# Performance work log

Measured on AMD Instinct MI355X. Metric: run time of the kernel, lower is better.

## Reference

```python
"""Hybrid streaming encoder trunk (Hymba-style parallel head groups): one inference step for two request groups.

Every one of the DEPTH layers computes
  h  = RMSNorm(x);  p = h @ w_in            (one combined projection; columns split between two head groups)
  yA = RWKV-7 time mixing on p[..., :A_COLS]  (8 heads x 64: token shift, decay / in-context-rate / gate LoRAs,
       generalized delta-rule state S_t = S_{t-1}(diag(w_t) - kk^T (a*kk)) + v k^T, per-head groupnorm, bonus, gate)
  yB = mLSTM matrix memory on p[..., A_COLS:] (4 heads x 128: causal conv4 + SiLU on q/k, exponential input gate,
       sigmoid forget gate, running-max stabiliser, chunkwise-parallel form, per-head RMSNorm, sigmoid output gate)
  x  = x + concat(yA, yB) @ w_out
  x  = x + (SiLU(dwconv3_causal(h2 @ W_act)) * (h2 @ W_gate)) @ w_down,  h2 = RMSNorm(x)
then one final RMSNorm.  16 learned meta tokens are prepended to group (i) streams and dropped from y_prompt.
All mixers are forward recurrences / causal convolutions, so every frame reads only itself and earlier frames.

Inputs : x_prompt (BATCH, SEQ, D_MODEL), x_sample (DEC_BATCH, DEC_SEQ, D_MODEL),
         state_rwkv_shift (DEPTH, DEC_BATCH, A_COLS), state_rwkv_wkv (DEPTH, DEC_BATCH, A_HEADS, A_HEAD_DIM, A_HEAD_DIM),
         state_mlstm_conv (DEPTH, DEC_BATCH, B_CONV-1, 2*B_WIDTH), state_mlstm_C (DEPTH, DEC_BATCH, B_HEADS, B_HEAD_DIM, B_HEAD_DIM),
         state_mlstm_n (DEPTH, DEC_BATCH, B_HEADS, B_HEAD_DIM), state_mlstm_m (DEPTH, DEC_BATCH, B_HEADS),
         state_ffn_conv (DEPTH, DEC_BATCH, FFN_CONV-1, D_FF), then the weights.
Returns (y_prompt (BATCH, SEQ, D_MODEL), y_sample (DEC_BATCH, DEC_SEQ, D_MODEL),
         p_rwkv_shift, p_rwkv_wkv, p_mlstm_conv, p_mlstm_C, p_mlstm_n, p_mlstm_m, p_ffn_conv   [leading (DEPTH, BATCH)],
         s_rwkv_shift, s_rwkv_wkv, s_mlstm_conv, s_mlstm_C, s_mlstm_n, s_mlstm_m, s_ffn_conv   [leading (DEPTH, DEC_BATCH)])
each in the layout of the matching state input.
"""
import jax, jax.numpy as jnp
from jax import lax

D_MODEL = 1024
BATCH = 4
SEQ = 4096
DEPTH = 2
DEC_BATCH = 16
DEC_SEQ = 16

CHUNK = 64
N_META = 16
A_HEADS = 8
A_HEAD_DIM = 64
A_WIDTH = A_HEADS * A_HEAD_DIM
A_DECAY_LORA = 64
A_AAA_LORA = 64
A_GATE_LORA = 128
A_COLS = 3 * A_WIDTH + A_DECAY_LORA + A_AAA_LORA + A_GATE_LORA
B_HEADS = 4
B_HEAD_DIM = 128
B_WIDTH = B_HEADS * B_HEAD_DIM
B_CONV = 4
B_COLS = 4 * B_WIDTH + 2 * B_HEADS
D_MIX = A_WIDTH + B_WIDTH
D_IN = A_COLS + B_COLS
D_FF = 2816
FFN_CONV = 3
RMS_EPS = 1e-6
GN_EPS = 64e-5


def rmsnorm(x, g):
    xf = x.astype(jnp.float32)
    y = xf * lax.rsqrt(jnp.mean(xf * xf, axis=-1, keepdims=True) + RMS_EPS)
    return (y * g.astype(jnp.float32)).astype(x.dtype)


def causal_dwconv(x, buf, w, b):
    """Causal depthwise conv over positions. x (B,T,C), buf (B,K-1,C) previous rows, w (K,C) taps (last = current)."""
    K = w.shape[0]
    T = x.shape[1]
    xp = jnp.concatenate([buf.astype(x.dtype), x], axis=1)
    y = sum(w[j] * xp[:, j:j + T] for j in range(K)) + b
    return y, xp[:, T:]


def rwkv7_mix(p, shift_prev, S0, mu, w0, w2, a0, a2, g2, k_k, k_a, r_k, ln_w, ln_b):
    """RWKV-7 time mixing. p (B,T,A_COLS); shift_prev (B,A_COLS); S0 (B,H,dv,dk)."""
    Bn, T, _ = p.shape
    prev = jnp.concatenate([shift_prev[:, None].astype(p.dtype), p[:, :-1]], axis=1)
    pm = (p + (prev - p) * mu).astype(jnp.float32)
    i1, i2, i3 = A_WIDTH, 2 * A_WIDTH, 3 * A_WIDTH
    i4, i5 = i3 + A_DECAY_LORA, i3 + A_DECAY_LORA + A_AAA_LORA
    r, k, v = pm[..., :i1], pm[..., i1:i2], pm[..., i2:i3]
    wl, al, gl = pm[..., i3:i4], pm[..., i4:i5], pm[..., i5:]
    w = -jax.nn.softplus(-(w0 + jnp.tanh(wl) @ w2)) - 0.5
    decay = jnp.exp(-jnp.exp(w))
    a = jax.nn.sigmoid(a0 + al @ a2)
    g = jax.nn.sigmoid(gl) @ g2
    hd = lambda t: t.reshape(Bn, T, A_HEADS, A_HEAD_DIM)
    r, k, v, decay, a = hd(r), hd(k), hd(v), hd(decay), hd(a)
    kk = k * k_k.reshape(A_HEADS, A_HEAD_DIM)
    kk = kk * lax.rsqrt(jnp.sum(kk * kk, axis=-1, keepdims=True) + 1e-12)
    k = k * (1.0 + (a - 1.0) * k_a.reshape(A_HEADS, A_HEAD_DIM))

    def step(S, inp):
        r_t, k_t, v_t, w_t, kk_t, a_t = inp
        sa = jnp.einsum('bhvk,bhk->bhv', S, -kk_t)
        S = (S * w_t[:, :, None, :] + sa[..., None] * (kk_t * a_t)[:, :, None, :]
             + v_t[..., None] * k_t[:, :, None, :])
        return S, jnp.einsum('bhvk,bhk->bhv', S, r_t)

    xs = tuple(jnp.moveaxis(t, 1, 0) for t in (r, k, v, decay, kk, a))
    S_new, y = lax.scan(step, S0.astype(jnp.float32), xs)
    y = jnp.moveaxis(y, 0, 1)
    mean = jnp.mean(y, axis=-1, keepdims=True)
    var = jnp.mean(jnp.square(y - mean), axis=-1, keepdims=True)
    y = ((y - mean) * lax.rsqrt(var + GN_EPS)).reshape(Bn, T, A_WIDTH) * ln_w + ln_b
    bonus = jnp.sum(r * k * r_k.reshape(A_HEADS, A_HEAD_DIM), axis=-1, keepdims=True) * v
    y = (y + bonus.reshape(Bn, T, A_WIDTH)) * g
    return y, p[:, -1], S_new


def mlstm_block(state, blk):
    """One block of the chunkwise-parallel stabilised mLSTM (exact per-token result).
    state: C (B,H,dk,dv), n (B,H,dk), m (B,H); blk: q,k,v (B,H,L,d), log i, log f (B,H,L)."""
    C, n, m = state
    q, k, v, li, lf = blk
    L = q.shape[2]
    b = jnp.cumsum(lf, axis=-1)
    causal = jnp.tril(jnp.ones((L, L), dtype=bool))
    Dm = jnp.where(causal, b[..., :, None] - b[..., None, :] + li[..., None, :], -jnp.inf)
    inter = b + m[..., None]
    mt = jnp.maximum(inter, jnp.max(Dm, axis=-1))
    wi = jnp.exp(Dm - mt[..., None])
    wo = jnp.exp(inter - mt)
    s = jnp.einsum('bhtd,bhjd->bhtj', q, k) * wi
    num = wo[..., None] * jnp.einsum('bhtd,bhde->bhte', q, C) + jnp.einsum('bhtj,bhje->bhte', s, v)
    den = wo * jnp.einsum('bhtd,bhd->bht', q, n) + jnp.sum(s, axis=-1)
    h = num / jnp.maximum(jnp.abs(den), jnp.exp(-mt))[..., None]
    m_new = mt[..., -1]
    ws = jnp.exp(b[..., -1:] - b + li - m_new[..., None])
    dec = jnp.exp(b[..., -1] + m - m_new)
    C_new = dec[..., None, None] * C + jnp.einsum('bhj,bhjd,bhje->bhde', ws, k, v)
    n_new = dec[..., None] * n + jnp.einsum('bhj,bhjd->bhd', ws, k)
    return (C_new, n_new, m_new), h


def mlstm_seq(state, q, k, v, li, lf, lead):
    """Leading block of `lead` rows, then whole CHUNK-row blocks."""
    Bn, H, T, d = q.shape
    state, h0 = mlstm_block(state, (q[:, :, :lead], k[:, :, :lead], v[:, :, :lead], li[:, :, :lead], lf[:, :, :lead]))
    rest = T - lead
    if rest == 0:
        return state, h0
    nb = rest // CHUNK

    def blocks(t):
        t = t[:, :, lead:]
        t = t.reshape(t.shape[:2] + (nb, CHUNK) + t.shape[3:])
        return jnp.moveaxis(t, 2, 0)

    state, hs = lax.scan(mlstm_block, state, (blocks(q), blocks(k), blocks(v), blocks(li), blocks(lf)))
    hs = jnp.moveaxis(hs, 0, 2).reshape(Bn, H, rest, d)
    return state, jnp.concatenate([h0, hs], axis=2)


def mlstm_mix(p, conv_buf, C0, n0, m0, conv_w, conv_b, i_bias, f_bias, hn_w, lead):
    """mLSTM head group. p (B,T,B_COLS)."""
    Bn, T, _ = p.shape
    qk, conv_new = causal_dwconv(p[..., :2 * B_WIDTH], conv_buf, conv_w, conv_b)
    qk = jax.nn.silu(qk.astype(jnp.float32))
    pf = p.astype(jnp.float32)
    v = pf[..., 2 * B_WIDTH:3 * B_WIDTH]
    o = pf[..., 3 * B_WIDTH:4 * B_WIDTH]
    gates = pf[..., 4 * B_WIDTH:]
    li = gates[..., :B_HEADS] + i_bias
    lf = jax.nn.log_sigmoid(gates[..., B_HEADS:] + f_bias)
    hd = lambda t: jnp.moveaxis(t.reshape(Bn, T, B_HEADS, B_HEAD_DIM), 2, 1)
    q = hd(qk[..., :B_WIDTH])
    k = hd(qk[..., B_WIDTH:]) * (B_HEAD_DIM ** -0.5)
    v = hd(v)
    li, lf = jnp.moveaxis(li, 2, 1), jnp.moveaxis(lf, 2, 1)
    (C, n, m), h = mlstm_seq((C0.astype(jnp.float32), n0.astype(jnp.float32), m0.astype(jnp.float32)),
                             q, k, v, li, lf, lead)
    h = jnp.moveaxis(h, 1, 2)
    h = h * lax.rsqrt(jnp.mean(h * h, axis=-1, keepdims=True) + RMS_EPS)
    h = h.reshape(Bn, T, B_WIDTH) * hn_w * jax.nn.sigmoid(o)
    return h, conv_new, C, n, m


def layer(x, st, w, lead):
    shift0, S0, bconv0, C0, n0, m0, fconv0 = st
    (norm_mix, w_in, a_mu, a_w0, a_w2, a_a0, a_a2, a_g2, a_k_k, a_k_a, a_r_k, a_ln_w, a_ln_b,
     b_conv_w, b_conv_b, b_i_bias, b_f_bias, b_hn_w, w_out, norm_ffn, w_up, ffn_conv_w, ffn_conv_b, w_down) = w
    h = rmsnorm(x, norm_mix)
    p = h @ w_in
    ya, shift1, S1 = rwkv7_mix(p[..., :A_COLS], shift0, S0, a_mu, a_w0, a_w2, a_a0, a_a2, a_g2,
                               a_k_k, a_k_a, a_r_k, a_ln_w, a_ln_b)
    yb, bconv1, C1, n1, m1 = mlstm_mix(p[..., A_COLS:], bconv0, C0, n0, m0, b_conv_w, b_conv_b,
                                       b_i_bias, b_f_bias, b_hn_w, lead)
    x = x + jnp.concatenate([ya, yb], axis=-1).astype(x.dtype) @ w_out
    h2 = rmsnorm(x, norm_ffn)
    ug = h2 @ w_up
    u, fconv1 = causal_dwconv(ug[..., :D_FF], fconv0, ffn_conv_w, ffn_conv_b)
    x = x + (jax.nn.silu(u) * ug[..., D_FF:]) @ w_down
    return x, (shift1, S1, bconv1, C1, n1, m1, fconv1)


def zero_states(b, dtype):
    f32 = jnp.float32
    return (jnp.zeros((b, A_COLS), dtype), jnp.zeros((b, A_HEADS, A_HEAD_DIM, A_HEAD_DIM), f32),
            jnp.zeros((b, B_CONV - 1, 2 * B_WIDTH), dtype), jnp.zeros((b, B_HEADS, B_HEAD_DIM, B_HEAD_DIM), f32),
            jnp.zeros((b, B_HEADS, B_HEAD_DIM), f32), jnp.zeros((b, B_HEADS), f32),
            jnp.zeros((b, FFN_CONV - 1, D_FF), dtype))


def trunk(x, states, layer_weights, lead):
    outs = []
    for l in range(DEPTH):
        st = zero_states(x.shape[0], x.dtype) if states is None else tuple(s[l] for s in states)
        x, new_st = layer(x, st, tuple(t[l] for t in layer_weights), lead)
        outs.append(new_st)
    return x, tuple(jnp.stack([o[i] for o in outs]) for i in range(7))


def setup_inputs(seed: int = 0) -> dict:
    key = jax.random.key(seed)
    ks = iter(jax.random.split(key, 40))
    nrm = lambda shape, s=1.0: s * jax.random.normal(next(ks), shape, jnp.float32)
    uni = lambda shape, lo, hi: jax.random.uniform(next(ks), shape, jnp.float32, lo, hi)
    L = DEPTH
    return {
        "x_prompt": nrm((BATCH, SEQ, D_MODEL)),
        "x_sample": nrm((DEC_BATCH, DEC_SEQ, D_MODEL)),
        "state_rwkv_shift": nrm((L, DEC_BATCH, A_COLS)),
        "state_rwkv_wkv": nrm((L, DEC_BATCH, A_HEADS, A_HEAD_DIM, A_HEAD_DIM), 0.3),
        "state_mlstm_conv": nrm((L, DEC_BATCH, B_CONV - 1, 2 * B_WIDTH)),
        "state_mlstm_C": nrm((L, DEC_BATCH, B_HEADS, B_HEAD_DIM, B_HEAD_DIM), 0.1),
        "state_mlstm_n": nrm((L, DEC_BATCH, B_HEADS, B_HEAD_DIM), 0.3),
        "state_mlstm_m": nrm((L, DEC_BATCH, B_HEADS), 1.0),
        "state_ffn_conv": nrm((L, DEC_BATCH, FFN_CONV - 1, D_FF)),
        "meta_tokens": nrm((N_META, D_MODEL)),
        "norm_mix": 1.0 + nrm((L, D_MODEL), 0.02),
        "w_in": nrm((L, D_MODEL, D_IN), D_MODEL ** -0.5),
        "a_mu": uni((L, A_COLS), 0.0, 1.0),
        "a_w0": uni((L, A_WIDTH), -6.0, -1.0),
        "a_w2": nrm((L, A_DECAY_LORA, A_WIDTH), 0.1),
        "a_a0": nrm((L, A_WIDTH), 0.5),
        "a_a2": nrm((L, A_AAA_LORA, A_WIDTH), A_AAA_LORA ** -0.5),
        "a_g2": nrm((L, A_GATE_LORA, A_WIDTH), A_GATE_LORA ** -0.5),
        "a_k_k": 0.85 + nrm((L, A_WIDTH), 0.05),
        "a_k_a": 1.0 + nrm((L, A_WIDTH), 0.05),
        "a_r_k": nrm((L, A_WIDTH), 0.1),
        "a_ln_w": 1.0 + nrm((L, A_WIDTH), 0.02),
        "a_ln_b": nrm((L, A_WIDTH), 0.02),
        "b_conv_w": nrm((L, B_CONV, 2 * B_WIDTH), B_CONV ** -0.5),
        "b_conv_b": nrm((L, 2 * B_WIDTH), 0.02),
        "b_i_bias": nrm((L, B_HEADS), 0.1),
        "b_f_bias": 3.0 + nrm((L, B_HEADS), 0.5),
        "b_hn_w": 1.0 + nrm((L, B_WIDTH), 0.02),
        "w_out": nrm((L, D_MIX, D_MODEL), D_MIX ** -0.5),
        "norm_ffn": 1.0 + nrm((L, D_MODEL), 0.02),
        "w_up": nrm((L, D_MODEL, 2 * D_FF), D_MODEL ** -0.5),
        "ffn_conv_w": nrm((L, FFN_CONV, D_FF), FFN_CONV ** -0.5),
        "ffn_conv_b": nrm((L, D_FF), 0.02),
        "w_down": nrm((L, D_FF, D_MODEL), D_FF ** -0.5),
        "norm_final": 1.0 + nrm((D_MODEL,), 0.02),
    }


def reference(x_prompt, x_sample, state_rwkv_shift, state_rwkv_wkv, state_mlstm_conv, state_mlstm_C,
              state_mlstm_n, state_mlstm_m, state_ffn_conv, meta_tokens, norm_mix, w_in, a_mu, a_w0, a_w2,
              a_a0, a_a2, a_g2, a_k_k, a_k_a, a_r_k, a_ln_w, a_ln_b, b_conv_w, b_conv_b, b_i_bias, b_f_bias,
              b_hn_w, w_out, norm_ffn, w_up, ffn_conv_w, ffn_conv_b, w_down, norm_final):
    layer_weights = (norm_mix, w_in, a_mu, a_w0, a_w2, a_a0, a_a2, a_g2, a_k_k, a_k_a, a_r_k, a_ln_w, a_ln_b,
                     b_conv_w, b_conv_b, b_i_bias, b_f_bias, b_hn_w, w_out, norm_ffn, w_up, ffn_conv_w,
                     ffn_conv_b, w_down)
    meta = jnp.broadcast_to(meta_tokens[None].astype(x_prompt.dtype), (x_prompt.shape[0], N_META, D_MODEL))
    xp = jnp.concatenate([meta, x_prompt], axis=1)
    hp, (p_rwkv_shift, p_rwkv_wkv, p_mlstm_conv, p_mlstm_C, p_mlstm_n, p_mlstm_m, p_ffn_conv) = trunk(
        xp, None, layer_weights, N_META)
    y_prompt = rmsnorm(hp, norm_final)[:, N_META:]
    states = (state_rwkv_shift, state_rwkv_wkv, state_mlstm_conv, state_mlstm_C, state_mlstm_n,
              state_mlstm_m, state_ffn_conv)
    hs, (s_rwkv_shift, s_rwkv_wkv, s_mlstm_conv, s_mlstm_C, s_mlstm_n, s_mlstm_m, s_ffn_conv) = trunk(
        x_sample, states, layer_weights, x_sample.shape[1])
    y_sample = rmsnorm(hs, norm_final)
    return (y_prompt, y_sample,
            p_rwkv_shift, p_rwkv_wkv, p_mlstm_conv, p_mlstm_C, p_mlstm_n, p_mlstm_m, p_ffn_conv,
            s_rwkv_shift, s_rwkv_wkv, s_mlstm_conv, s_mlstm_C, s_mlstm_n, s_mlstm_m, s_ffn_conv)
```

## Files before the change

kernel.hip:

```cpp
#define PROBE_SYNC 0
#define PROBE_MIXA 0
#define PROBE_MIXC 0
#define PROBE_GEMM 0
#define PROBE_ML 0
#define PROBE_PRO 0
#define PROBE_OUT 0
#define PROBE_DOWN 0
#define PROBE_FIX 0
#define PROBE_P1 0
#define PROBE_P3 0
#define PROBE_SCAN 0
#include <hip/hip_runtime.h>
#include <hip/hip_cooperative_groups.h>
#include <cstdio>
#include <cstdint>
namespace cg = cooperative_groups;

#define LAS __attribute__((address_space(3)))
#define GAS __attribute__((address_space(1)))
typedef unsigned short bf16_t;
typedef short bf16x8 __attribute__((ext_vector_type(8)));
typedef float f32x4 __attribute__((ext_vector_type(4)));
typedef unsigned u32x4 __attribute__((ext_vector_type(4)));
typedef unsigned u32x2 __attribute__((ext_vector_type(2)));
// ... 28 lines not shown
constexpr size_t WS_WUP = WS_WOUT + 2 * (size_t)DM * DM * 2;
constexpr size_t WS_WDN = WS_WUP + 2 * (size_t)2 * DFF * DM * 2;
constexpr size_t WS_XB0 = WS_WDN + 2 * (size_t)2 * DM * HFF * 2;
constexpr size_t WS_BIG = WS_XB0 + (size_t)MPAD * DM * 2;
constexpr size_t WS_AUX = WS_BIG + (size_t)MPAD * PLD * 2;
constexpr size_t WS_XB1 = WS_AUX;
constexpr size_t WS_END = WS_AUX + (size_t)2208 * 16384 + (size_t)8 * 1024 * 1024;
static_assert(WS_END <= 268435456, "workspace");
constexpr size_t WS_SLAB_OUT = WS_AUX + (size_t)MPAD * DM * 2;
static_assert(WS_SLAB_OUT + (size_t)8 * 4 * 65536 * 4 <= 268435456, "slab_out");
constexpr size_t WS_BONUS = WS_AUX + (((size_t)2208 * 16384 + (size_t)208 * 33536 + 255) / 256) * 256;
static_assert(WS_BONUS + (size_t)2208 * 64 * 4 <= WS_END, "bonus scalars fit in AUX");

struct Params {
  const float* in[35];
  float* out;
  unsigned char* ws;
  int ph_lo, ph_hi;
};

typedef const GAS float* gcf_t;
struct Ctx { GAS float* out; GAS unsigned char* ws; const gcf_t GAS* in; int wv; int bid; int nblk; int pad_; };

__device__ __forceinline__ int opaque_tid(int wv) { unsigned z = 0u; asm volatile("" : "+v"(z)); int t = (wv << 6) | (int)__builtin_amdgcn_mbcnt_hi(~0u, __builtin_amdgcn_mbcnt_lo(~0u, z)); asm volatile("" : "+v"(t)); return t; }
__device__ __forceinline__ Ctx opaque_ctx(Ctx c) { asm volatile("" : "+s"(c.out), "+s"(c.ws), "+s"(c.in), "+s"(c.wv), "+s"(c.bid), "+s"(c.nblk)); return c; }

typedef float f32x2_t __attribute__((ext_vector_type(2)));
typedef __bf16 bf16x2_t __attribute__((ext_vector_type(2)));
__device__ __forceinline__ unsigned pk2(float lo, float hi) { const f32x2_t v = {lo, hi}; const bf16x2_t b = __builtin_convertvector(v, bf16x2_t); return __builtin_bit_cast(unsigned, b); }
__device__ __forceinline__ unsigned f2bf(float f) { return pk2(f, 0.f) & 0xffffu; }
__device__ __forceinline__ float bf2f(unsigned b) { return __builtin_bit_cast(float, b << 16); }
__device__ __forceinline__ float bflo(unsigned w) { return __builtin_bit_cast(float, w << 16); }
__device__ __forceinline__ float bfhi(unsigned w) { return __builtin_bit_cast(float, w & 0xffff0000u); }
__device__ __forceinline__ float wave_sum(float v) {
#pragma unroll
  for (int o = 1; o < 64; o <<= 1) v += __shfl_xor(v, o);
  return v;
}
__device__ __forceinline__ float sigmoidf_(float x) { return __builtin_amdgcn_rcpf(1.f + __expf(-x)); }
__device__ __forceinline__ float siluf_(float x) { return x * __builtin_amdgcn_rcpf(1.f + __expf(-x)); }
__device__ __forceinline__ float softplusf_(float x) { return fmaxf(x, 0.f) + __logf(1.f + __expf(-fabsf(x))); }
__device__ __forceinline__ void load8(const GAS bf16_t* p, float* o) {
  const u32x4 w = *(const GAS u32x4*)p;
  o[0] = bflo(w.x); o[1] = bfhi(w.x); o[2] = bflo(w.y); o[3] = bfhi(w.y); o[4] = bflo(w.z); o[5] = bfhi(w.z); o[6] = bflo(w.w); o[7] = bfhi(w.w);
}
__device__ __forceinline__ float row_rstd(const GAS float* ss4, int row) { const f32x4 p = *(const GAS f32x4*)(ss4 + (size_t)row * 4); return rsqrtf((((p[0] + p[1]) + p[2]) + p[3]) * (1.f / DM) + RMS_EPS); }
__device__ __forceinline__ GAS float* xrow_ptr(GAS float* out, GAS float* xmeta, int r) { return r < R_META ? out + (size_t)r * DM : xmeta + (size_t)(r - R_META) * DM; }

namespace pg8 {
constexpr int BM = 256, BK = 64, HALF = 128, HTB = HALF * BK * 2, STAGE_BYTES = 8 * HTB, NXCD = 8, WGM = 8;
__host__ __device__ __forceinline__ int lds_byte(int r, int c) { const int st = (r >> 4) * 2 + (c >> 5), rr = r & 15, cc = c & 31, ob = rr * 64 + cc * 2; return st * 1024 + (ob ^ (((ob >> 9) & 1) << 5)); }
__host__ __device__ __forceinline__ void stage_rc(int b, int& R, int& C) { const int st = b / 1024, sb = b % 1024, swz = sb ^ (((sb >> 9) & 1) << 5); R = (st >> 1) * 16 + swz / 64; C = (st & 1) * 32 + (swz % 64) / 2; }
__host__ __device__ __forceinline__ int perm32(int rho) { const int n = rho >> 4, i = rho & 15; return 8 * (i >> 2) + 4 * n + (i & 3); }
struct Unit { int pm, pn, kofs, nt, slice; };
struct Gemm { const bf16_t* A; const bf16_t* Bt; int M, N, K, lda; };
struct StaticOrder {
  int nM, nN, nwg, G, c, ntf;
  __device__ void init(int M, int N, int K, int G_, int c_) { nM = M / BM; nN = N / BM; nwg = nM * nN; G = G_; c = c_; ntf = K / BK; }
  __device__ bool next(int i, Unit& u) const {
    const long L = (long)i * G + c; if (L >= nwg) return false;
    int wgid = (int)L; { const int q = nwg / NXCD, r = nwg % NXCD, xcd = wgid % NXCD, off = wgid / NXCD; wgid = (xcd < r ? xcd * (q + 1) : r * (q + 1) + (xcd - r) * q) + off; }
    const int nig = WGM * nN, gid = wgid / nig, fm = gid * WGM, gsz = (nM - fm) < WGM ? (nM - fm) : WGM;
    u.pm = fm + ((wgid % nig) % gsz); u.pn = (wgid % nig) / gsz; u.kofs = 0; u.nt = ntf; u.slice = 0; return true;
  }
  __device__ __forceinline__ void a_ready(const Unit&) const {}
};
struct WaitOrder : StaticOrder {
  unsigned* flag; unsigned need; int wv;
  __device__ __forceinline__ void a_ready(const Unit& u) const {
    if (u.pm < 64) return;
    if (wv == 0) {
// ... 37 lines not shown
#define PG8_STAGE(bufoff, gbase, voff) do { _Pragma("unroll") for (int _i = 0; _i < 2; ++_i) \
    __builtin_amdgcn_global_load_lds((const unsigned*)((const char*)(gbase) + (voff)[_i]), (LAS unsigned*)(lds + (bufoff) + ldsw + _i * 8192), 16, 0, 0); } while (0)
#define PG8_LDA(dst, b, h) do { _Pragma("unroll") for (int m = 0; m < 4; ++m) _Pragma("unroll") for (int k = 0; k < 2; ++k) dst[m][k] = *(const LAS bf16x8*)(lds + PG8_SA(b, h) + aoff + m * 2048 + k * 1024); } while (0)
#define PG8_LDB(dst, b, h) do { _Pragma("unroll") for (int n = 0; n < 2; ++n) _Pragma("unroll") for (int k = 0; k < 2; ++k) dst[n][k] = *(const LAS bf16x8*)(lds + PG8_SB(b, h) + boff + n * 2048 + k * 1024); } while (0)
#define PG8_MMA(ai, bj, At, Bt) do { __builtin_amdgcn_s_setprio(1); _Pragma("unroll") for (int m = 0; m < 4; ++m) _Pragma("unroll") for (int n = 0; n < 2; ++n) _Pragma("unroll") for (int k = 0; k < 2; ++k) \
    acc[ai][bj][m][n] = __builtin_amdgcn_mfma_f32_16x16x32_bf16(Bt[n][k], At[m][k], acc[ai][bj][m][n], 0, 0, 0); __builtin_amdgcn_s_setprio(0); } while (0)
#define PG8_WAIT_V(n) asm volatile("s_waitcnt vmcnt(" #n ")" ::: "memory")
#define PG8_WAIT_L(n) asm volatile("s_waitcnt lgkmcnt(" #n ")" ::: "memory")
#define PG8_BAR __builtin_amdgcn_s_barrier()
#define PG8_SCHED __builtin_amdgcn_sched_barrier(0)
  Unit cur, nxt; int ui = 0;
  if (!S.next(0, cur)) return;
  f32x4 acc[2][2][4][2];
#pragma unroll
  for (int a = 0; a < 2; ++a)
#pragma unroll
    for (int b = 0; b < 2; ++b)
#pragma unroll
      for (int m = 0; m < 4; ++m)
#pragma unroll
        for (int n = 0; n < 2; ++n) acc[a][b][m][n] = (f32x4){0.f, 0.f, 0.f, 0.f};
  bf16x8 At[4][2], B0[2][2], B1[2][2];
  const char* cA = (const char*)g.A + (size_t)cur.pm * tstepA + cur.kofs; const char* cB = (const char*)g.Bt + (size_t)cur.pn * tstepB + cur.kofs;
  S.a_ready(cur);
  PG8_STAGE(PG8_SB(0, 0), cB, voffB); PG8_STAGE(PG8_SB(0, 1), cB + hstepB, voffB); PG8_STAGE(PG8_SA(0, 0), cA, voffA); PG8_STAGE(PG8_SA(0, 1), cA + hstepA, voffA);
  if (wr == 1) PG8_BAR;
  PG8_WAIT_V(2); PG8_BAR;
  PG8_STAGE(PG8_SB(1, 0), cB + kstep, voffB); PG8_STAGE(PG8_SA(1, 0), cA + kstep, voffA); PG8_STAGE(PG8_SB(1, 1), cB + hstepB + kstep, voffB);
  PG8_WAIT_V(6); PG8_BAR;
  for (;;) {
    const bool has_next = S.next(ui + 1, nxt);
    const char* nA = has_next ? (const char*)g.A + (size_t)nxt.pm * tstepA + nxt.kofs : cA; const char* nB = has_next ? (const char*)g.Bt + (size_t)nxt.pn * tstepB + nxt.kofs : cB;
    const int nt = cur.nt;
    for (int t = 0; t < nt; t += 2) {
      const bool last = (t == nt - 2);
      if (last && has_next) S.a_ready(nxt);
      const char* a1 = cA + (size_t)(t + 1) * kstep;
      const char* a2 = last ? nA : cA + (size_t)(t + 2) * kstep; const char* b2 = last ? nB : cB + (size_t)(t + 2) * kstep;
      const char* a3 = a2 + kstep; const char* b3 = b2 + kstep;
      PG8_LDB(B0, 0, 0); PG8_LDB(B1, 0, 1); PG8_SCHED; PG8_LDA(At, 0, 0); PG8_STAGE(PG8_SA(1, 1), a1 + hstepA, voffA);
      PG8_WAIT_V(8); PG8_WAIT_L(0); PG8_BAR; PG8_MMA(0, 0, At, B0); PG8_MMA(0, 1, At, B1); PG8_BAR; PG8_SCHED;
      PG8_LDA(At, 0, 1); PG8_STAGE(PG8_SB(0, 0), b2, voffB); PG8_STAGE(PG8_SB(0, 1), b2 + hstepB, voffB); PG8_STAGE(PG8_SA(0, 0), a2, voffA);
      PG8_WAIT_V(8); PG8_WAIT_L(0); PG8_BAR; PG8_MMA(1, 0, At, B0); PG8_MMA(1, 1, At, B1); PG8_BAR; PG8_SCHED;
      PG8_LDB(B0, 1, 0); PG8_LDB(B1, 1, 1); PG8_SCHED; PG8_LDA(At, 1, 0); PG8_STAGE(PG8_SA(0, 1), a2 + hstepA, voffA);
      PG8_WAIT_V(8); PG8_WAIT_L(0); PG8_BAR; PG8_MMA(0, 0, At, B0); PG8_MMA(0, 1, At, B1); PG8_BAR; PG8_SCHED;
      PG8_LDA(At, 1, 1); PG8_STAGE(PG8_SB(1, 0), b3, voffB); PG8_STAGE(PG8_SB(1, 1), b3 + hstepB, voffB); PG8_STAGE(PG8_SA(1, 0), a3, voffA);
      PG8_WAIT_V(8); PG8_WAIT_L(0); PG8_BAR; PG8_MMA(1, 0, At, B0); PG8_MMA(1, 1, At, B1); PG8_BAR; PG8_SCHED;
    }
    if constexpr (ALIGN_EPI) { if (wr == 0) PG8_BAR; }
    E(acc, cur, wr, wc, fr, fq);
    if (!has_next) break;
#pragma unroll
    for (int a = 0; a < 2; ++a)
#pragma unroll
      for (int b = 0; b < 2; ++b)
#pragma unroll
        for (int m = 0; m < 4; ++m)
#pragma unroll
          for (int n = 0; n < 2; ++n) acc[a][b][m][n] = (f32x4){0.f, 0.f, 0.f, 0.f};
    cur = nxt; cA = nA; cB = nB; ++ui;
    if constexpr (ALIGN_EPI) { if (wr == 1) PG8_BAR; }
  }
  PG8_WAIT_V(0);
  if constexpr (!ALIGN_EPI) { if (wr == 0) PG8_BAR; }
  PG8_BAR;
#undef PG8_SA
#undef PG8_SB
#undef PG8_STAGE
#undef PG8_LDA
#undef PG8_LDB
#undef PG8_MMA
#undef PG8_WAIT_V
#undef PG8_WAIT_L
#undef PG8_BAR
#undef PG8_SCHED
}

struct EpiScaleBf16 {
  static constexpr bool PERM = true;
  GAS bf16_t* O; int ldo; int ncols; const GAS float* ss;
  __device__ __forceinline__ void operator()(const f32x4 (&acc)[2][2][4][2], const Unit& u, int wr, int wc, int fr, int fq) const {
    const int row0 = u.pm * BM + wr * 64 + fr, col0 = u.pn * BM + wc * 32 + 8 * fq;
#pragma unroll
    for (int ai = 0; ai < 2; ++ai)
#pragma unroll
      for (int m = 0; m < 4; ++m) {
        const int row = row0 + ai * HALF + m * 16;
        const float rs = row_rstd(ss, row);
        GAS bf16_t* rowp = O + (size_t)row * ldo + col0;
#pragma unroll
        for (int bj = 0; bj < 2; ++bj) {
          if (col0 + bj * HALF < ncols) {
            const f32x4 v0 = acc[ai][bj][m][0] * rs, v1 = acc[ai][bj][m][1] * rs;
            u32x4 w; w.x = cvt_pk_bf16(v0[0], v0[1]); w.y = cvt_pk_bf16(v0[2], v0[3]); w.z = cvt_pk_bf16(v1[0], v1[1]); w.w = cvt_pk_bf16(v1[2], v1[3]);
            *(GAS u32x4*)(rowp + bj * HALF) = w;
          }
        }
      }
  }
};
struct EpiRes {
  static constexpr bool PERM = true;
  const GAS bf16_t* Xin; GAS bf16_t* Xout; GAS float* ssn; int write_ss; GAS float* slab; int nsl; LAS float* red;
  __device__ __forceinline__ void operator()(const f32x4 (&acc)[2][2][4][2], const Unit& u, int wr, int wc, int fr, int fq) const {
    if (write_ss < 0) return;
    if (u.slice) {
      GAS float* sb = slab + ((size_t)(((u.pm - 64) * 4 + u.pn) * nsl + (u.slice - 1)) * 256 + wr * 64 + fr) * 256 + wc * 32 + 8 * fq;
#pragma unroll
      for (int ai = 0; ai < 2; ++ai)
#pragma unroll
        for (int m = 0; m < 4; ++m)
#pragma unroll
          for (int bj = 0; bj < 2; ++bj)
#pragma unroll
            for (int n = 0; n < 2; ++n) *(GAS f32x4*)(sb + (size_t)(ai * HALF + m * 16) * 256 + bj * HALF + n * 4) = acc[ai][bj][m][n];
      return;
    }
    const int row0 = u.pm * BM + wr * 64 + fr, col0 = u.pn * BM + wc * 32 + 8 * fq;
#pragma unroll
    for (int ai = 0; ai < 2; ++ai)
#pragma unroll
      for (int m = 0; m < 4; ++m) {
        const int row = row0 + ai * HALF + m * 16;
        const size_t ro = (size_t)row * DM + col0;
        float sq = 0.f;
#pragma unroll
        for (int bj = 0; bj < 2; ++bj) {
          const u32x4 xi = *(const GAS u32x4*)(Xin + ro + bj * HALF);
          const f32x4 x0 = (f32x4){__builtin_bit_cast(float, xi.x << 16), __builtin_bit_cast(float, xi.x & 0xffff0000u), __builtin_bit_cast(float, xi.y << 16), __builtin_bit_cast(float, xi.y & 0xffff0000u)} + acc[ai][bj][m][0];
          const f32x4 x1 = (f32x4){__builtin_bit_cast(float, xi.z << 16), __builtin_bit_cast(float, xi.z & 0xffff0000u), __builtin_bit_cast(float, xi.w << 16), __builtin_bit_cast(float, xi.w & 0xffff0000u)} + acc[ai][bj][m][1];
          u32x4 w; w.x = cvt_pk_bf16(x0[0], x0[1]); w.y = cvt_pk_bf16(x0[2], x0[3]); w.z = cvt_pk_bf16(x1[0], x1[1]); w.w = cvt_pk_bf16(x1[2], x1[3]);
          *(GAS u32x4*)(Xout + ro + bj * HALF) = w;
          sq += x0[0] * x0[0] + x0[1] * x0[1] + x0[2] * x0[2] + x0[3] * x0[3] + x1[0] * x1[0] + x1[1] * x1[1] + x1[2] * x1[2] + x1[3] * x1[3];
        }
        if (write_ss) {
          sq += __shfl_xor(sq, 16); sq += __shfl_xor(sq, 32);
          if (fq == 0) red[(ai * HALF + wr * 64 + m * 16 + fr) * 4 + wc] = sq;
        }
      }
    if (write_ss) {
      asm volatile("s_waitcnt lgkmcnt(0)" ::: "memory"); __builtin_amdgcn_s_barrier(); asm volatile("" ::: "memory");
      const int t2 = wr * 256 + wc * 64 + fq * 16 + fr;
      if (t2 < 256) { const f32x4 q = *(const LAS f32x4*)(red + t2 * 4); ssn[(size_t)(u.pm * BM + t2) * 4 + u.pn] = ((q[0] + q[1]) + q[2]) + q[3]; }
    }
  }
};
constexpr size_t FS_G = (size_t)MPAD * DFF;
constexpr size_t FS_UH = FS_G, FS_UD = FS_UH + (size_t)256 * 2 * DFF, FS_GD = FS_UD + (size_t)256 * 2 * DFF, FS_US = FS_GD + (size_t)256 * 2 * DFF, FS_GS = FS_US + (size_t)512 * DFF;
static_assert((FS_GS + (size_t)512 * DFF) * 2 <= (size_t)MPAD * PLD * 2, "FFN side buffers fit in BIG");
__device__ __forceinline__ float dpp_prev(float prv, float cur, int sh) {
  const int pr = __builtin_bit_cast(int, prv), cu = __builtin_bit_cast(int, cur);
  int r;
  if (sh == 1) { const int o = __builtin_amdgcn_update_dpp(0, pr, 0x121, 0xf, 0xf, false); r = __builtin_amdgcn_update_dpp(o, cu, 0x111, 0xf, 0xf, false); }
  else { const int o = __builtin_amdgcn_update_dpp(0, pr, 0x122, 0xf, 0xf, false); r = __builtin_amdgcn_update_dpp(o, cu, 0x112, 0xf, 0xf, false); }
  return __builtin_bit_cast(float, r);
}
struct EpiUpConv {
  static constexpr bool PERM = true;
  GAS bf16_t* G; const GAS float* ss; const GAS float* cw; const GAS float* cb;
  __device__ __forceinline__ void operator()(const f32x4 (&acc)[2][2][4][2], const Unit& u, int wr, int wc, int fr, int fq) const {
    const int row0 = u.pm * BM + wr * 64 + fr, ff0 = u.pn * 128 + wc * 32 + 8 * fq;
    const bool spec = u.pm >= 64;
    f32x4 w0[2], w1[2], w2[2], bb[2];
#pragma unroll
    for (int n = 0; n < 2; ++n) { w0[n] = *(const GAS f32x4*)(cw + ff0 + 4 * n); w1[n] = *(const GAS f32x4*)(cw + DFF + ff0 + 4 * n); w2[n] = *(const GAS f32x4*)(cw + 2 * DFF + ff0 + 4 * n); bb[n] = *(const GAS f32x4*)(cb + ff0 + 4 * n); }
#pragma unroll
    for (int ai = 0; ai < 2; ++ai) {
      f32x4 prv[2] = {(f32x4){0.f, 0.f, 0.f, 0.f}, (f32x4){0.f, 0.f, 0.f, 0.f}};
      const int stripe = u.pm * 4 + ai * 2 + wr;
#pragma unroll
      for (int m = 0; m < 4; ++m) {
        const int row = row0 + ai * HALF + m * 16;
        const float rs = row_rstd(ss, row);
        f32x4 cur[2], gt[2], o[2];
#pragma unroll
        for (int n = 0; n < 2; ++n) {
          cur[n] = acc[ai][0][m][n] * rs; gt[n] = acc[ai][1][m][n] * rs;
#pragma unroll
          for (int uu = 0; uu < 4; ++uu) {
            const float p1 = dpp_prev(prv[n][uu], cur[n][uu], 1), p2 = dpp_prev(prv[n][uu], cur[n][uu], 2);
            const float val = w0[n][uu] * p2 + w1[n][uu] * p1 + w2[n][uu] * cur[n][uu] + bb[n][uu];
            o[n][uu] = val * __builtin_amdgcn_rcpf(1.f + __expf(-val)) * gt[n][uu];
          }
          prv[n] = cur[n];
        }
        u32x4 w; w.x = cvt_pk_bf16(o[0][0], o[0][1]); w.y = cvt_pk_bf16(o[0][2], o[0][3]); w.z = cvt_pk_bf16(o[1][0], o[1][1]); w.w = cvt_pk_bf16(o[1][2], o[1][3]);
        *(GAS u32x4*)(G + (size_t)row * DFF + ff0) = w;
        const bool needu = spec || (m == 0 && fr < 2) || (m == 3 && fr >= 14);
        if (needu) {
          u32x4 wu; wu.x = cvt_pk_bf16(cur[0][0], cur[0][1]); wu.y = cvt_pk_bf16(cur[0][2], cur[0][3]); wu.z = cvt_pk_bf16(cur[1][0], cur[1][1]); wu.w = cvt_pk_bf16(cur[1][2], cur[1][3]);
          u32x4 wg; wg.x = cvt_pk_bf16(gt[0][0], gt[0][1]); wg.y = cvt_pk_bf16(gt[0][2], gt[0][3]); wg.z = cvt_pk_bf16(gt[1][0], gt[1][1]); wg.w = cvt_pk_bf16(gt[1][2], gt[1][3]);
          if (spec) { *(GAS u32x4*)(G + FS_US + (size_t)(row - R_SAMP) * DFF + ff0) = wu; *(GAS u32x4*)(G + FS_GS + (size_t)(row - R_SAMP) * DFF + ff0) = wg; }
          else if (m == 0) { *(GAS u32x4*)(G + FS_UD + ((size_t)stripe * 2 + fr) * DFF + ff0) = wu; *(GAS u32x4*)(G + FS_GD + ((size_t)stripe * 2 + fr) * DFF + ff0) = wg; }
          else *(GAS u32x4*)(G + FS_UH + ((size_t)stripe * 2 + (fr - 14)) * DFF + ff0) = wu;
        }
      }
    }
  }
};
}


#define XB_TMO      128
#define XB_XCNT(j)  (256  + 64 * (j))
#define XB_XSUB(j)  (1280 + 64 * (j))
#define XB_XGEN(j)  (2304 + 64 * (j))
// ... 4 lines not shown
__device__ __forceinline__ unsigned xb_ld(unsigned* p)              { return __hip_atomic_load(p, __ATOMIC_RELAXED, __HIP_MEMORY_SCOPE_AGENT); }
__device__ __forceinline__ unsigned xb_add(unsigned* p, unsigned v) { return __hip_atomic_fetch_add(p, v, __ATOMIC_RELAXED, __HIP_MEMORY_SCOPE_AGENT); }
__device__ __forceinline__ unsigned xb_xcc_id() { return (unsigned)__builtin_amdgcn_s_getreg((3 << 11) | 20) & 0xFu; }
#define XB_SPIN(cond, bar) do { unsigned _sp = 0; while (cond) { __builtin_amdgcn_s_sleep(1); \
    if ((++_sp & 255u) == 0u) { if (xb_ld(&(bar)[XB_TMO])) break; if (_sp > XB_SPIN_CAP) { atomicAdd(&(bar)[XB_TMO], 1u); break; } } } } while (0)
__device__ __forceinline__ void xcd_barrier_complete(unsigned* bar, unsigned x, unsigned& nloc, unsigned& nx) {
  const unsigned G = gridDim.x * gridDim.y * gridDim.z;
  unsigned sum, cnt, mine, sp = 0u;
  for (;;) {
    sum = 0u; cnt = 0u; mine = 0u;
#pragma unroll
    for (unsigned j = 0; j < 16; ++j) { const unsigned c = xb_ld(&bar[XB_XCNT(j)]); sum += c; cnt += (c > 0u) ? 1u : 0u; mine = (j == x) ? c : mine; }
    if (sum == G) break;
    __builtin_amdgcn_s_sleep(1);
    if ((++sp & 255u) == 0u) { if (xb_ld(&bar[XB_TMO])) break; if (sp > XB_SPIN_CAP) { atomicAdd(&bar[XB_TMO], 1u); break; } }
  }
  nloc = mine > 0u ? mine : 1u; nx = cnt > 0u ? cnt : 1u;
}
__device__ __forceinline__ void xcd_barrier(unsigned* bar, volatile LAS unsigned* st, bool tid0) {
  asm volatile("s_waitcnt vmcnt(0)" ::: "memory");
  __syncthreads();
  if (tid0) {
    __builtin_amdgcn_s_waitcnt(0);
    const unsigned x = xb_xcc_id();
    unsigned nloc = st[0], nx = st[1];
    if (nloc == 0u) { xcd_barrier_complete(bar, x, nloc, nx); st[0] = nloc; st[1] = nx; }
    const unsigned old = xb_add(&bar[XB_XSUB(x)], 1u);
    const unsigned gen = old / nloc;
    if (old + 1u == (gen + 1u) * nloc) {
      __builtin_amdgcn_fence(__ATOMIC_RELEASE, "agent");
      asm volatile("s_waitcnt vmcnt(0)" ::: "memory");
      const unsigned og = xb_add(&bar[XB_TOP], 1u);
      const unsigned tg = og / nx;
      if (og + 1u == (tg + 1u) * nx) xb_add(&bar[XB_TOPGEN], 1u);
      else XB_SPIN(xb_ld(&bar[XB_TOPGEN]) == tg, bar);
      __builtin_amdgcn_fence(__ATOMIC_ACQUIRE, "agent");
      xb_add(&bar[XB_XGEN(x)], 1u);
      asm volatile("s_waitcnt vmcnt(0)" ::: "memory");
    } else {
      XB_SPIN(xb_ld(&bar[XB_XGEN(x)]) == gen, bar);
      __builtin_amdgcn_fence(__ATOMIC_ACQUIRE, "agent");
      asm volatile("s_waitcnt vmcnt(0)" ::: "memory");
    }
  }
  __syncthreads();
}

__device__ __forceinline__ void transpose_item(const GAS float* W, int N, int k0, int n0, int nvalid, const GAS float* scale, GAS bf16_t* WT, int ldt, int dst_row0, int dst_k0, LAS float* scr, int lane) {
  {
    const int n4 = 4 * (lane & 7);
    f32x4 v[8];
#pragma unroll
    for (int i = 0; i < 8; ++i) {
      const int kk = (lane >> 3) + 8 * i;
      v[i] = (n0 + n4 < nvalid) ? *(const GAS f32x4*)(W + (size_t)(k0 + kk) * N + n0 + n4) : (f32x4){0.f, 0.f, 0.f, 0.f};
    }
#pragma unroll
    for (int i = 0; i < 8; ++i) {
      const int kk = (lane >> 3) + 8 * i;
      const float sc = scale ? scale[k0 + kk] : 1.f;
      scr[kk * 33 + n4] = v[i][0] * sc; scr[kk * 33 + n4 + 1] = v[i][1] * sc; scr[kk * 33 + n4 + 2] = v[i][2] * sc; scr[kk * 33 + n4 + 3] = v[i][3] * sc;
    }
  }
  asm volatile("s_waitcnt lgkmcnt(0)" ::: "memory");
  const int c = lane & 7;
#pragma unroll
  for (int j = 0; j < 4; ++j) {
    const int n = (lane >> 3) + 8 * j; const LAS float* s = scr + (8 * c) * 33 + n;
    u32x4 o; o.x = pk2(s[0 * 33], s[1 * 33]); o.y = pk2(s[2 * 33], s[3 * 33]); o.z = pk2(s[4 * 33], s[5 * 33]); o.w = pk2(s[6 * 33], s[7 * 33]);
    *(GAS u32x4*)(WT + (size_t)(dst_row0 + n) * ldt + dst_k0 + 8 * c) = o;
  }
  asm volatile("s_waitcnt lgkmcnt(0)" ::: "memory");
}

constexpr int WI_IN = 16 * 128, WI_OUT = 16 * 32, WI_UP = 16 * 176, WI_DN = 44 * 32, WI_L = WI_IN + WI_OUT + WI_UP + WI_DN;
__device__ __forceinline__ void convert_weights(const GAS float* w_in, const GAS float* nmix, const GAS float* w_out, const GAS float* w_up, const GAS float* nffn, const GAS float* w_dn,
                                                GAS unsigned char* ws, int l, int r_lo, int r_hi, int widx, int nw, LAS float* scr, int lane) {
  for (int r0 = r_lo + widx; r0 < r_hi; r0 += nw) {
    int r = r0;
    if (r < WI_IN) {
      const int kb = r / 128, nb = r % 128;
      transpose_item(w_in + (size_t)l * DM * DIN, DIN, kb * 64, nb * 32, DIN, nmix + l * DM, (GAS bf16_t*)(ws + WS_WIN) + (size_t)l * NINP * DM, DM, nb * 32, kb * 64, scr, lane);
      continue; }
    r -= WI_IN;
    if (r < WI_OUT) {
      const int kb = r / 32, nb = r % 32;
      transpose_item(w_out + (size_t)l * DM * DM, DM, kb * 64, nb * 32, DM, nullptr, (GAS bf16_t*)(ws + WS_WOUT) + (size_t)l * DM * DM, DM, nb * 32, kb * 64, scr, lane);
      continue; }
    r -= WI_OUT;
    if (r < WI_UP) {
      const int kb = r / 176, nb = r % 176;
      const int drow = nb * 32, pn = drow >> 8, j = drow & 255;
      const int src = (j < 128) ? (128 * pn + j) : (DFF + 128 * pn + (j - 128));
      transpose_item(w_up + (size_t)l * DM * 2 * DFF, 2 * DFF, kb * 64, src, 2 * DFF, nffn + l * DM, (GAS bf16_t*)(ws + WS_WUP) + (size_t)l * 2 * DFF * DM, DM, drow, kb * 64, scr, lane);
      continue; }
    r -= WI_UP;
    {
      const int kb = r / 32, nb = r % 32;
      transpose_item(w_dn + (size_t)l * DFF * DM, DM, kb * 64, nb * 32, DM, nullptr, (GAS bf16_t*)(ws + WS_WDN) + (size_t)l * DM * DFF, DFF, nb * 32, kb * 64, scr, lane);
    }
  }
}

__device__ __forceinline__ void phase_prologue(const Params& p, LAS unsigned char* lds) {
  const int tid = threadIdx.x, lane = tid & 63, wave = tid >> 6;
  const int gw = blockIdx.x * 8 + wave, NGW = gridDim.x * 8;
  LAS float* scr = (LAS float*)(lds + wave * 16384);
  unsigned char* ws = p.ws;
  convert_weights((const GAS float*)p.in[11], (const GAS float*)p.in[10], (const GAS float*)p.in[28], (const GAS float*)p.in[30], (const GAS float*)p.in[29], (const GAS float*)p.in[33], (GAS unsigned char*)ws, 0, 0, WI_IN + WI_OUT + WI_UP, gw, NGW, scr, lane);
  {
    bf16_t* lo = (bf16_t*)(ws + WS_LORA);
    for (int idx = blockIdx.x * 512 + tid; idx < DEPTH * AH * 16384; idx += gridDim.x * 512) {
      const int l = idx / (AH * 16384), h = (idx / 16384) % AH, e = idx % 16384;
      float v;
      if (e < 4096) v = p.in[14][((size_t)l * 64 + (e & 63)) * AW + h * 64 + (e >> 6)];
      else if (e < 8192) v = p.in[16][((size_t)l * 64 + (e & 63)) * AW + h * 64 + ((e - 4096) >> 6)];
      else v = p.in[17][((size_t)l * 128 + ((e - 8192) & 127)) * AW + h * 64 + ((e - 8192) >> 7)];
      lo[idx] = (bf16_t)f2bf(v);
    }
  }
  {
    bf16_t* zr = (bf16_t*)(ws + WS_ZROW); bf16_t* shb = (bf16_t*)(ws + WS_SHIFTB);
    for (int idx = blockIdx.x * 512 + tid; idx < 4096 + DEPTH * SBN * ACOLS; idx += gridDim.x * 512) {
      if (idx < 4096) zr[idx] = 0; else shb[idx - 4096] = (bf16_t)f2bf(p.in[2][idx - 4096]);
    }
    bf16_t* cvb = (bf16_t*)(ws + WS_CONVB);
    for (int idx = blockIdx.x * 512 + tid; idx < DEPTH * SBN * 3 * 1024; idx += gridDim.x * 512) cvb[idx] = (bf16_t)f2bf(p.in[4][idx]);
  }
  float* ss = (float*)(ws + WS_SS);
  bf16_t* Xb0 = (bf16_t*)(ws + WS_XB0);
  for (int r = gw; r < MPAD; r += NGW) {
    const float* src = nullptr;
    if (r < R_SAMP) src = p.in[0] + (size_t)r * DM;
    else if (r < R_META) src = p.in[1] + (size_t)(r - R_SAMP) * DM;
    else if (r < R_TOT) src = p.in[9] + (size_t)((r - R_META) & 15) * DM;
    float s = 0.f;
#pragma unroll
    for (int j = 0; j < 4; ++j) {
      f32x4 v = src ? *(const GAS f32x4*)((const GAS float*)src + 256 * j + 4 * lane) : (f32x4){0.f, 0.f, 0.f, 0.f};
      u32x2 w; w.x = pk2(v[0], v[1]); w.y = pk2(v[2], v[3]);
      *(GAS u32x2*)((GAS bf16_t*)Xb0 + (size_t)r * DM + 256 * j + 4 * lane) = w;
      s += v[0] * v[0] + v[1] * v[1] + v[2] * v[2] + v[3] * v[3];
    }
    s = wave_sum(s);
    if (lane == 0) *(GAS f32x4*)((GAS float*)ss + (size_t)r * 4) = (f32x4){s, 0.f, 0.f, 0.f};
  }
}

constexpr int RW_NPROMPT = NB * AH * 65, RW_NITEMS = RW_NPROMPT + SBN * AH;
constexpr int LDB = 72;
constexpr int ARRB = 64 * LDB * 2;
constexpr int LDF = 68;
constexpr int LDT = 65;
constexpr int L_R1 = 0;
constexpr int L_R2 = L_R1 + 8 * ARRB;
constexpr int L_R3 = L_R2 + 4 * ARRB;
constexpr int L_R4 = L_R3 + 2 * 64 * LDF * 4;
constexpr int L_R5 = L_R4 + ARRB;
constexpr int L_RWEND = L_R5 + (8 * 64 + 64 + 64) * 4;
static_assert(2 * 64 * LDT * 4 <= 2 * 64 * LDF * 4, "Tf + Zf fit in R3");
static_assert(L_RWEND <= 163840, "rwkv LDS");

__device__ __forceinline__ void rw_decode(int item, int& seq, int& h, int& chunk) {
  if (item < RW_NPROMPT) { chunk = item % 65; const int sh = item / 65; h = sh & 7; seq = sh >> 3; }
  else { const int r = item - RW_NPROMPT; chunk = 0; h = r & 7; seq = NB + (r >> 3); }
}
__device__ __forceinline__ int rw_row(int seq, int chunk, int t) {
  if (seq < NB) return chunk == 0 ? (R_META + 16 * seq + t) : (SEQ * seq + 64 * (chunk - 1) + t);
  return R_SAMP + 16 * (seq - NB) + t;
}
__device__ __forceinline__ bf16x8 ldfrag(const LAS bf16_t* p) { return *(const LAS bf16x8*)p; }
__device__ __forceinline__ bf16x8 ldfrag(const GAS bf16_t* p) { return *(const GAS bf16x8*)p; }
template <int K, class PX, class PY>
__device__ __forceinline__ f32x4 mma_nt(PX X, int ldx, PY Y, int ldy, int lane, f32x4 acc) {
  const int r = lane & 15, q = lane >> 4;
#pragma unroll
  for (int s = 0; s < K / 32; ++s) {
    const bf16x8 xb = ldfrag(X + r * ldx + 32 * s + 8 * q);
    const bf16x8 ya = ldfrag(Y + r * ldy + 32 * s + 8 * q);
    acc = __builtin_amdgcn_mfma_f32_16x16x32_bf16(ya, xb, acc, 0, 0, 0);
  }
  return acc;
}
template <int K, bool SWX, bool SWY, class PX, class PY>
__device__ __forceinline__ f32x4 mma_sw(PX X, int ldx, int xt, PY Y, int ldy, int yt, int lane, f32x4 acc) {
  const int r = lane & 15, q = lane >> 4;
// ... 55 lines not shown
  }
  const int t2 = tid >> 3, hc0 = h * 64 + 8 * (tid & 7);
  if (t2 < ntok) {
    const GAS bf16_t* rb = P + (size_t)rw_row(seq, chunk, t2) * PLD; const GAS bf16_t* pb = rw_prev_row(p, l, seq, chunk, t2);
#pragma unroll
    for (int part = 0; part < 3; ++part) { pf.rc[part] = *(const u32x4*)(rb + part * 512 + hc0); pf.rp[part] = *(const u32x4*)(pb + part * 512 + hc0); }
  } else {
#pragma unroll
    for (int part = 0; part < 3; ++part) { pf.rc[part] = z; pf.rp[part] = z; }
  }
}
__device__ __forceinline__ void unpack8(const u32x4 w, float* o) { o[0] = bflo(w.x); o[1] = bfhi(w.x); o[2] = bflo(w.y); o[3] = bfhi(w.y); o[4] = bflo(w.z); o[5] = bfhi(w.z); o[6] = bflo(w.w); o[7] = bfhi(w.w); }

typedef short s16x4_t __attribute__((ext_vector_type(4)));
__device__ __forceinline__ bf16x8 ldfrag_tr(const LAS bf16_t* ARR, int ct, int s, int lane) {
  const int g = lane >> 4, i = lane & 15;
  const LAS bf16_t* p = ARR + (32 * s + 8 * g + (i >> 2)) * LDB + 16 * ct + 4 * (i & 3);
  const s16x4_t lo = __builtin_amdgcn_ds_read_tr16_b64_v4i16((LAS s16x4_t*)p), hi = __builtin_amdgcn_ds_read_tr16_b64_v4i16((LAS s16x4_t*)(p + 4 * LDB));
  u32x4 w; w.x = __builtin_bit_cast(u32x2, lo).x; w.y = __builtin_bit_cast(u32x2, lo).y; w.z = __builtin_bit_cast(u32x2, hi).x; w.w = __builtin_bit_cast(u32x2, hi).y;
  return __builtin_bit_cast(bf16x8, w);
}
template <bool TX, bool TY>
__device__ __forceinline__ f32x4 mma_tt(const LAS bf16_t* X, int xt, const LAS bf16_t* Y, int yt, int lane, f32x4 acc) {
  const int r = lane & 15, q = lane >> 4;
#pragma unroll
  for (int s = 0; s < 2; ++s) {
    const bf16x8 xb = TX ? ldfrag_tr(X, xt, s, lane) : ldfrag(X + (16 * xt + r) * LDB + 32 * s + 8 * q);
    const bf16x8 ya = TY ? ldfrag_tr(Y, yt, s, lane) : ldfrag(Y + (16 * yt + r) * LDB + 32 * s + 8 * q);
    acc = __builtin_amdgcn_mfma_f32_16x16x32_bf16(ya, xb, acc, 0, 0, 0);
  }
  return acc;
}

constexpr int L_PRM = L_RWEND;
static_assert(L_PRM + 640 * 4 <= 163824, "rwkv params LDS");

template <int MODE>
__device__ __forceinline__ void rwkv_phase(const Ctx p, int l, LAS unsigned char* lds, int rep) {
  const int tid0 = opaque_tid(p.wv);
  const int h = p.bid & 7, slot = p.bid >> 3, nslot = p.nblk >> 3;
  constexpr int LIST = MODE;
  constexpr int NK = MODE == 0 ? NB * 65 + SBN : NB * 3 + SBN;
  LAS bf16_t* A_row = (LAS bf16_t*)(lds + L_R1);            LAS bf16_t* B_row = A_row + 64 * LDB;  LAS bf16_t* K_row = B_row + 64 * LDB;  LAS bf16_t* R_row = K_row + 64 * LDB;
  LAS bf16_t* AT = R_row + 64 * LDB;  LAS bf16_t* VT = AT + 64 * LDB;  LAS bf16_t* BCT = VT + 64 * LDB;  LAS bf16_t* KCT = BCT + 64 * LDB;
  static_assert(MODE == 0, "only the state pass is kept up to date (token-major operand arrays + transposed reads); the output side is rwkv_phase_lite");
  LAS bf16_t* WT = AT; LAS bf16_t* X1T = B_row; LAS bf16_t* UT = K_row;
  LAS bf16_t* V_row = VT; LAS bf16_t* BC_row = BCT; LAS bf16_t* KC_row = KCT;
  LAS bf16_t* XW = (LAS bf16_t*)(lds + L_R2); LAS bf16_t* XA = XW + 64 * LDB; LAS bf16_t* XG = XA + 64 * LDB;
  LAS bf16_t* Aak = (LAS bf16_t*)(lds + L_R2); LAS bf16_t* Arb = Aak + 64 * LDB; LAS bf16_t* Ark = Arb + 64 * LDB; LAS bf16_t* Tb = Ark + 64 * LDB;
  LAS float* F0 = (LAS float*)(lds + L_R3); LAS float* F1 = F0 + 64 * LDF;
  LAS float* Tf = (LAS float*)(lds + L_R3); LAS float* Zf = Tf + 64 * LDT;
  LAS bf16_t* Gb = (LAS bf16_t*)(lds + L_R4);
  LAS float* segsum = (LAS float*)(lds + L_R5); LAS float* cumC = segsum + 512; LAS float* bonS = cumC + 64;
  LAS float* prm = (LAS float*)(lds + L_PRM);
  constexpr int LDG = 136;
  const GAS bf16_t* P = (const GAS bf16_t*)(p.ws + WS_BIG);

  if (tid0 < 192) prm[tid0] = p.in[12][(size_t)l * ACOLS + (tid0 >> 6) * 512 + h * 64 + (tid0 & 63)];
  else if (tid0 < 256) {
    const int c = tid0 - 192, hc = l * AW + h * 64 + c;
    prm[192 + c] = p.in[13][hc]; prm[256 + c] = p.in[15][hc]; prm[320 + c] = p.in[18][hc]; prm[384 + c] = p.in[19][hc]; prm[448 + c] = p.in[20][hc];
    prm[512 + c] = p.in[21][hc]; prm[576 + c] = p.in[22][hc];
  }
  float muL[8];
  { const GAS float* mu = p.in[12] + (size_t)l * ACOLS + 1536 + 8 * (MODE == 1 ? (tid0 & 31) : (tid0 & 15));
#pragma unroll
    for (int i = 0; i < 8; ++i) muL[i] = mu[i]; }
  const GAS bf16_t* w2T = (const GAS bf16_t*)(p.ws + WS_LORA) + ((size_t)l * AH + h) * 16384;
  const GAS bf16_t* a2T = w2T + 4096; const GAS bf16_t* g2T = w2T + 8192;

  const bool bal = (MODE == 0) && (nslot == 32);
  int xk = -1;
  if (bal && slot < 26 && (p.bid % 13) >= 9) { int rank = 0; for (int s2 = 0; s2 < slot; ++s2) rank += ((h + 8 * s2) % 13) >= 9 ? 1 : 0; if (rank < 8) xk = 256 + rank; }
  const int nmine = bal ? (slot < 26 ? (xk >= 0 ? 9 : 8) : 10) : (MODE == 1 ? (NK - (nslot - 1 - slot) + nslot - 1) / nslot : (NK - slot + nslot - 1) / nslot);
#define RW_KTH(j) (MODE == 1 ? (nslot - 1 - slot) + (j) * nslot : bal ? ((j) < 8 ? (j) * 32 + slot : (slot < 26 ? xk : 264 + ((j) - 8) * 6 + (slot - 26))) : (slot + (j) * nslot))
  const int lane_h = tid0 & 63, fr = lane_h & 15, fq = lane_h >> 4, jt0_ = ((tid0 >> 6) & 1) * 2;
    bf16x8 fw[2][2], fa[2][2], fg[2][4];
#pragma unroll
    for (int jj = 0; jj < 2; ++jj) {
#pragma unroll
      for (int s = 0; s < 2; ++s) { fw[jj][s] = *(const bf16x8*)(w2T + (16 * (jt0_ + jj) + fr) * 64 + 32 * s + 8 * fq); fa[jj][s] = *(const bf16x8*)(a2T + (16 * (jt0_ + jj) + fr) * 64 + 32 * s + 8 * fq); }
      if (MODE == 1) {
#pragma unroll
        for (int s = 0; s < 4; ++s) fg[jj][s] = *(const bf16x8*)(g2T + (16 * (jt0_ + jj) + fr) * 128 + 32 * s + 8 * fq);
      }
    }
  RwPref pf;
  int jj = 0;
  if (jj < nmine * rep) rw_prefetch<MODE, LIST>(p, l, h, RW_KTH(jj % nmine), tid0, pf);
  __syncthreads();
#pragma unroll 1
  for (; jj < nmine * rep; ++jj) {
    const int k = RW_KTH(jj % nmine);
    int tid = tid0; asm volatile("" : "+v"(tid));
    const int lane = tid & 63, wave = tid >> 6, fr = lane & 15, fq = lane >> 4, t = tid >> 3, cg = tid & 7, c0 = 8 * cg, hc0 = h * 64 + c0;
    int seq, chunk, item; rw_item_ids<LIST>(h, k, seq, chunk, item);
    const bool samp = seq >= NB; const int sb = seq - NB;
    const int ntok = (chunk == 0) ? 16 : 64;
    const int it_ = wave >> 1, jt0_ = (wave & 1) * 2;
    const bool sto = (MODE == 0);
    {
      const int grp = MODE == 1 ? (tid & 31) : (tid & 15);
#pragma unroll
      for (int u = 0; u < (MODE == 1 ? 4 : 2); ++u) {
        const int tt = MODE == 1 ? ((tid >> 5) + 16 * u) : ((tid >> 4) + 32 * u);
        float cur[8], prv[8], o[8];
        unpack8(pf.lc[u], cur); unpack8(pf.lp[u], prv);
        const bool valid = tt < ntok;
#pragma unroll
        for (int i = 0; i < 8; ++i) {
          const float pm = cur[i] + (prv[i] - cur[i]) * muL[i];
          const float sg = __builtin_amdgcn_rcpf(1.f + __expf(grp < 8 ? -2.f * pm : -pm));
          o[i] = grp < 8 ? 2.f * sg - 1.f : (grp < 16 ? pm : sg);
          if (!valid) o[i] = 0.f;
        }
        u32x4 w; w.x = pk2(o[0], o[1]); w.y = pk2(o[2], o[3]); w.z = pk2(o[4], o[5]); w.w = pk2(o[6], o[7]);
        if (grp < 8) *(LAS u32x4*)(XW + tt * LDB + 8 * grp) = w;
        else if (grp < 16) *(LAS u32x4*)(XA + tt * LDB + 8 * (grp - 8)) = w;
        else if (MODE == 1) *(LAS u32x4*)(XG + tt * LDG + 8 * (grp - 16)) = w;
      }
    }
    __syncthreads();
    {
#pragma unroll
      for (int jj = 0; jj < 2; ++jj) {
        const int jt = jt0_ + jj;
        f32x4 aw = (f32x4){0.f, 0.f, 0.f, 0.f}, aa = aw;
#pragma unroll
        for (int s = 0; s < 2; ++s) {
          aw = __builtin_amdgcn_mfma_f32_16x16x32_bf16(fw[jj][s], ldfrag(XW + (16 * it_ + fr) * LDB + 32 * s + 8 * fq), aw, 0, 0, 0);
          aa = __builtin_amdgcn_mfma_f32_16x16x32_bf16(fa[jj][s], ldfrag(XA + (16 * it_ + fr) * LDB + 32 * s + 8 * fq), aa, 0, 0, 0);
        }
        *(LAS f32x4*)(F0 + (16 * it_ + fr) * LDF + 16 * jt + 4 * fq) = aw;
        *(LAS f32x4*)(F1 + (16 * it_ + fr) * LDF + 16 * jt + 4 * fq) = aa;
        if (MODE == 1) {
          f32x4 ag = (f32x4){0.f, 0.f, 0.f, 0.f};
#pragma unroll
          for (int s = 0; s < 4; ++s) ag = __builtin_amdgcn_mfma_f32_16x16x32_bf16(fg[jj][s], ldfrag(XG + (16 * it_ + fr) * LDG + 32 * s + 8 * fq), ag, 0, 0, 0);
          *(LAS u32x2*)(Gb + (16 * it_ + fr) * LDB + 16 * jt + 4 * fq) = pack4(ag);
        }
      }
    }
    __syncthreads();
    float rr[8], kb[8], k2[8], vv[8], lw[8], nk[8];
    {
      const bool valid = t < ntok;
      float kraw[8];
#pragma unroll
      for (int part = 0; part < 3; ++part) {
        float cur[8], prv[8];
        unpack8(pf.rc[part], cur); unpack8(pf.rp[part], prv);
#pragma unroll
        for (int i = 0; i < 8; ++i) { const float pm = cur[i] + (prv[i] - cur[i]) * prm[part * 64 + c0 + i]; if (part == 0) rr[i] = pm; else if (part == 1) kraw[i] = pm; else vv[i] = pm; }
      }
      const f32x4 dw0 = *(const LAS f32x4*)(F0 + t * LDF + c0), dw1 = *(const LAS f32x4*)(F0 + t * LDF + c0 + 4);
      const f32x4 da0 = *(const LAS f32x4*)(F1 + t * LDF + c0), da1 = *(const LAS f32x4*)(F1 + t * LDF + c0 + 4);
      float nrm = 0.f, bon = 0.f, av[8];
#pragma unroll
      for (int i = 0; i < 8; ++i) {
        const float dwv = i < 4 ? dw0[i & 3] : dw1[i & 3], dav = i < 4 ? da0[i & 3] : da1[i & 3];
        lw[i] = valid ? -0.60653065971263342f * sigmoidf_(prm[192 + c0 + i] + dwv) : 0.f;
        av[i] = sigmoidf_(prm[256 + c0 + i] + dav);
        nk[i] = kraw[i] * prm[320 + c0 + i];
        nrm += nk[i] * nk[i];
        k2[i] = kraw[i] * (1.f + (av[i] - 1.f) * prm[384 + c0 + i]);
        bon += rr[i] * k2[i] * prm[448 + c0 + i];
      }
      nrm += __shfl_xor(nrm, 1); nrm += __shfl_xor(nrm, 2); nrm += __shfl_xor(nrm, 4);
      bon += __shfl_xor(bon, 1); bon += __shfl_xor(bon, 2); bon += __shfl_xor(bon, 4);
      const float rn = rsqrtf(nrm + 1e-12f);
#pragma unroll
      for (int i = 0; i < 8; ++i) { nk[i] *= rn; kb[i] = nk[i] * av[i]; }
      if (MODE == 1 && cg == 0) bonS[t] = bon;
      if (MODE == 0 && cg == 0) ((GAS float*)(p.ws + WS_BONUS))[(size_t)item * 64 + t] = bon;
      *(LAS f32x4*)(F0 + t * LDF + c0) = (f32x4){lw[0], lw[1], lw[2], lw[3]};
      *(LAS f32x4*)(F0 + t * LDF + c0 + 4) = (f32x4){lw[4], lw[5], lw[6], lw[7]};
    }
    __syncthreads();
    {
      const int c = tid & 63, seg = tid >> 6;
      float s = 0.f;
#pragma unroll
      for (int i = 0; i < 8; ++i) { s += F0[(8 * seg + i) * LDF + c]; F0[(8 * seg + i) * LDF + c] = s; }
      segsum[seg * 64 + c] = s;
      __syncthreads();
      float off = 0.f;
      for (int s2 = 0; s2 < seg; ++s2) off += segsum[s2 * 64 + c];
#pragma unroll
      for (int i = 0; i < 8; ++i) F0[(8 * seg + i) * LDF + c] += off;
      if (seg == 7) cumC[c] = s + off;
    }
    __syncthreads();
    {
      const f32x4 cu0 = *(const LAS f32x4*)(F0 + t * LDF + c0), cu1 = *(const LAS f32x4*)(F0 + t * LDF + c0 + 4);
      float oa[8], ob[8], ok[8], orr[8], obc[8], okc[8];
#pragma unroll
      for (int i = 0; i < 8; ++i) {
        const float cu = i < 4 ? cu0[i & 3] : cu1[i & 3], cc = cumC[c0 + i];
        const float ec = __expf(cu), em1 = __expf(cu - lw[i]), ei = __expf(-cu), eC = __expf(cc - cu);
        oa[i] = -nk[i] * em1; ob[i] = kb[i] * ei; ok[i] = k2[i] * ei; orr[i] = rr[i] * ec; obc[i] = kb[i] * eC; okc[i] = k2[i] * eC;
      }
      u32x4 w;
      w.x = pk2(oa[0], oa[1]); w.y = pk2(oa[2], oa[3]); w.z = pk2(oa[4], oa[5]); w.w = pk2(oa[6], oa[7]); *(LAS u32x4*)(A_row + t * LDB + c0) = w;
      w.x = pk2(ob[0], ob[1]); w.y = pk2(ob[2], ob[3]); w.z = pk2(ob[4], ob[5]); w.w = pk2(ob[6], ob[7]); *(LAS u32x4*)(B_row + t * LDB + c0) = w;
      w.x = pk2(ok[0], ok[1]); w.y = pk2(ok[2], ok[3]); w.z = pk2(ok[4], ok[5]); w.w = pk2(ok[6], ok[7]); *(LAS u32x4*)(K_row + t * LDB + c0) = w;
      if (MODE == 1 || sto) { w.x = pk2(orr[0], orr[1]); w.y = pk2(orr[2], orr[3]); w.z = pk2(orr[4], orr[5]); w.w = pk2(orr[6], orr[7]); *(LAS u32x4*)(R_row + t * LDB + c0) = w; }
      w.x = pk2(vv[0], vv[1]); w.y = pk2(vv[2], vv[3]); w.z = pk2(vv[4], vv[5]); w.w = pk2(vv[6], vv[7]); *(LAS u32x4*)(V_row + t * LDB + c0) = w;
      w.x = pk2(obc[0], obc[1]); w.y = pk2(obc[2], obc[3]); w.z = pk2(obc[4], obc[5]); w.w = pk2(obc[6], obc[7]); *(LAS u32x4*)(BC_row + t * LDB + c0) = w;
      w.x = pk2(okc[0], okc[1]); w.y = pk2(okc[2], okc[3]); w.z = pk2(okc[4], okc[5]); w.w = pk2(okc[6], okc[7]); *(LAS u32x4*)(KC_row + t * LDB + c0) = w;
    }
    if (jj + 1 < nmine * rep) { int tidp = tid; asm volatile("" : "+v"(tidp)); rw_prefetch<MODE, LIST>(p, l, h, RW_KTH((jj + 1) % nmine), tidp, pf); }
    GAS bf16_t* MTg = (GAS bf16_t*)(p.ws + WS_AUX) + (size_t)item * 8192;
    u32x4 trec = (u32x4){0u, 0u, 0u, 0u};
    if (MODE == 1) trec = *(const GAS u32x4*)(rw_trec(p.ws, l, item) + t * 64 + c0);
    GAS bf16_t* Ng = MTg + 4096;
    __syncthreads();
    {
      const int it = wave >> 1, jt0 = (wave & 1) * 2;
#pragma unroll
      for (int jj = 0; jj < 2; ++jj) {
        const int jt = jt0 + jj, i = 16 * it + fr, j0 = 16 * jt + 4 * fq;
        f32x4 z = (f32x4){0.f, 0.f, 0.f, 0.f};
        f32x4 ab = z, ak = z;
        if (jt <= it) {
          if (MODE == 0) ab = mma_nt<64>(A_row + 16 * it * LDB, LDB, B_row + 16 * jt * LDB, LDB, lane, ab);
          ak = mma_nt<64>(A_row + 16 * it * LDB, LDB, K_row + 16 * jt * LDB, LDB, lane, ak);
        }
#pragma unroll
        for (int u = 0; u < 4; ++u) { if (j0 + u >= i) { ab[u] = 0.f; ak[u] = 0.f; } if (MODE == 0) Tf[i * LDT + j0 + u] = ab[u]; }
        *(LAS u32x2*)(Aak + i * LDB + j0) = pack4(ak);
        if (MODE == 1 || sto) {
          f32x4 rb = z, rk = z;
          if (jt <= it) {
            rb = mma_nt<64>(R_row + 16 * it * LDB, LDB, B_row + 16 * jt * LDB, LDB, lane, rb);
            rk = mma_nt<64>(R_row + 16 * it * LDB, LDB, K_row + 16 * jt * LDB, LDB, lane, rk);
          }
#pragma unroll
          for (int u = 0; u < 4; ++u) if (j0 + u > i) { rb[u] = 0.f; rk[u] = 0.f; }
          *(LAS u32x2*)(Arb + i * LDB + j0) = pack4(rb);
          *(LAS u32x2*)(Ark + i * LDB + j0) = pack4(rk);
        }
      }
    }
    if (MODE == 1) *(LAS u32x4*)(Tb + t * LDB + c0) = trec;
    __syncthreads();
    if (MODE == 0) {
    if (tid < 64) {
      const int b = tid >> 4, j = tid & 15; const LAS float* Ab = Tf + (16 * b) * LDT + 16 * b;
      float x[16];
#pragma unroll
      for (int i = 0; i < 16; ++i) {
        float s = (i == j) ? 1.f : 0.f;
#pragma unroll
        for (int m = 0; m < i; ++m) s += Ab[i * LDT + m] * x[m];
        x[i] = (i < j) ? 0.f : s;
      }
#pragma unroll
      for (int i = 0; i < 16; ++i) Tf[(16 * b + i) * LDT + 16 * b + j] = x[i];
    }
    __syncthreads();
    if (wave < 2) {
      const int r0 = 32 * wave + 16, cb = 32 * wave, lm = lane & 15, lk = lane >> 4;
      f32x4 z = (f32x4){0.f, 0.f, 0.f, 0.f};
#pragma unroll
      for (int ks = 0; ks < 4; ++ks) z = __builtin_amdgcn_mfma_f32_16x16x4f32(Tf[(r0 + lm) * LDT + cb + 4 * ks + lk], Tf[(cb + 4 * ks + lk) * LDT + cb + lm], z, 0, 0, 0);
#pragma unroll
      for (int r = 0; r < 4; ++r) Zf[(r0 + 4 * lk + r) * LDT + cb + lm] = z[r];
      asm volatile("s_waitcnt lgkmcnt(0)" ::: "memory");
      f32x4 o = (f32x4){0.f, 0.f, 0.f, 0.f};
#pragma unroll
      for (int ks = 0; ks < 4; ++ks) o = __builtin_amdgcn_mfma_f32_16x16x4f32(Tf[(r0 + lm) * LDT + r0 + 4 * ks + lk], Zf[(r0 + 4 * ks + lk) * LDT + cb + lm], o, 0, 0, 0);
#pragma unroll
      for (int r = 0; r < 4; ++r) Tf[(r0 + 4 * lk + r) * LDT + cb + lm] = o[r];
    }
    __syncthreads();
    if (wave < 4) {
      const int ti = wave >> 1, tj = wave & 1, lm = lane & 15, lk = lane >> 4;
      f32x4 z = (f32x4){0.f, 0.f, 0.f, 0.f};
#pragma unroll
      for (int ks = 0; ks < 8; ++ks) z = __builtin_amdgcn_mfma_f32_16x16x4f32(Tf[(32 + 16 * ti + lm) * LDT + 4 * ks + lk], Tf[(4 * ks + lk) * LDT + 16 * tj + lm], z, 0, 0, 0);
#pragma unroll
      for (int r = 0; r < 4; ++r) Zf[(32 + 16 * ti + 4 * lk + r) * LDT + 16 * tj + lm] = z[r];
    } else {
      const int w4 = tid - 256;
#pragma unroll
      for (int q = 0; q < 2; ++q) {
        const int idx = w4 + 256 * q;
        if (idx < 384) {
          const int row = idx < 256 ? (idx >> 3) : 32 + ((idx - 256) >> 2), ch = idx < 256 ? (idx & 7) : 4 + ((idx - 256) & 3);
          float o[8];
#pragma unroll
          for (int i = 0; i < 8; ++i) o[i] = Tf[row * LDT + 8 * ch + i];
          u32x4 w; w.x = pk2(o[0], o[1]); w.y = pk2(o[2], o[3]); w.z = pk2(o[4], o[5]); w.w = pk2(o[6], o[7]);
          *(LAS u32x4*)(Tb + row * LDB + 8 * ch) = w;
        }
      }
    }
    __syncthreads();
    if (wave < 4) {
      const int ti = wave >> 1, tj = wave & 1, lm = lane & 15, lk = lane >> 4;
      f32x4 o = (f32x4){0.f, 0.f, 0.f, 0.f};
#pragma unroll
      for (int ks = 0; ks < 8; ++ks) o = __builtin_amdgcn_mfma_f32_16x16x4f32(Tf[(32 + 16 * ti + lm) * LDT + 32 + 4 * ks + lk], Zf[(32 + 4 * ks + lk) * LDT + 16 * tj + lm], o, 0, 0, 0);
#pragma unroll
      for (int r = 0; r < 4; ++r) Tb[(32 + 16 * ti + 4 * lk + r) * LDB + 16 * tj + lm] = (bf16_t)f2bf(o[r]);
    }
    __syncthreads();
    }
    bf16x8 s0f[4][2];
    if (MODE == 1 && wave < 4) {
#pragma unroll
      for (int jt = 0; jt < 4; ++jt)
#pragma unroll
        for (int s = 0; s < 2; ++s) s0f[jt][s] = *(const bf16x8*)(Ng + (16 * jt + fr) * 64 + 32 * s + 8 * fq);
    }
    {
      const int it = wave >> 1, jt0 = (wave & 1) * 2;
#pragma unroll
      for (int jj = 0; jj < 2; ++jj) {
        const int jt = jt0 + jj, i = 16 * it + fr, j0 = 16 * jt + 4 * fq;
        f32x4 z = (f32x4){0.f, 0.f, 0.f, 0.f};
        const f32x4 wt = mma_tt<true, false>(A_row, it, Tb, jt, lane, z);
        const f32x4 x1 = mma_tt<true, false>(V_row, it, Aak, jt, lane, z);
        *(LAS u32x2*)(WT + i * LDB + j0) = pack4(wt);
        *(LAS u32x2*)(X1T + i * LDB + j0) = pack4(x1);
      }
    }
    __syncthreads();
    {
      const int it = wave >> 1, jt0 = (wave & 1) * 2;
#pragma unroll
      for (int jj = 0; jj < 2; ++jj) {
        const int jt = jt0 + jj, i = 16 * it + fr, j0 = 16 * jt + 4 * fq;
        const f32x4 ut = mma_nt<64>(X1T + 16 * it * LDB, LDB, Tb + 16 * jt * LDB, LDB, lane, (f32x4){0.f, 0.f, 0.f, 0.f});
        *(LAS u32x2*)(UT + i * LDB + j0) = pack4(ut);
      }
    }
    __syncthreads();
    if (MODE == 0) {
      const int it = wave >> 1, jt0 = (wave & 1) * 2;
      u32x2 recp[4][2];
#pragma unroll
      for (int a_ = 0; a_ < 4; ++a_) { recp[a_][0] = (u32x2){0u, 0u}; recp[a_][1] = (u32x2){0u, 0u}; }
#pragma unroll
      for (int jj = 0; jj < 2; ++jj) {
        const int jt = jt0 + jj, i = 16 * it + fr, j0 = 16 * jt + 4 * fq;
        f32x4 z = (f32x4){0.f, 0.f, 0.f, 0.f};
        f32x4 mt = mma_tt<true, false>(BC_row, it, WT, jt, lane, z);
#pragma unroll
        for (int u = 0; u < 4; ++u) if (j0 + u == i) mt[u] += __expf(cumC[i]);
        recp[0][jj] = pack4(mt);
        f32x4 nn = mma_tt<false, true>(UT, it, BC_row, jt, lane, z);
        nn = mma_tt<true, true>(V_row, it, KC_row, jt, lane, nn);
        recp[1][jj] = pack4(nn);
        if (sto) {
          f32x4 qh = mma_nt<64>(Arb + 16 * it * LDB, LDB, WT + 16 * jt * LDB, LDB, lane, z);
          const u32x2 rv = *(const LAS u32x2*)(R_row + i * LDB + j0);
          qh[0] += bflo(rv.x); qh[1] += bfhi(rv.x); qh[2] += bflo(rv.y); qh[3] += bfhi(rv.y);
          recp[2][jj] = pack4(qh);
          f32x4 yh = mma_nt<64>(Arb + 16 * it * LDB, LDB, UT + 16 * jt * LDB, LDB, lane, z);
          yh = mma_tt<false, true>(Ark, it, V_row, jt, lane, yh);
          recp[3][jj] = pack4(yh);
        }
      }
      {
        const int ro = (16 * it + fr) * 64 + 32 * (jt0 >> 1) + 8 * fq;
        GAS bf16_t* Qg = rw_qrec(p, l, seq, h, chunk);
        u32x4 w;
        w.x = recp[0][0].x; w.y = recp[0][0].y; w.z = recp[0][1].x; w.w = recp[0][1].y; *(GAS u32x4*)(MTg + ro) = w;
        w.x = recp[1][0].x; w.y = recp[1][0].y; w.z = recp[1][1].x; w.w = recp[1][1].y; *(GAS u32x4*)(Ng + ro) = w;
        if (sto) {
          w.x = recp[2][0].x; w.y = recp[2][0].y; w.z = recp[2][1].x; w.w = recp[2][1].y; *(GAS u32x4*)(Qg + ro) = w;
          w.x = recp[3][0].x; w.y = recp[3][0].y; w.z = recp[3][1].x; w.w = recp[3][1].y; *(GAS u32x4*)(Qg + 4096 + ro) = w;
        }
      }
      const bool lastc = samp ? true : (chunk == 64);
      if (h == 0 && lastc) {
        const int lastrow = samp ? (R_SAMP + 16 * sb + 15) : (SEQ * seq + SEQ - 1);
        GAS float* sh = p.out + (samp ? O_SSHIFT : O_PSHIFT) + ((size_t)l * (samp ? SBN : NB) + (samp ? sb : seq)) * ACOLS;
        for (int e = tid; e < ACOLS; e += 512) sh[e] = bf2f(P[(size_t)lastrow * PLD + e]);
      }
    } else {
      {
        const int it = wave >> 1, jt0 = (wave & 1) * 2;
#pragma unroll
        for (int jj = 0; jj < 2; ++jj) {
          const int jt = jt0 + jj, i = 16 * it + fr, j0 = 16 * jt + 4 * fq;
          f32x4 qh = mma_nt<64>(Arb + 16 * it * LDB, LDB, WT + 16 * jt * LDB, LDB, lane, (f32x4){0.f, 0.f, 0.f, 0.f});
          const u32x2 rv = *(const LAS u32x2*)(R_row + i * LDB + j0);
          qh[0] += bflo(rv.x); qh[1] += bfhi(rv.x); qh[2] += bflo(rv.y); qh[3] += bfhi(rv.y);
          *(LAS u32x2*)(R_row + i * LDB + j0) = pack4(qh);
        }
      }
      __syncthreads();
      LAS float* OUTf = F0;
      if (wave < 4) {
        const int it = wave, i = 16 * it + fr;
        f32x4 y[4];
        float s1 = 0.f, s2 = 0.f;
#pragma unroll
        for (int jt = 0; jt < 4; ++jt) {
          f32x4 a = (f32x4){0.f, 0.f, 0.f, 0.f};
#pragma unroll
          for (int s = 0; s < 2; ++s) a = __builtin_amdgcn_mfma_f32_16x16x32_bf16(s0f[jt][s], ldfrag(R_row + (16 * it + fr) * LDB + 32 * s + 8 * fq), a, 0, 0, 0);
          a = mma_nt<64>(Arb + 16 * it * LDB, LDB, UT + 16 * jt * LDB, LDB, lane, a);
          a = mma_sw<64, false, true>(Ark + 16 * it * LDB, LDB, it, VT + 16 * jt * LDB, LDB, jt, lane, a);
          y[jt] = a;
          s1 += a[0] + a[1] + a[2] + a[3];
        }
        s1 += __shfl_xor(s1, 16); s1 += __shfl_xor(s1, 32);
        const float mean = s1 * (1.f / 64.f);
#pragma unroll
        for (int jt = 0; jt < 4; ++jt) { y[jt] = y[jt] - mean; s2 += y[jt][0] * y[jt][0] + y[jt][1] * y[jt][1] + y[jt][2] * y[jt][2] + y[jt][3] * y[jt][3]; }
        s2 += __shfl_xor(s2, 16); s2 += __shfl_xor(s2, 32);
        const float rs = rsqrtf(s2 * (1.f / 64.f) + GN_EPS);
#pragma unroll
        for (int jt = 0; jt < 4; ++jt) *(LAS f32x4*)(OUTf + i * LDF + 16 * jt + 4 * fq) = y[jt] * rs;
      }
      __syncthreads();
      if (t < ntok) {
        const f32x4 y0 = *(const LAS f32x4*)(OUTf + t * LDF + c0), y1 = *(const LAS f32x4*)(OUTf + t * LDF + c0 + 4);
        const u32x4 gw = *(const LAS u32x4*)(Gb + t * LDB + c0);
        const float g[8] = {bflo(gw.x), bfhi(gw.x), bflo(gw.y), bfhi(gw.y), bflo(gw.z), bfhi(gw.z), bflo(gw.w), bfhi(gw.w)};
        const float bon = bonS[t];
        float o[8];
#pragma unroll
        for (int i = 0; i < 8; ++i) {
          const float yn = i < 4 ? y0[i & 3] : y1[i & 3];
          o[i] = (yn * prm[512 + c0 + i] + prm[576 + c0 + i] + bon * vv[i]) * g[i];
        }
        u32x4 w; w.x = pk2(o[0], o[1]); w.y = pk2(o[2], o[3]); w.z = pk2(o[4], o[5]); w.w = pk2(o[6], o[7]);
        *(GAS u32x4*)((GAS bf16_t*)p.out + (size_t)rw_row(seq, chunk, t) * DM + hc0) = w;
      }
    }
    __syncthreads();
  }
}

__device__ __forceinline__ void rwkv_phase_lite(const Ctx p, int l, LAS unsigned char* lds) {
  const int tid0 = opaque_tid(p.wv);
  const int h = p.bid & 7, slot = p.bid >> 3, nslot = p.nblk >> 3;
  constexpr int NK = NB * 65 + SBN;
  constexpr int LDG = 136;
  LAS bf16_t* XG = (LAS bf16_t*)(lds + L_R2) + 128 * LDB;
  LAS float* OUTl = (LAS float*)(lds + L_R3);
  LAS bf16_t* Gb = (LAS bf16_t*)(lds + L_R4);
  LAS float* prm = (LAS float*)(lds + L_PRM);
  if (tid0 < 64) prm[128 + tid0] = p.in[12][(size_t)l * ACOLS + 2 * 512 + h * 64 + tid0];
  else if (tid0 < 128) { const int c = tid0 - 64, hc = l * AW + h * 64 + c; prm[512 + c] = p.in[21][hc]; prm[576 + c] = p.in[22][hc]; }
  float muL[8];
  { const GAS float* mu = p.in[12] + (size_t)l * ACOLS + 1536 + 128 + 8 * (tid0 & 15);
#pragma unroll
    for (int i = 0; i < 8; ++i) muL[i] = mu[i]; }
  const GAS bf16_t* g2T = (const GAS bf16_t*)(p.ws + WS_LORA) + ((size_t)l * AH + h) * 16384 + 8192;
  const GAS bf16_t* P = (const GAS bf16_t*)(p.ws + WS_BIG);
  const GAS float* bonG = (const GAS float*)(p.ws + WS_BONUS);
  const int nmine = (NK - slot + nslot - 1) / nslot;
  u32x4 glc[2], glp[2], vc, vp; float bonp;
#define LITE_PREFETCH(kk, tidx) do { int seq_, chunk_, item_; rw_item_ids<0>(h, (kk), seq_, chunk_, item_); const int ntok_ = (chunk_ == 0) ? 16 : 64; const u32x4 z_ = (u32x4){0u, 0u, 0u, 0u}; \
    _Pragma("unroll") for (int u = 0; u < 2; ++u) { const int t_ = ((tidx) >> 4) + 32 * u; \
      if (t_ < ntok_) { glc[u] = *(const GAS u32x4*)(P + (size_t)rw_row(seq_, chunk_, t_) * PLD + 1536 + 128 + 8 * ((tidx) & 15)); glp[u] = *(const GAS u32x4*)(rw_prev_row(p, l, seq_, chunk_, t_) + 1536 + 128 + 8 * ((tidx) & 15)); } \
      else { glc[u] = z_; glp[u] = z_; } } \
    { const int t2_ = (tidx) >> 3, hc0_ = h * 64 + 8 * ((tidx) & 7); \
      if (t2_ < ntok_) { vc = *(const GAS u32x4*)(P + (size_t)rw_row(seq_, chunk_, t2_) * PLD + 1024 + hc0_); vp = *(const GAS u32x4*)(rw_prev_row(p, l, seq_, chunk_, t2_) + 1024 + hc0_); } else { vc = z_; vp = z_; } \
      bonp = bonG[(size_t)item_ * 64 + t2_]; } } while (0)
  glc[0] = glc[1] = glp[0] = glp[1] = vc = vp = (u32x4){0u, 0u, 0u, 0u}; bonp = 0.f;
  if (nmine > 0) LITE_PREFETCH(slot, tid0);
  bf16x8 fg2[2][4];
  { const int lane0 = tid0 & 63, wave0 = tid0 >> 6, fr0 = lane0 & 15, fq0 = lane0 >> 4, jt00 = (wave0 & 1) * 2;
#pragma unroll
    for (int jj = 0; jj < 2; ++jj)
#pragma unroll
      for (int s2 = 0; s2 < 4; ++s2) fg2[jj][s2] = *(const GAS bf16x8*)(g2T + (16 * (jt00 + jj) + fr0) * 128 + 32 * s2 + 8 * fq0);
  }
  __syncthreads();
#pragma unroll 1
  for (int jj = 0; jj < nmine; ++jj) {
    const int k = slot + jj * nslot;
    int tid = tid0; asm volatile("" : "+v"(tid));
    const int lane = tid & 63, wave = tid >> 6, fr = lane & 15, fq = lane >> 4, t = tid >> 3, c0 = 8 * (tid & 7), hc0 = h * 64 + c0;
    int seq, chunk, item; rw_item_ids<0>(h, k, seq, chunk, item);
    const int ntok = (chunk == 0) ? 16 : 64;
    const int it_ = wave >> 1, jt0_ = (wave & 1) * 2;
    const GAS bf16_t* Qg = rw_qrec(p, l, seq, h, chunk); const GAS bf16_t* Yg = Qg + 4096;
    const GAS bf16_t* S0g = (const GAS bf16_t*)(p.ws + WS_AUX) + (size_t)item * 8192 + 4096;
    bf16x8 s0l[4][2], qhl[2]; u32x2 yhl[4];
    if (wave < 4) {
#pragma unroll
      for (int jt = 0; jt < 4; ++jt)
#pragma unroll
        for (int s2 = 0; s2 < 2; ++s2) s0l[jt][s2] = *(const GAS bf16x8*)(S0g + (16 * jt + fr) * 64 + 32 * s2 + 8 * fq);
#pragma unroll
      for (int s2 = 0; s2 < 2; ++s2) qhl[s2] = *(const GAS bf16x8*)(Qg + (16 * wave + fr) * 64 + 32 * s2 + 8 * fq);
#pragma unroll
      for (int s2 = 0; s2 < 2; ++s2) { const u32x4 d = *(const GAS u32x4*)(Yg + (size_t)(16 * wave + fr) * 64 + 32 * s2 + 8 * fq); yhl[2 * s2].x = d.x; yhl[2 * s2].y = d.y; yhl[2 * s2 + 1].x = d.z; yhl[2 * s2 + 1].y = d.w; }
    }
#pragma unroll
    for (int u = 0; u < 2; ++u) {
      const int tt = (tid >> 4) + 32 * u;
      float cur[8], prv[8], o[8];
      unpack8(glc[u], cur); unpack8(glp[u], prv);
#pragma unroll
      for (int i = 0; i < 8; ++i) { const float pm = cur[i] + (prv[i] - cur[i]) * muL[i]; o[i] = (tt < ntok) ? sigmoidf_(pm) : 0.f; }
      u32x4 w; w.x = pk2(o[0], o[1]); w.y = pk2(o[2], o[3]); w.z = pk2(o[4], o[5]); w.w = pk2(o[6], o[7]);
      *(LAS u32x4*)(XG + tt * LDG + 8 * (tid & 15)) = w;
    }
    float vv2[8]; const float bon2 = bonp;
    {
      float cur[8], prv[8];
      unpack8(vc, cur); unpack8(vp, prv);
#pragma unroll
      for (int i = 0; i < 8; ++i) vv2[i] = cur[i] + (prv[i] - cur[i]) * prm[128 + c0 + i];
    }
    __syncthreads();
    if (jj + 1 < nmine) { int tidp = tid; asm volatile("" : "+v"(tidp)); LITE_PREFETCH(slot + (jj + 1) * nslot, tidp); }
#pragma unroll
    for (int j2 = 0; j2 < 2; ++j2) {
      const int jt = jt0_ + j2;
      f32x4 ag = (f32x4){0.f, 0.f, 0.f, 0.f};
#pragma unroll
      for (int s2 = 0; s2 < 4; ++s2) ag = __builtin_amdgcn_mfma_f32_16x16x32_bf16(fg2[j2][s2], ldfrag(XG + (16 * it_ + fr) * LDG + 32 * s2 + 8 * fq), ag, 0, 0, 0);
      *(LAS u32x2*)(Gb + (16 * it_ + fr) * LDB + 16 * jt + 4 * fq) = pack4(ag);
    }
    if (wave < 4) {
      const int i = 16 * wave + fr;
      f32x4 y[4];
      float s1 = 0.f, s2v = 0.f;
#pragma unroll
      for (int jt = 0; jt < 4; ++jt) {
        const u32x2 yh = yhl[jt];
        f32x4 a = (f32x4){bflo(yh.x), bfhi(yh.x), bflo(yh.y), bfhi(yh.y)};
#pragma unroll
        for (int s2 = 0; s2 < 2; ++s2) a = __builtin_amdgcn_mfma_f32_16x16x32_bf16(s0l[jt][s2], qhl[s2], a, 0, 0, 0);
        y[jt] = a;
        s1 += a[0] + a[1] + a[2] + a[3];
      }
      s1 += __shfl_xor(s1, 16); s1 += __shfl_xor(s1, 32);
      const float mean = s1 * (1.f / 64.f);
#pragma unroll
      for (int jt = 0; jt < 4; ++jt) { y[jt] = y[jt] - mean; s2v += y[jt][0] * y[jt][0] + y[jt][1] * y[jt][1] + y[jt][2] * y[jt][2] + y[jt][3] * y[jt][3]; }
      s2v += __shfl_xor(s2v, 16); s2v += __shfl_xor(s2v, 32);
      const float rs = rsqrtf(s2v * (1.f / 64.f) + GN_EPS);
#pragma unroll
      for (int jt = 0; jt < 4; ++jt) *(LAS f32x4*)(OUTl + i * LDF + 16 * jt + 4 * fq) = y[jt] * rs;
    }
    __syncthreads();
    if (t < ntok) {
      const f32x4 y0 = *(const LAS f32x4*)(OUTl + t * LDF + c0), y1 = *(const LAS f32x4*)(OUTl + t * LDF + c0 + 4);
      float g[8]; unpack8(*(const LAS u32x4*)(Gb + t * LDB + c0), g);
      float o[8];
#pragma unroll
      for (int i = 0; i < 8; ++i) { const float yn = i < 4 ? y0[i & 3] : y1[i & 3]; o[i] = (yn * prm[512 + c0 + i] + prm[576 + c0 + i] + bon2 * vv2[i]) * g[i]; }
      u32x4 w; w.x = pk2(o[0], o[1]); w.y = pk2(o[2], o[3]); w.z = pk2(o[4], o[5]); w.w = pk2(o[6], o[7]);
      *(GAS u32x4*)((GAS bf16_t*)p.out + (size_t)rw_row(seq, chunk, t) * DM + hc0) = w;
    }
    __syncthreads();
  }
#undef LITE_PREFETCH
}

__device__ __forceinline__ void rwkv_scan_chain(const Ctx p, int l, int chain, int vt, int lane, bool dry) {
  const int fr = lane & 15, fq = lane >> 4;
  const bool samp = chain >= 32;
  const int seq = samp ? NB + ((chain - 32) >> 3) : (chain >> 3), h = samp ? ((chain - 32) & 7) : (chain & 7);
  const int nstep = samp ? 1 : 65, item0 = samp ? (RW_NPROMPT + (chain - 32)) : chain * 65;
  f32x4 acc[2][4];
  if (samp) {
#pragma unroll
    for (int u = 0; u < 2; ++u) {
      const GAS float* s0 = p.in[3] + ((((size_t)l * SBN + (seq - NB)) * AH + h) * 64 + 16 * (2 * vt + u) + fr) * 64;
#pragma unroll
      for (int i = 0; i < 4; ++i) acc[u][i] = *(const GAS f32x4*)(s0 + 16 * i + 4 * fq);
    }
  } else {
#pragma unroll
    for (int u = 0; u < 2; ++u)
#pragma unroll
      for (int i = 0; i < 4; ++i) acc[u][i] = (f32x4){0.f, 0.f, 0.f, 0.f};
  }
  GAS bf16_t* base = (GAS bf16_t*)(p.ws + WS_AUX) + (size_t)item0 * 8192;
  bf16x8 am[4][2]; u32x2 nn[2][4];
#pragma unroll
  for (int i = 0; i < 4; ++i) {
#pragma unroll
    for (int s = 0; s < 2; ++s) am[i][s] = *(const GAS bf16x8*)(base + (16 * i + fr) * 64 + 32 * s + 8 * fq);
  }
#pragma unroll
  for (int u = 0; u < 2; ++u)
#pragma unroll
    for (int s = 0; s < 2; ++s) {
      const u32x4 d = *(const GAS u32x4*)(base + 4096 + (16 * (2 * vt + u) + fr) * 64 + 32 * s + 8 * fq);
// ... 26 lines not shown
#pragma unroll
      for (int i = 0; i < 4; ++i) {
#pragma unroll
        for (int s = 0; s < 2; ++s) am[i][s] = *(const GAS bf16x8*)(nx + (16 * i + fr) * 64 + 32 * s + 8 * fq);
      }
#pragma unroll
      for (int u = 0; u < 2; ++u)
#pragma unroll
        for (int s = 0; s < 2; ++s) {
          const u32x4 d = *(const GAS u32x4*)(nx + 4096 + (16 * (2 * vt + u) + fr) * 64 + 32 * s + 8 * fq);
          nn[u][2 * s].x = d.x; nn[u][2 * s].y = d.y; nn[u][2 * s + 1].x = d.z; nn[u][2 * s + 1].y = d.w;
        }
    }
#pragma unroll
    for (int u = 0; u < 2; ++u)
#pragma unroll
      for (int i = 0; i < 4; ++i) acc[u][i] = na[u][i];
  }
#pragma unroll
  for (int u = 0; u < 2; ++u) {
    GAS float* so = p.out + (samp ? O_SWKV : O_PWKV) + ((((size_t)l * (samp ? SBN : NB) + (samp ? seq - NB : seq)) * AH + h) * 64 + 16 * (2 * vt + u) + fr) * 64;
#pragma unroll
    for (int i = 0; i < 4; ++i) *(GAS f32x4*)(so + 16 * i + 4 * fq) = acc[u][i];
  }
}

constexpr int ML_QP = 136;
constexpr int ML_TP = 72;
constexpr int ML_HP = 132;
constexpr int M_Q = 0, M_K = M_Q + 64 * ML_QP * 2, M_KT = M_K + 64 * ML_QP * 2, M_VT = M_KT + 128 * ML_TP * 2, M_VS = M_VT + 128 * ML_TP * 2;
constexpr int M_S = M_VS + 128 * ML_TP * 2, M_H = M_S + 64 * LDB * 2, M_SC = M_H + 64 * ML_HP * 4;
constexpr int M_CW = M_SC + (64 * 6 + 256 + 512 + 128 + 16 + 128) * 4;
constexpr int M_END = M_CW + (5 * 256 + 128) * 4;
static_assert(M_END <= 163824, "mlstm LDS");
constexpr size_t AGG_BYTES = 128 * 128 * 2 + 128 * 4 + 256;
constexpr int ML_NG = 14;
__device__ __forceinline__ int ml_gstart(int g) { return g == 0 ? 0 : (g < 9 ? 4 + 5 * (g - 1) : 44 + 4 * (g - 9)); }
__device__ __forceinline__ int ml_glen(int g) { return (g >= 1 && g < 9) ? 5 : 4; }
constexpr size_t WS_AGG_OFF = (size_t)2208 * 16384;
static_assert(AGG_BYTES == 33536 && ML_NG == 14, "WS_BONUS assumes 208 aggregate records of 33536 bytes");
constexpr int ML_NP1 = NB * BH * (ML_NG - 1), ML_NP3 = NB * BH * ML_NG + SBN * BH;

__device__ __forceinline__ int ml_row(int seq, int tau) {
  if (seq < NB) return tau < 16 ? (R_META + 16 * seq + tau) : (SEQ * seq + tau - 16);
  return R_SAMP + 16 * (seq - NB) + tau;
}

struct MlPref { u32x4 xr[7]; u32x4 vq[4]; u32x4 og[2]; float gi, gf; };
__device__ __forceinline__ void ml_chunk_range(bool samp, int grp, int ci, int& tau0, int& ntok) {
  if (samp) { tau0 = 0; ntok = 16; }
  else if (grp == 0) { if (ci == 0) { tau0 = 0; ntok = 16; } else { tau0 = 16 + 64 * (ci - 1); ntok = 64; } }
  else { tau0 = 16 + 64 * (ml_gstart(grp) + ci); ntok = 64; }
}
template <int MODE>
__device__ __forceinline__ void ml_prefetch(const Ctx p, int l, int seq, int hd, int grp, int ci, int tid, MlPref& pf) {
  const bool samp = seq >= NB; const int sb = seq - NB;
  int tau0, ntok; ml_chunk_range(samp, grp, ci, tau0, ntok);
  const GAS bf16_t* P = (const GAS bf16_t*)(p.ws + WS_BIG);
  const int MB = ACOLS;
  const u32x4 z = (u32x4){0u, 0u, 0u, 0u};
  const int cgp = tid & 31, run = tid >> 5, part = cgp >> 4, cc = (cgp & 15) * 8;
  if (MODE == 1 || part == 1) {
    const int cwi = part * 512 + hd * 128 + cc, col = MB + cwi;
#pragma unroll
    for (int rr = 0; rr < 7; ++rr) {
      const int tl = 4 * run + rr - 3, tau = tau0 + tl;
      if (tl >= ntok) pf.xr[rr] = z;
// ... 84 lines not shown
        m = fm;
      }
#pragma unroll
      for (int g2 = 0; g2 < ML_NG - 1; ++g2) {
        if (g2 < grp) {
          const GAS unsigned char* rec = agg + ((size_t)((seq * BH + hd) * (ML_NG - 1) + g2)) * AGG_BYTES;
#pragma unroll
          for (int ip = 0; ip < 4; ++ip) {
            const u32x4 d = *(const GAS u32x4*)((const GAS bf16_t*)rec + (size_t)((wave * 4 + ip) * 64 + lane) * 8);
            C[2 * ip] += (f32x4){bflo(d.x), bfhi(d.x), bflo(d.y), bfhi(d.y)} * wgt[g2];
            C[2 * ip + 1] += (f32x4){bflo(d.z), bfhi(d.z), bflo(d.w), bfhi(d.w)} * wgt[g2];
          }
          if (tid0 < 128) nreg += ((const GAS float*)(rec + 32768))[tid0] * wgt[g2];
        }
      }
      if (tid0 < 128) nvec[ml_pos(tid0)] = nreg;
    }
  }
  float asum = 0.f;
  const int nchunk = samp ? 1 : ((grp == 0) ? 1 + ml_glen(0) : ml_glen(grp));
  MlPref pf;
  ml_prefetch<MODE>(p, l, seq, hd, grp, 0, tid0, pf);
  __syncthreads();
#pragma unroll 1
  for (int ci = 0; ci < nchunk; ++ci) {
    int tid = tid0; asm volatile("" : "+v"(tid));
    const int lane = tid & 63, wave = tid >> 6, fr = lane & 15, fq = lane >> 4;
    int tau0, ntok; ml_chunk_range(samp, grp, ci, tau0, ntok);
    float s_ws, dec, mnew;
    {
      const bool valid = lane < ntok;
      const float li = valid ? pf.gi + ib : -1e30f;
      const float lf = valid ? -softplusf_(-(pf.gf + fb)) : 0.f;
      float b = lf;
#pragma unroll
      for (int o = 1; o < 64; o <<= 1) { const float v = __shfl_up(b, o); if (lane >= o) b += v; }
      const float a = li - b;
      float A = fmaxf(a, m);
#pragma unroll
      for (int o = 1; o < 64; o <<= 1) { const float v = __shfl_up(A, o); if (lane >= o) A = fmaxf(A, v); }
      const float AL = __shfl(A, 63), bL = __shfl(b, 63);
      s_ws = __expf(a - AL);
      dec = __expf(m - AL); mnew = bL + AL; asum += bL;
      if (wave == 0) { aj[lane] = a; At[lane] = A; wo[lane] = __expf(m - A); wsv[lane] = s_ws; emt[lane] = __expf(-(b + A)); }
    }
    {
      const int cgp = tid & 31, run = tid >> 5, part2 = cgp >> 4, cc = (cgp & 15) * 8;
      if (MODE == 1 || part2 == 1) {
        unsigned wq[4][4];
#pragma unroll
        for (int i2 = 0; i2 < 4; ++i2) {
          float oc[2][4];
#pragma unroll
          for (int hlf = 0; hlf < 2; ++hlf) {
            const int i = 2 * i2 + hlf, wcol = part2 * 128 + cc + i;
            const float w0 = cwl[wcol], w1 = cwl[256 + wcol], w2 = cwl[512 + wcol], w3 = cwl[768 + wcol], bb = cwl[1024 + wcol];
            float xv[7];
#pragma unroll
            for (int rr = 0; rr < 7; ++rr) { const unsigned wd = pf.xr[rr][i2]; xv[rr] = hlf ? bfhi(wd) : bflo(wd); }
#pragma unroll
            for (int tt = 0; tt < 4; ++tt) {
              float val = w0 * xv[tt] + w1 * xv[tt + 1] + w2 * xv[tt + 2] + w3 * xv[tt + 3] + bb;
              val = siluf_(val);
              if (part2 == 1) val *= 0.08838834764831845f;
              if (4 * run + tt >= ntok) val = 0.f;
              oc[hlf][tt] = val;
            }
            if (part2 == 1) { u32x2 w; w.x = pk2(oc[hlf][0], oc[hlf][1]); w.y = pk2(oc[hlf][2], oc[hlf][3]); *(LAS u32x2*)(KT + (cc + i) * ML_TP + ((((run >> 1) ^ (cgp & 7)) << 3) | ((run & 1) << 2))) = w; }
          }
#pragma unroll
          for (int tt = 0; tt < 4; ++tt) wq[tt][i2] = pk2(oc[0][tt], oc[1][tt]);
        }
        const int s32 = cc >> 5, hh = (cc >> 4) & 1, qq = (cc & 15) >> 2;
        LAS bf16_t* dst = (part2 == 0 ? Qs : Ks);
#pragma unroll
        for (int tt = 0; tt < 4; ++tt) {
          u32x2 w0; w0.x = wq[tt][0]; w0.y = wq[tt][1];
          u32x2 w1; w1.x = wq[tt][2]; w1.y = wq[tt][3];
          *(LAS u32x2*)(dst + (4 * run + tt) * ML_QP + 32 * s32 + 8 * qq + 4 * hh) = w0;
          *(LAS u32x2*)(dst + (4 * run + tt) * ML_QP + 32 * s32 + 8 * (qq + 1) + 4 * hh) = w1;
        }
      }
      {
        const int eg = tid & 15, rn = (tid >> 4) & 15, e0 = eg * 8;
        const float w40 = __shfl(s_ws, 4 * rn), w41 = __shfl(s_ws, 4 * rn + 1), w42 = __shfl(s_ws, 4 * rn + 2), w43 = __shfl(s_ws, 4 * rn + 3);
        const int vso = (((rn >> 1) ^ (eg & 7)) << 3) | ((rn & 1) << 2);
        if (tid < 256) {
#pragma unroll
          for (int i2 = 0; i2 < 4; ++i2) {
#pragma unroll
            for (int hlf = 0; hlf < 2; ++hlf) {
              const int i = 2 * i2 + hlf;
              float v0 = hlf ? bfhi(pf.vq[0][i2]) : bflo(pf.vq[0][i2]), v1 = hlf ? bfhi(pf.vq[1][i2]) : bflo(pf.vq[1][i2]);
              float v2 = hlf ? bfhi(pf.vq[2][i2]) : bflo(pf.vq[2][i2]), v3 = hlf ? bfhi(pf.vq[3][i2]) : bflo(pf.vq[3][i2]);
              u32x2 w; w.x = pk2(v0, v1); w.y = pk2(v2, v3); *(LAS u32x2*)(VT + (e0 + i) * ML_TP + vso) = w;
              u32x2 ws2; ws2.x = pk2(v0 * w40, v1 * w41); ws2.y = pk2(v2 * w42, v3 * w43); *(LAS u32x2*)(VS + (e0 + i) * ML_TP + vso) = ws2;
            }
          }
        }
      }
    }
    const u32x4 og0 = pf.og[0], og1 = pf.og[1];
    if (ci + 1 < nchunk) { int tidp = tid0; asm volatile("" : "+v"(tidp)); ml_prefetch<MODE>(p, l, seq, hd, grp, ci + 1, tidp, pf); }
    __syncthreads();
    if (MODE == 1) {
      {
        const int it = wave >> 1, jt0 = (wave & 1) * 2;
        float rs = 0.f;
#pragma unroll
        for (int jj = 0; jj < 2; ++jj) {
          const int jt = jt0 + jj, i = 16 * it + fr, j0 = 16 * jt + 4 * fq;
          f32x4 sc = (f32x4){0.f, 0.f, 0.f, 0.f};
          if (jt <= it) {
            sc = mma_nt<128>(Qs + 16 * it * ML_QP, ML_QP, Ks + 16 * jt * ML_QP, ML_QP, lane, sc);
            const f32x4 a4 = *(const LAS f32x4*)(aj + j0); const float Ai = At[i];
#pragma unroll
            for (int u = 0; u < 4; ++u) { sc[u] = (j0 + u <= i) ? sc[u] * __expf(a4[u] - Ai) : 0.f; rs += sc[u]; }
          }
          *(LAS u32x2*)(Sb + i * LDB + j0) = pack4(sc);
        }
        rs += __shfl_xor(rs, 16); rs += __shfl_xor(rs, 32);
        if (fq == 0) rsum[(16 * it + fr) * 4 + (wave & 1)] = rs;
      }
      {
        const int t = tid >> 3, d0 = (tid & 7) * 16;
        float s = 0.f;
#pragma unroll
        for (int u = 0; u < 2; ++u) {
          float qv[8]; unpack8(*(const LAS u32x4*)(Qs + t * ML_QP + d0 + 8 * u), qv);
          { const f32x4 n0 = *(const LAS f32x4*)(nvec + d0 + 8 * u), n1 = *(const LAS f32x4*)(nvec + d0 + 8 * u + 4);
            s += qv[0] * n0[0] + qv[1] * n0[1] + qv[2] * n0[2] + qv[3] * n0[3] + qv[4] * n1[0] + qv[5] * n1[1] + qv[6] * n1[2] + qv[7] * n1[3]; }
        }
        s += __shfl_xor(s, 1); s += __shfl_xor(s, 2); s += __shfl_xor(s, 4);
        if ((tid & 7) == 0) qn[t] = s;
      }
      __syncthreads();
      {
        bf16x8 cf[4];
#pragma unroll
        for (int s = 0; s < 4; ++s) { const u32x2 lo = pack4(C[2 * s]), hi = pack4(C[2 * s + 1]); u32x4 w; w.x = lo.x; w.y = lo.y; w.z = hi.x; w.w = hi.y; cf[s] = __builtin_bit_cast(bf16x8, w); }
        float p2[4][4];
#pragma unroll
        for (int it = 0; it < 4; ++it) {
          f32x4 acc = (f32x4){0.f, 0.f, 0.f, 0.f};
#pragma unroll
          for (int s = 0; s < 4; ++s) acc = __builtin_amdgcn_mfma_f32_16x16x32_bf16(ldfrag(Qs + (16 * it + fr) * ML_QP + 32 * s + 8 * fq), cf[s], acc, 0, 0, 0);
          const f32x4 w4 = *(const LAS f32x4*)(wo + 16 * it + 4 * fq);
          acc = acc * w4;
#pragma unroll
          for (int s = 0; s < 2; ++s) acc = __builtin_amdgcn_mfma_f32_16x16x32_bf16(ldfrag(Sb + (16 * it + fr) * LDB + 32 * s + 8 * fq), ldfrag(VT + (16 * wave + fr) * ML_TP + 8 * ((4 * s + fq) ^ ((2 * wave + (fr >> 3)) & 7))), acc, 0, 0, 0);
#pragma unroll
          for (int r = 0; r < 4; ++r) {
            const int t = 16 * it + 4 * fq + r;
            const float den = wo[t] * qn[t] + rsum[t * 4] + rsum[t * 4 + 1];
            const float hv = acc[r] * __builtin_amdgcn_rcpf(fmaxf(fabsf(den), emt[t]));
            Hf[t * ML_HP + 16 * wave + fr] = hv;
            float sq = hv * hv;
            sq += __shfl_xor(sq, 1); sq += __shfl_xor(sq, 2); sq += __shfl_xor(sq, 4); sq += __shfl_xor(sq, 8);
            p2[it][r] = sq;
          }
        }
        if (fr == 0) {
#pragma unroll
          for (int it = 0; it < 4; ++it)
#pragma unroll
            for (int r = 0; r < 4; ++r) part[(16 * it + 4 * fq + r) * 8 + wave] = p2[it][r];
        }
      }
    }
    {
#pragma unroll
      for (int i = 0; i < 8; ++i) {
        f32x4 acc = C[i] * dec;
#pragma unroll
        for (int s = 0; s < 2; ++s) acc = __builtin_amdgcn_mfma_f32_16x16x32_bf16(ldfrag(KT + (16 * i + fr) * ML_TP + 8 * ((4 * s + fq) ^ ((2 * i + (fr >> 3)) & 7))), ldfrag(VS + (16 * wave + fr) * ML_TP + 8 * ((4 * s + fq) ^ ((2 * wave + (fr >> 3)) & 7))), acc, 0, 0, 0);
        C[i] = acc;
      }
    }
    __syncthreads();
    {
      f32x4 acc = (f32x4){0.f, 0.f, 0.f, 0.f};
#pragma unroll
      for (int s2 = 0; s2 < 2; ++s2) {
        bf16x8 wb;
        { const f32x4 a0 = *(const LAS f32x4*)(wsv + 32 * s2 + 8 * fq), a1 = *(const LAS f32x4*)(wsv + 32 * s2 + 8 * fq + 4);
          u32x4 w; w.x = pk2(a0[0], a0[1]); w.y = pk2(a0[2], a0[3]); w.z = pk2(a1[0], a1[1]); w.w = pk2(a1[2], a1[3]);
          if (fr != 0) w = (u32x4){0u, 0u, 0u, 0u};
          wb = __builtin_bit_cast(bf16x8, w); }
        acc = __builtin_amdgcn_mfma_f32_16x16x32_bf16(ldfrag(KT + (16 * wave + fr) * ML_TP + 8 * ((4 * s2 + fq) ^ ((2 * wave + (fr >> 3)) & 7))), wb, acc, 0, 0, 0);
      }
      if (fr == 0) {
        LAS float* np = nvec + 32 * (wave >> 1) + 8 * fq + 4 * (wave & 1);
        const f32x4 old = *(const LAS f32x4*)np;
        *(LAS f32x4*)np = old * dec + acc;
      }
    }
    if (MODE == 1) {
      const int t = tid >> 3, e0 = (tid & 7) * 16;
      if (t < ntok) {
        float ps = 0.f;
#pragma unroll
        for (int w = 0; w < 8; ++w) ps += part[t * 8 + w];
        const float rs = rsqrtf(ps * (1.f / 128.f) + RMS_EPS);
        const size_t row = (size_t)ml_row(seq, tau0 + t);
        float og[16]; unpack8(og0, og); unpack8(og1, og + 8);
        float o[16];
#pragma unroll
        for (int i = 0; i < 16; ++i) o[i] = Hf[t * ML_HP + e0 + i] * rs * cwl[1280 + e0 + i] * sigmoidf_(og[i]);
        u32x4 w; w.x = pk2(o[0], o[1]); w.y = pk2(o[2], o[3]); w.z = pk2(o[4], o[5]); w.w = pk2(o[6], o[7]);
        GAS bf16_t* mx = (GAS bf16_t*)p.out + row * DM + 512 + hd * 128 + e0;
        *(u32x4*)mx = w;
        w.x = pk2(o[8], o[9]); w.y = pk2(o[10], o[11]); w.z = pk2(o[12], o[13]); w.w = pk2(o[14], o[15]);
        *(u32x4*)(mx + 8) = w;
      }
    }
    m = mnew;
    __syncthreads();
  }
  {
    const int tid = tid0, lane = tid & 63, wave = tid >> 6, fr = lane & 15, fq = lane >> 4;
    if (MODE == 0) {
      GAS unsigned char* rec = agg + ((size_t)((seq * BH + hd) * (ML_NG - 1) + grp)) * AGG_BYTES;
#pragma unroll
      for (int ip = 0; ip < 4; ++ip) { const u32x2 a = pack4(C[2 * ip]), b = pack4(C[2 * ip + 1]); u32x4 w; w.x = a.x; w.y = a.y; w.z = b.x; w.w = b.y; *(GAS u32x4*)((GAS bf16_t*)rec + (size_t)((wave * 4 + ip) * 64 + lane) * 8) = w; }
      if (tid < 128) ((GAS float*)(rec + 32768))[tid] = nvec[ml_pos(tid)];
      if (tid == 0) { ((GAS float*)(rec + 32768 + 512))[0] = asum; ((GAS float*)(rec + 32768 + 512))[1] = m; }
    } else if (samp || grp == ML_NG - 1) {
      const int nb_ = samp ? SBN : NB, bi = samp ? sb : seq;
      GAS float* co = p.out + (samp ? O_SC : O_PC) + (((size_t)l * nb_ + bi) * BH + hd) * 128 * 128;
#pragma unroll
      for (int i = 0; i < 8; ++i)
#pragma unroll
        for (int r = 0; r < 4; ++r) co[(size_t)(16 * i + 4 * fq + r) * 128 + 16 * wave + fr] = C[i][r];
      if (tid < 128) p.out[(samp ? O_SN : O_PN) + (((size_t)l * nb_ + bi) * BH + hd) * 128 + tid] = nvec[ml_pos(tid)];
      if (tid == 0) p.out[(samp ? O_SM : O_PM) + ((size_t)l * nb_ + bi) * BH + hd] = m;
      if (tid < 256) {
        const int cwi = (tid >> 7) * 512 + hd * 128 + (tid & 127);
        GAS float* cvo = p.out + (samp ? O_SCONV : O_PCONV) + ((size_t)l * nb_ + bi) * 3 * 1024;
        const int last = samp ? 15 : (TP - 1);
#pragma unroll
        for (int j = 0; j < 3; ++j) cvo[j * 1024 + cwi] = bf2f(P[(size_t)ml_row(seq, last - 2 + j) * PLD + MB + cwi]);
      }
    }
  }
  __syncthreads();
}


__device__ __forceinline__ void gates_pass(const Ctx p, int l, unsigned* flag, unsigned need) {
  const int tid = opaque_tid(p.wv), lane = tid & 63, wave = tid >> 6, fr = lane & 15, fq = lane >> 4;
  const int blk = p.bid * 8 + wave;
  if (blk >= R_TOT / 16) return;
  if (blk >= R_SAMP / 16 && need) {
    unsigned sp = 0;
    while ((unsigned)__builtin_amdgcn_readfirstlane(__hip_atomic_load(flag, __ATOMIC_RELAXED, __HIP_MEMORY_SCOPE_AGENT)) < need) { __builtin_amdgcn_s_sleep(2); if (++sp > (1u << 22)) break; }
    __builtin_amdgcn_fence(__ATOMIC_ACQUIRE, "agent");
  }
  const GAS bf16_t* X = (const GAS bf16_t*)(p.ws + WS_XB0) + (size_t)(16 * blk + fr) * DM + 8 * fq;
  const GAS bf16_t* W = (const GAS bf16_t*)(p.ws + WS_WIN) + ((size_t)l * NINP + 3840 + fr) * DM + 8 * fq;
  f32x4 acc = (f32x4){0.f, 0.f, 0.f, 0.f};
#pragma unroll 8
  for (int s = 0; s < DM / 32; ++s) acc = __builtin_amdgcn_mfma_f32_16x16x32_bf16(*(const GAS bf16x8*)(W + 32 * s), *(const GAS bf16x8*)(X + 32 * s), acc, 0, 0, 0);
  if (fq < 2) {
    const int row = 16 * blk + fr;
    const float rs = row_rstd((const GAS float*)(p.ws + WS_SS) + (size_t)(2 * l) * MPAD * 4, row);
    *(GAS u32x2*)((GAS bf16_t*)(p.ws + WS_BIG) + (size_t)row * PLD + 3840 + 4 * fq) = pack4(acc * rs);
  }
}


constexpr int XF_FLAG0 = 3520;
template <bool FINAL>
__device__ __forceinline__ void convert_special(const Ctx p, const GAS float* slab, int nsl, const GAS bf16_t* Xin, GAS bf16_t* Xout, GAS float* ssd, unsigned* flag, const GAS float* nf) {
  const int tid = opaque_tid(p.wv), lane = tid & 63, wave = tid >> 6;
  const int w16 = p.bid - (p.nblk - 16);
#pragma unroll 1
  for (int q = 0; q < 4; ++q) {
    const int r2 = 32 * w16 + 4 * wave + q, row = R_SAMP + r2, tm = r2 >> 8, rin = r2 & 255;
    f32x4 v[4]; float s = 0.f;
#pragma unroll
    for (int j = 0; j < 4; ++j) {
      const u32x2 xi = *(const GAS u32x2*)(Xin + (size_t)row * DM + 256 * j + 4 * lane);
      f32x4 a = (f32x4){bflo(xi.x), bfhi(xi.x), bflo(xi.y), bfhi(xi.y)};
      for (int sl = 0; sl < nsl; ++sl) a += *(const GAS f32x4*)(slab + ((size_t)((tm * 4 + j) * nsl + sl) * 256 + rin) * 256 + 4 * lane);
      v[j] = a; s += a[0] * a[0] + a[1] * a[1] + a[2] * a[2] + a[3] * a[3];
    }
    s = wave_sum(s);
    if (FINAL) {
      const float rs = rsqrtf(s * (1.f / DM) + RMS_EPS);
      if (row < R_META) {
        GAS float* y = p.out + (size_t)row * DM;
#pragma unroll
        for (int j = 0; j < 4; ++j) { const f32x4 g = *(const GAS f32x4*)(nf + 256 * j + 4 * lane); *(GAS f32x4*)(y + 256 * j + 4 * lane) = v[j] * rs * g; }
      }
    } else {
// ... 76 lines not shown
  const int tid = opaque_tid(p.wv), lane = tid & 63, wave = tid >> 6;
  const int gw = p.bid * 8 + wave, NGW = p.nblk * 8;
  const GAS float* nf = p.in[34];
  const GAS bf16_t* X = (const GAS bf16_t*)(p.ws + WS_XB0);
  for (int r = gw; r < R_MAIN; r += NGW) {
    f32x4 v[4]; float s = 0.f;
#pragma unroll
    for (int j = 0; j < 4; ++j) { const u32x2 xi = *(const GAS u32x2*)(X + (size_t)r * DM + 256 * j + 4 * lane); v[j] = (f32x4){bflo(xi.x), bfhi(xi.x), bflo(xi.y), bfhi(xi.y)}; s += v[j][0] * v[j][0] + v[j][1] * v[j][1] + v[j][2] * v[j][2] + v[j][3] * v[j][3]; }
    s = wave_sum(s);
    const float rs = rsqrtf(s * (1.f / DM) + RMS_EPS);
    GAS float* y = p.out + (size_t)r * DM;
#pragma unroll
    for (int j = 0; j < 4; ++j) { const f32x4 g = *(const GAS f32x4*)(nf + 256 * j + 4 * lane); *(GAS f32x4*)(y + 256 * j + 4 * lane) = v[j] * rs * g; }
  }
}

constexpr int kThreads = 512;
constexpr size_t kDynLds = 163840;

__global__ void __launch_bounds__(512, 2) fwd_megakernel(Params p) {
  extern __shared__ __attribute__((aligned(16))) unsigned char shm[];
  LAS unsigned char* lds = (LAS unsigned char*)shm;
  cg::grid_group grid = cg::this_grid();
#define GSYNC() do { xcd_barrier((unsigned*)cx0.ws, xb_st, opaque_tid(cx0.wv) == 0); if (PROBE_SYNC) xcd_barrier((unsigned*)cx0.ws, xb_st, opaque_tid(cx0.wv) == 0); } while (0)
#define PHASE_CTX() const Ctx cx = opaque_ctx(cx0); const int G = cx.nblk, c = cx.bid; (void)G; (void)c; GAS unsigned char* ws = cx.ws; GAS float* ss = (GAS float*)(ws + WS_SS); GAS float* xmeta = (GAS float*)(ws + WS_XMETA); \
    GAS bf16_t* Xb0 = (GAS bf16_t*)(ws + WS_XB0); GAS bf16_t* Xb1 = (GAS bf16_t*)(ws + WS_XB1); GAS bf16_t* BIG = (GAS bf16_t*)(ws + WS_BIG); (void)ss; (void)xmeta; (void)Xb0; (void)Xb1; (void)BIG;

  volatile LAS unsigned* xb_st = (volatile LAS unsigned*)(lds + 163824);
  if (threadIdx.x == 0) { xb_st[0] = 0u; xb_st[1] = 0u; (void)xb_add(&((unsigned*)p.ws)[XB_XCNT(xb_xcc_id())], 1u); }
#ifndef NO_PRO
  for (int rep = 0; rep < 1 + PROBE_PRO; ++rep) { phase_prologue(p, lds); __syncthreads(); }
#endif
  if (threadIdx.x < 35) ((const float**)(p.ws + WS_TAB))[threadIdx.x] = p.in[threadIdx.x];
  grid.sync();
  Ctx cx0; cx0.out = (GAS float*)p.out; cx0.ws = (GAS unsigned char*)p.ws; cx0.in = (const gcf_t GAS*)(p.ws + WS_TAB); cx0.wv = __builtin_amdgcn_readfirstlane(threadIdx.x >> 6); cx0.bid = blockIdx.x; cx0.nblk = gridDim.x; cx0.pad_ = 0;
#pragma unroll 1
  for (int l0 = 0; l0 < DEPTH; ++l0) {
    {
      PHASE_CTX(); int l = l0; asm volatile("" : "+s"(l));
      unsigned* flag = (unsigned*)ws + XF_FLAG0 + 64 * (2 * l);
      const unsigned need = l > 0 ? 16u : 0u;
      if (l > 0 && c >= G - 16) convert_special<false>(cx, (const GAS float*)(ws + WS_SLAB_OUT), 4, Xb1, Xb0, ss + (size_t)(2 * l) * MPAD * 4, flag, nullptr);
      pg8::Gemm g{(const bf16_t*)Xb0, (const bf16_t*)(ws + WS_WIN) + (size_t)l * NINP * DM, MPAD, 3840, DM, DM};
      pg8::WaitOrder S; S.init(MPAD, 3840, DM, G, c); S.flag = flag; S.need = need; S.wv = cx.wv;
      pg8::EpiScaleBf16 E{BIG, PLD, PLD, ss + (size_t)(2 * l) * MPAD * 4};
      for (int rep = 0; rep < 1 + PROBE_GEMM; ++rep)
      pg8::gemm_phase<pg8::EpiScaleBf16, pg8::WaitOrder>(lds, g, S, E, cx.wv);
      gates_pass(cx, l, flag, need);
    }
    GSYNC();
    {
      PHASE_CTX(); int l = l0; asm volatile("" : "+s"(l));
      if (c < ML_NP1) { for (int rep = 0; rep < 1 + PROBE_P1; ++rep) mlstm_group_item<0>(cx, l, c, lds); }
      rwkv_phase<0>(cx, l, lds, 1 + PROBE_MIXA);
    }
    GSYNC();
    {
      PHASE_CTX(); int l = l0; asm volatile("" : "+s"(l));
      const int tid = opaque_tid(cx.wv), wave = tid >> 6, lane = tid & 63;
      for (int rep = PROBE_SCAN; rep >= 0; --rep) {
        const int chain = c < 32 ? c : 32 + (c - 32) * 2 + (wave >> 2);
        if ((wave & 3) < 2 && (c < 32 ? wave < 2 : c < 96)) rwkv_scan_chain(cx, l, chain, wave & 1, lane, rep > 0);
      }
      if (c >= 32) {
        for (int rep = 0; rep < 1 + PROBE_P3; ++rep) {
          const int it = c - 32;
          const int grp = it % ML_NG, k = (it / ML_NG) * 4 + (grp - 9);
          const int n2 = (it < NB * BH * ML_NG) ? ((grp >= 9 && grp <= 12 && k < SBN * BH) ? 2 : 1) : 0;
          for (int q = 0; q < n2; ++q) mlstm_group_item<1>(cx, l, q == 0 ? it : NB * BH * ML_NG + k, lds);
        }
      }
    }
    GSYNC();
    {
      PHASE_CTX(); int l = l0; asm volatile("" : "+s"(l));
      for (int rep = 0; rep < 1 + PROBE_MIXC; ++rep) rwkv_phase_lite(cx, l, lds);
    }
    GSYNC();
    {
      PHASE_CTX(); int l = l0; asm volatile("" : "+s"(l));
      pg8::Gemm g{(const bf16_t*)cx.out, (const bf16_t*)(ws + WS_WOUT) + (size_t)l * DM * DM, MPAD, DM, DM, DM};
// ... 82 lines not shown
```

Measured before the change: 1.655 ms.

## Use DPP reductions, stage epilogue scales in LDS, and overlap weight conversion with GEMM

Replaces shuffle-based wave reductions with DPP and permlane-swap sequences. Prefetches per-row RMS scale sums and conv weights into LDS through global_load_lds before each GEMM tile, so the epilogue reads them from LDS. Also hoists the residual loads in the residual epilogue and caches the gate weights in LDS for the gates pass. Weight transposition no longer goes through LDS, part of the layer-0 weight conversion moves onto blocks left idle in the first GEMM, and the barrier acquire fences become explicit buffer_inv. The many unrelated micro-changes add risk in the ordering of memory operations.

```diff
diff --git a/kernel.hip b/kernel.hip
--- a/kernel.hip
+++ b/kernel.hip
@@ -84,11 +84,25 @@
 __device__ __forceinline__ float bf2f(unsigned b) { return __builtin_bit_cast(float, b << 16); }
 __device__ __forceinline__ float bflo(unsigned w) { return __builtin_bit_cast(float, w << 16); }
 __device__ __forceinline__ float bfhi(unsigned w) { return __builtin_bit_cast(float, w & 0xffff0000u); }
-__device__ __forceinline__ float wave_sum(float v) {
-#pragma unroll
-  for (int o = 1; o < 64; o <<= 1) v += __shfl_xor(v, o);
-  return v;
-}
+#define DPP_ADD(x, ctrl) ((x) + __builtin_bit_cast(float, __builtin_amdgcn_update_dpp(0, __builtin_bit_cast(int, (float)(x)), (ctrl), 0xf, 0xf, false)))
+__device__ __forceinline__ float add_xor16(float x) { const unsigned b = __builtin_bit_cast(unsigned, x); const auto r = __builtin_amdgcn_permlane16_swap(b, b, false, false); return __builtin_bit_cast(float, (unsigned)r[0]) + __builtin_bit_cast(float, (unsigned)r[1]); }
+__device__ __forceinline__ float add_xor32(float x) { const unsigned b = __builtin_bit_cast(unsigned, x); const auto r = __builtin_amdgcn_permlane32_swap(b, b, false, false); return __builtin_bit_cast(float, (unsigned)r[0]) + __builtin_bit_cast(float, (unsigned)r[1]); }
+#define DPP_F(idv, x, ctrl, rmask) __builtin_bit_cast(float, __builtin_amdgcn_update_dpp(__builtin_bit_cast(int, (float)(idv)), __builtin_bit_cast(int, (float)(x)), (ctrl), (rmask), 0xf, false))
+__device__ __forceinline__ float wave_scan_add(float x) {
+  x += DPP_F(0.f, x, 0x111, 0xf); x += DPP_F(0.f, x, 0x112, 0xf); x += DPP_F(0.f, x, 0x114, 0xf); x += DPP_F(0.f, x, 0x118, 0xf);
+  x += DPP_F(0.f, x, 0x142, 0xa); x += DPP_F(0.f, x, 0x143, 0xc);
+  return x;
+}
+__device__ __forceinline__ float wave_scan_max(float x) {
+  const float ninf = -3.0e38f;
+  x = fmaxf(x, DPP_F(ninf, x, 0x111, 0xf)); x = fmaxf(x, DPP_F(ninf, x, 0x112, 0xf)); x = fmaxf(x, DPP_F(ninf, x, 0x114, 0xf)); x = fmaxf(x, DPP_F(ninf, x, 0x118, 0xf));
+  x = fmaxf(x, DPP_F(ninf, x, 0x142, 0xa)); x = fmaxf(x, DPP_F(ninf, x, 0x143, 0xc));
+  return x;
+}
+__device__ __forceinline__ float sum8_all(float v) { v = DPP_ADD(v, 0x141); v = DPP_ADD(v, 0xB1); v = DPP_ADD(v, 0x4E); return v; }
+__device__ __forceinline__ float wave_sum(float v) { v = DPP_ADD(v, 0x140); v = DPP_ADD(v, 0x141); v = DPP_ADD(v, 0xB1); v = DPP_ADD(v, 0x4E); return add_xor32(add_xor16(v)); }
+__device__ __forceinline__ float sum8_first(float v) { v = DPP_ADD(v, 0x104); v = DPP_ADD(v, 0x102); v = DPP_ADD(v, 0x101); return v; }
+__device__ __forceinline__ float sum16_first(float v) { v = DPP_ADD(v, 0x108); v = DPP_ADD(v, 0x104); v = DPP_ADD(v, 0x102); v = DPP_ADD(v, 0x101); return v; }
 __device__ __forceinline__ float sigmoidf_(float x) { return __builtin_amdgcn_rcpf(1.f + __expf(-x)); }
 __device__ __forceinline__ float siluf_(float x) { return x * __builtin_amdgcn_rcpf(1.f + __expf(-x)); }
 __device__ __forceinline__ float softplusf_(float x) { return fmaxf(x, 0.f) + __logf(1.f + __expf(-fabsf(x))); }
@@ -192,6 +206,7 @@
     const bool has_next = S.next(ui + 1, nxt);
     const char* nA = has_next ? (const char*)g.A + (size_t)nxt.pm * tstepA + nxt.kofs : cA; const char* nB = has_next ? (const char*)g.Bt + (size_t)nxt.pn * tstepB + nxt.kofs : cB;
     const int nt = cur.nt;
+    E.prefetch(lds, cur, ui, wid, lane);
     for (int t = 0; t < nt; t += 2) {
       const bool last = (t == nt - 2);
       if (last && has_next) S.a_ready(nxt);
@@ -208,7 +223,7 @@
       PG8_WAIT_V(8); PG8_WAIT_L(0); PG8_BAR; PG8_MMA(1, 0, At, B0); PG8_MMA(1, 1, At, B1); PG8_BAR; PG8_SCHED;
     }
     if constexpr (ALIGN_EPI) { if (wr == 0) PG8_BAR; }
-    E(acc, cur, wr, wc, fr, fq);
+    E(acc, cur, wr, wc, fr, fq, lds, ui);
     if (!has_next) break;
 #pragma unroll
     for (int a = 0; a < 2; ++a)
@@ -236,17 +251,24 @@
 #undef PG8_SCHED
 }
 
+constexpr int EPI_LDS = 135168, EPI_SLOT = 4096 + 2048;
+static_assert(EPI_LDS + 2 * EPI_SLOT <= 163824, "epilogue staging LDS");
+__device__ __forceinline__ void epi_stage_ss(LAS unsigned char* lds, const GAS float* ss, const Unit& u, int ui, int wid, int lane) {
+  if (wid < 4) __builtin_amdgcn_global_load_lds((const unsigned*)(ss + ((size_t)u.pm * BM + wid * 64 + lane) * 4), (LAS unsigned*)(lds + EPI_LDS + (ui & 1) * EPI_SLOT + wid * 1024), 16, 0, 0);
+}
+__device__ __forceinline__ float epi_rstd(const LAS unsigned char* lds, int ui, int lrow) { const f32x4 p = *(const LAS f32x4*)(lds + EPI_LDS + (ui & 1) * EPI_SLOT + lrow * 16); return rsqrtf((((p[0] + p[1]) + p[2]) + p[3]) * (1.f / DM) + RMS_EPS); }
 struct EpiScaleBf16 {
   static constexpr bool PERM = true;
   GAS bf16_t* O; int ldo; int ncols; const GAS float* ss;
-  __device__ __forceinline__ void operator()(const f32x4 (&acc)[2][2][4][2], const Unit& u, int wr, int wc, int fr, int fq) const {
+  __device__ __forceinline__ void prefetch(LAS unsigned char* lds, const Unit& u, int ui, int wid, int lane) const { epi_stage_ss(lds, ss, u, ui, wid, lane); }
+  __device__ __forceinline__ void operator()(const f32x4 (&acc)[2][2][4][2], const Unit& u, int wr, int wc, int fr, int fq, LAS unsigned char* lds, int ui) const {
     const int row0 = u.pm * BM + wr * 64 + fr, col0 = u.pn * BM + wc * 32 + 8 * fq;
 #pragma unroll
     for (int ai = 0; ai < 2; ++ai)
 #pragma unroll
       for (int m = 0; m < 4; ++m) {
         const int row = row0 + ai * HALF + m * 16;
-        const float rs = row_rstd(ss, row);
+        const float rs = epi_rstd(lds, ui, row - u.pm * BM);
         GAS bf16_t* rowp = O + (size_t)row * ldo + col0;
 #pragma unroll
         for (int bj = 0; bj < 2; ++bj) {
@@ -262,7 +284,8 @@
 struct EpiRes {
   static constexpr bool PERM = true;
   const GAS bf16_t* Xin; GAS bf16_t* Xout; GAS float* ssn; int write_ss; GAS float* slab; int nsl; LAS float* red;
-  __device__ __forceinline__ void operator()(const f32x4 (&acc)[2][2][4][2], const Unit& u, int wr, int wc, int fr, int fq) const {
+  __device__ __forceinline__ void prefetch(LAS unsigned char*, const Unit&, int, int, int) const {}
+  __device__ __forceinline__ void operator()(const f32x4 (&acc)[2][2][4][2], const Unit& u, int wr, int wc, int fr, int fq, LAS unsigned char* lds, int ui) const {
     if (write_ss < 0) return;
     if (u.slice) {
       GAS float* sb = slab + ((size_t)(((u.pm - 64) * 4 + u.pn) * nsl + (u.slice - 1)) * 256 + wr * 64 + fr) * 256 + wc * 32 + 8 * fq;
@@ -277,6 +300,14 @@
       return;
     }
     const int row0 = u.pm * BM + wr * 64 + fr, col0 = u.pn * BM + wc * 32 + 8 * fq;
+    u32x4 xin[2][4][2];
+#pragma unroll
+    for (int ai = 0; ai < 2; ++ai)
+#pragma unroll
+      for (int m = 0; m < 4; ++m)
+#pragma unroll
+        for (int bj = 0; bj < 2; ++bj) xin[ai][m][bj] = *(const GAS u32x4*)(Xin + (size_t)(row0 + ai * HALF + m * 16) * DM + col0 + bj * HALF);
+    __builtin_amdgcn_sched_barrier(0);
 #pragma unroll
     for (int ai = 0; ai < 2; ++ai)
 #pragma unroll
@@ -286,7 +317,7 @@
         float sq = 0.f;
 #pragma unroll
         for (int bj = 0; bj < 2; ++bj) {
-          const u32x4 xi = *(const GAS u32x4*)(Xin + ro + bj * HALF);
+          const u32x4 xi = xin[ai][m][bj];
           const f32x4 x0 = (f32x4){__builtin_bit_cast(float, xi.x << 16), __builtin_bit_cast(float, xi.x & 0xffff0000u), __builtin_bit_cast(float, xi.y << 16), __builtin_bit_cast(float, xi.y & 0xffff0000u)} + acc[ai][bj][m][0];
           const f32x4 x1 = (f32x4){__builtin_bit_cast(float, xi.z << 16), __builtin_bit_cast(float, xi.z & 0xffff0000u), __builtin_bit_cast(float, xi.w << 16), __builtin_bit_cast(float, xi.w & 0xffff0000u)} + acc[ai][bj][m][1];
           u32x4 w; w.x = cvt_pk_bf16(x0[0], x0[1]); w.y = cvt_pk_bf16(x0[2], x0[3]); w.z = cvt_pk_bf16(x1[0], x1[1]); w.w = cvt_pk_bf16(x1[2], x1[3]);
@@ -294,7 +325,7 @@
           sq += x0[0] * x0[0] + x0[1] * x0[1] + x0[2] * x0[2] + x0[3] * x0[3] + x1[0] * x1[0] + x1[1] * x1[1] + x1[2] * x1[2] + x1[3] * x1[3];
         }
         if (write_ss) {
-          sq += __shfl_xor(sq, 16); sq += __shfl_xor(sq, 32);
+          sq = add_xor32(add_xor16(sq));
           if (fq == 0) red[(ai * HALF + wr * 64 + m * 16 + fr) * 4 + wc] = sq;
         }
       }
@@ -318,12 +349,19 @@
 struct EpiUpConv {
   static constexpr bool PERM = true;
   GAS bf16_t* G; const GAS float* ss; const GAS float* cw; const GAS float* cb;
-  __device__ __forceinline__ void operator()(const f32x4 (&acc)[2][2][4][2], const Unit& u, int wr, int wc, int fr, int fq) const {
+  __device__ __forceinline__ void prefetch(LAS unsigned char* lds, const Unit& u, int ui, int wid, int lane) const {
+    epi_stage_ss(lds, ss, u, ui, wid, lane);
+    const int k = wid >> 1, half = wid & 1;
+    const GAS float* src = (k < 3 ? cw + (size_t)k * DFF : cb) + u.pn * 128 + half * 64 + lane;
+    __builtin_amdgcn_global_load_lds((const unsigned*)src, (LAS unsigned*)(lds + EPI_LDS + (ui & 1) * EPI_SLOT + 4096 + (k * 128 + half * 64) * 4), 4, 0, 0);
+  }
+  __device__ __forceinline__ void operator()(const f32x4 (&acc)[2][2][4][2], const Unit& u, int wr, int wc, int fr, int fq, LAS unsigned char* lds, int ui) const {
     const int row0 = u.pm * BM + wr * 64 + fr, ff0 = u.pn * 128 + wc * 32 + 8 * fq;
     const bool spec = u.pm >= 64;
     f32x4 w0[2], w1[2], w2[2], bb[2];
-#pragma unroll
-    for (int n = 0; n < 2; ++n) { w0[n] = *(const GAS f32x4*)(cw + ff0 + 4 * n); w1[n] = *(const GAS f32x4*)(cw + DFF + ff0 + 4 * n); w2[n] = *(const GAS f32x4*)(cw + 2 * DFF + ff0 + 4 * n); bb[n] = *(const GAS f32x4*)(cb + ff0 + 4 * n); }
+    { const LAS float* cl = (const LAS float*)(lds + EPI_LDS + (ui & 1) * EPI_SLOT + 4096) + wc * 32 + 8 * fq;
+#pragma unroll
+      for (int n = 0; n < 2; ++n) { w0[n] = *(const LAS f32x4*)(cl + 4 * n); w1[n] = *(const LAS f32x4*)(cl + 128 + 4 * n); w2[n] = *(const LAS f32x4*)(cl + 256 + 4 * n); bb[n] = *(const LAS f32x4*)(cl + 384 + 4 * n); } }
 #pragma unroll
     for (int ai = 0; ai < 2; ++ai) {
       f32x4 prv[2] = {(f32x4){0.f, 0.f, 0.f, 0.f}, (f32x4){0.f, 0.f, 0.f, 0.f}};
@@ -331,7 +369,7 @@
 #pragma unroll
       for (int m = 0; m < 4; ++m) {
         const int row = row0 + ai * HALF + m * 16;
-        const float rs = row_rstd(ss, row);
+        const float rs = epi_rstd(lds, ui, row - u.pm * BM);
         f32x4 cur[2], gt[2], o[2];
 #pragma unroll
         for (int n = 0; n < 2; ++n) {
@@ -402,14 +440,15 @@
       asm volatile("s_waitcnt vmcnt(0)" ::: "memory");
       const unsigned og = xb_add(&bar[XB_TOP], 1u);
       const unsigned tg = og / nx;
+      asm volatile("buffer_inv sc1" ::: "memory");
       if (og + 1u == (tg + 1u) * nx) xb_add(&bar[XB_TOPGEN], 1u);
       else XB_SPIN(xb_ld(&bar[XB_TOPGEN]) == tg, bar);
-      __builtin_amdgcn_fence(__ATOMIC_ACQUIRE, "agent");
+      asm volatile("s_waitcnt vmcnt(0)" ::: "memory");
       xb_add(&bar[XB_XGEN(x)], 1u);
       asm volatile("s_waitcnt vmcnt(0)" ::: "memory");
     } else {
+      asm volatile("buffer_inv sc1" ::: "memory");
       XB_SPIN(xb_ld(&bar[XB_XGEN(x)]) == gen, bar);
-      __builtin_amdgcn_fence(__ATOMIC_ACQUIRE, "agent");
       asm volatile("s_waitcnt vmcnt(0)" ::: "memory");
     }
   }
@@ -417,58 +456,82 @@
 }
 
 __device__ __forceinline__ void transpose_item(const GAS float* W, int N, int k0, int n0, int nvalid, const GAS float* scale, GAS bf16_t* WT, int ldt, int dst_row0, int dst_k0, LAS float* scr, int lane) {
+  (void)scr;
+  const int n4 = 4 * (lane & 7), kg = lane >> 3;
+  f32x4 v[8];
+#pragma unroll
+  for (int i = 0; i < 8; ++i) v[i] = (n0 + n4 < nvalid) ? *(const GAS f32x4*)(W + (size_t)(k0 + 8 * kg + i) * N + n0 + n4) : (f32x4){0.f, 0.f, 0.f, 0.f};
+  if (scale) {
+    const f32x4 s0 = *(const GAS f32x4*)(scale + k0 + 8 * kg), s1 = *(const GAS f32x4*)(scale + k0 + 8 * kg + 4);
+#pragma unroll
+    for (int i = 0; i < 8; ++i) v[i] = v[i] * (i < 4 ? s0[i & 3] : s1[i & 3]);
+  }
+#pragma unroll
+  for (int j = 0; j < 4; ++j) {
+    u32x4 o; o.x = pk2(v[0][j], v[1][j]); o.y = pk2(v[2][j], v[3][j]); o.z = pk2(v[4][j], v[5][j]); o.w = pk2(v[6][j], v[7][j]);
+    *(GAS u32x4*)(WT + (size_t)(dst_row0 + n4 + j) * ldt + dst_k0 + 8 * kg) = o;
+  }
+}
+
+constexpr int WI_IN = 16 * 128, WI_OUT = 16 * 32, WI_UP = 16 * 176, WI_DN = 44 * 32, WI_L = WI_IN + WI_OUT + WI_UP + WI_DN;
+constexpr int WI_P0 = WI_OUT + 1664;
+struct WItem { const GAS float* W; const GAS float* scale; GAS bf16_t* WT; int N, k0, n0, ldt, drow, dk0; };
+__device__ __forceinline__ WItem wi_decode(const GAS float* w_in, const GAS float* nmix, const GAS float* w_out, const GAS float* w_up, const GAS float* nffn, const GAS float* w_dn, GAS unsigned char* ws, int l, int r) {
+  WItem t;
+  if (r < WI_IN) {
+    const int kb = r / 128, nb = r % 128;
+    t.W = w_in + (size_t)l * DM * DIN; t.N = DIN; t.k0 = kb * 64; t.n0 = nb * 32; t.scale = nmix + l * DM; t.WT = (GAS bf16_t*)(ws + WS_WIN) + (size_t)l * NINP * DM; t.ldt = DM; t.drow = nb * 32; t.dk0 = kb * 64;
+    return t; }
+  r -= WI_IN;
+  if (r < WI_OUT) {
+    const int kb = r / 32, nb = r % 32;
+    t.W = w_out + (size_t)l * DM * DM; t.N = DM; t.k0 = kb * 64; t.n0 = nb * 32; t.scale = nullptr; t.WT = (GAS bf16_t*)(ws + WS_WOUT) + (size_t)l * DM * DM; t.ldt = DM; t.drow = nb * 32; t.dk0 = kb * 64;
+    return t; }
+  r -= WI_OUT;
+  if (r < WI_UP) {
+    const int kb = r / 176, nb = r % 176;
+    const int drow = nb * 32, pn = drow >> 8, j = drow & 255;
+    const int src = (j < 128) ? (128 * pn + j) : (DFF + 128 * pn + (j - 128));
+    t.W = w_up + (size_t)l * DM * 2 * DFF; t.N = 2 * DFF; t.k0 = kb * 64; t.n0 = src; t.scale = nffn + l * DM; t.WT = (GAS bf16_t*)(ws + WS_WUP) + (size_t)l * 2 * DFF * DM; t.ldt = DM; t.drow = drow; t.dk0 = kb * 64;
+    return t; }
+  r -= WI_UP;
   {
-    const int n4 = 4 * (lane & 7);
-    f32x4 v[8];
-#pragma unroll
-    for (int i = 0; i < 8; ++i) {
-      const int kk = (lane >> 3) + 8 * i;
-      v[i] = (n0 + n4 < nvalid) ? *(const GAS f32x4*)(W + (size_t)(k0 + kk) * N + n0 + n4) : (f32x4){0.f, 0.f, 0.f, 0.f};
-    }
-#pragma unroll
-    for (int i = 0; i < 8; ++i) {
-      const int kk = (lane >> 3) + 8 * i;
-      const float sc = scale ? scale[k0 + kk] : 1.f;
-      scr[kk * 33 + n4] = v[i][0] * sc; scr[kk * 33 + n4 + 1] = v[i][1] * sc; scr[kk * 33 + n4 + 2] = v[i][2] * sc; scr[kk * 33 + n4 + 3] = v[i][3] * sc;
-    }
-  }
-  asm volatile("s_waitcnt lgkmcnt(0)" ::: "memory");
-  const int c = lane & 7;
+    const int kb = r / 32, nb = r % 32;
+    t.W = w_dn + (size_t)l * DFF * DM; t.N = DM; t.k0 = kb * 64; t.n0 = nb * 32; t.scale = nullptr; t.WT = (GAS bf16_t*)(ws + WS_WDN) + (size_t)l * DM * DFF; t.ldt = DFF; t.drow = nb * 32; t.dk0 = kb * 64;
+  }
+  return t;
+}
+__device__ __forceinline__ void wi_load(const WItem& t, bool on, int lane, f32x4 (&v)[8]) {
+  const int n4 = 4 * (lane & 7), kg = lane >> 3;
+  const bool ok = on && (t.n0 + n4 < t.N);
+#pragma unroll
+  for (int i = 0; i < 8; ++i) v[i] = ok ? *(const GAS f32x4*)(t.W + (size_t)(t.k0 + 8 * kg + i) * t.N + t.n0 + n4) : (f32x4){0.f, 0.f, 0.f, 0.f};
+  if (t.scale) {
+    const f32x4 s0 = *(const GAS f32x4*)(t.scale + t.k0 + 8 * kg), s1 = *(const GAS f32x4*)(t.scale + t.k0 + 8 * kg + 4);
+#pragma unroll
+    for (int i = 0; i < 8; ++i) v[i] = v[i] * (i < 4 ? s0[i & 3] : s1[i & 3]);
+  }
+}
+__device__ __forceinline__ void wi_store(const WItem& t, int lane, const f32x4 (&v)[8]) {
+  const int n4 = 4 * (lane & 7), kg = lane >> 3;
 #pragma unroll
   for (int j = 0; j < 4; ++j) {
-    const int n = (lane >> 3) + 8 * j; const LAS float* s = scr + (8 * c) * 33 + n;
-    u32x4 o; o.x = pk2(s[0 * 33], s[1 * 33]); o.y = pk2(s[2 * 33], s[3 * 33]); o.z = pk2(s[4 * 33], s[5 * 33]); o.w = pk2(s[6 * 33], s[7 * 33]);
-    *(GAS u32x4*)(WT + (size_t)(dst_row0 + n) * ldt + dst_k0 + 8 * c) = o;
-  }
-  asm volatile("s_waitcnt lgkmcnt(0)" ::: "memory");
-}
-
-constexpr int WI_IN = 16 * 128, WI_OUT = 16 * 32, WI_UP = 16 * 176, WI_DN = 44 * 32, WI_L = WI_IN + WI_OUT + WI_UP + WI_DN;
+    u32x4 o; o.x = pk2(v[0][j], v[1][j]); o.y = pk2(v[2][j], v[3][j]); o.z = pk2(v[4][j], v[5][j]); o.w = pk2(v[6][j], v[7][j]);
+    *(GAS u32x4*)(t.WT + (size_t)(t.drow + n4 + j) * t.ldt + t.dk0 + 8 * kg) = o;
+  }
+}
 __device__ __forceinline__ void convert_weights(const GAS float* w_in, const GAS float* nmix, const GAS float* w_out, const GAS float* w_up, const GAS float* nffn, const GAS float* w_dn,
                                                 GAS unsigned char* ws, int l, int r_lo, int r_hi, int widx, int nw, LAS float* scr, int lane) {
-  for (int r0 = r_lo + widx; r0 < r_hi; r0 += nw) {
-    int r = r0;
-    if (r < WI_IN) {
-      const int kb = r / 128, nb = r % 128;
-      transpose_item(w_in + (size_t)l * DM * DIN, DIN, kb * 64, nb * 32, DIN, nmix + l * DM, (GAS bf16_t*)(ws + WS_WIN) + (size_t)l * NINP * DM, DM, nb * 32, kb * 64, scr, lane);
-      continue; }
-    r -= WI_IN;
-    if (r < WI_OUT) {
-      const int kb = r / 32, nb = r % 32;
-      transpose_item(w_out + (size_t)l * DM * DM, DM, kb * 64, nb * 32, DM, nullptr, (GAS bf16_t*)(ws + WS_WOUT) + (size_t)l * DM * DM, DM, nb * 32, kb * 64, scr, lane);
-      continue; }
-    r -= WI_OUT;
-    if (r < WI_UP) {
-      const int kb = r / 176, nb = r % 176;
-      const int drow = nb * 32, pn = drow >> 8, j = drow & 255;
-      const int src = (j < 128) ? (128 * pn + j) : (DFF + 128 * pn + (j - 128));
-      transpose_item(w_up + (size_t)l * DM * 2 * DFF, 2 * DFF, kb * 64, src, 2 * DFF, nffn + l * DM, (GAS bf16_t*)(ws + WS_WUP) + (size_t)l * 2 * DFF * DM, DM, drow, kb * 64, scr, lane);
-      continue; }
-    r -= WI_UP;
-    {
-      const int kb = r / 32, nb = r % 32;
-      transpose_item(w_dn + (size_t)l * DFF * DM, DM, kb * 64, nb * 32, DM, nullptr, (GAS bf16_t*)(ws + WS_WDN) + (size_t)l * DM * DFF, DFF, nb * 32, kb * 64, scr, lane);
-    }
+  (void)scr;
+  for (int r0 = r_lo + widx; r0 < r_hi; r0 += 2 * nw) {
+    const bool two = r0 + nw < r_hi;
+    const WItem ta = wi_decode(w_in, nmix, w_out, w_up, nffn, w_dn, ws, l, r0);
+    const WItem tb = wi_decode(w_in, nmix, w_out, w_up, nffn, w_dn, ws, l, two ? r0 + nw : r0);
+    f32x4 va[8], vb[8];
+    wi_load(ta, true, lane, va);
+    wi_load(tb, two, lane, vb);
+    wi_store(ta, lane, va);
+    if (two) wi_store(tb, lane, vb);
   }
 }
 
@@ -477,7 +540,8 @@
   const int gw = blockIdx.x * 8 + wave, NGW = gridDim.x * 8;
   LAS float* scr = (LAS float*)(lds + wave * 16384);
   unsigned char* ws = p.ws;
-  convert_weights((const GAS float*)p.in[11], (const GAS float*)p.in[10], (const GAS float*)p.in[28], (const GAS float*)p.in[30], (const GAS float*)p.in[29], (const GAS float*)p.in[33], (GAS unsigned char*)ws, 0, 0, WI_IN + WI_OUT + WI_UP, gw, NGW, scr, lane);
+  convert_weights((const GAS float*)p.in[11], (const GAS float*)p.in[10], (const GAS float*)p.in[28], (const GAS float*)p.in[30], (const GAS float*)p.in[29], (const GAS float*)p.in[33], (GAS unsigned char*)ws, 0, 0, WI_IN, gw, NGW, scr, lane);
+  convert_weights((const GAS float*)p.in[11], (const GAS float*)p.in[10], (const GAS float*)p.in[28], (const GAS float*)p.in[30], (const GAS float*)p.in[29], (const GAS float*)p.in[33], (GAS unsigned char*)ws, 0, WI_IN + WI_P0, WI_IN + WI_OUT + WI_UP, gw, NGW, scr, lane);
   {
     bf16_t* lo = (bf16_t*)(ws + WS_LORA);
     for (int idx = blockIdx.x * 512 + tid; idx < DEPTH * AH * 16384; idx += gridDim.x * 512) {
@@ -499,21 +563,33 @@
   }
   float* ss = (float*)(ws + WS_SS);
   bf16_t* Xb0 = (bf16_t*)(ws + WS_XB0);
-  for (int r = gw; r < MPAD; r += NGW) {
-    const float* src = nullptr;
-    if (r < R_SAMP) src = p.in[0] + (size_t)r * DM;
-    else if (r < R_META) src = p.in[1] + (size_t)(r - R_SAMP) * DM;
-    else if (r < R_TOT) src = p.in[9] + (size_t)((r - R_META) & 15) * DM;
-    float s = 0.f;
-#pragma unroll
-    for (int j = 0; j < 4; ++j) {
-      f32x4 v = src ? *(const GAS f32x4*)((const GAS float*)src + 256 * j + 4 * lane) : (f32x4){0.f, 0.f, 0.f, 0.f};
-      u32x2 w; w.x = pk2(v[0], v[1]); w.y = pk2(v[2], v[3]);
-      *(GAS u32x2*)((GAS bf16_t*)Xb0 + (size_t)r * DM + 256 * j + 4 * lane) = w;
-      s += v[0] * v[0] + v[1] * v[1] + v[2] * v[2] + v[3] * v[3];
-    }
-    s = wave_sum(s);
-    if (lane == 0) *(GAS f32x4*)((GAS float*)ss + (size_t)r * 4) = (f32x4){s, 0.f, 0.f, 0.f};
+  for (int r0 = gw; r0 < MPAD; r0 += 4 * NGW) {
+    f32x4 v[4][4];
+#pragma unroll
+    for (int u = 0; u < 4; ++u) {
+      const int r = r0 + u * NGW;
+      const float* src = nullptr;
+      if (r < R_SAMP) src = p.in[0] + (size_t)r * DM;
+      else if (r < R_META) src = p.in[1] + (size_t)(r - R_SAMP) * DM;
+      else if (r < R_TOT) src = p.in[9] + (size_t)((r - R_META) & 15) * DM;
+#pragma unroll
+      for (int j = 0; j < 4; ++j) v[u][j] = src ? *(const GAS f32x4*)((const GAS float*)src + 256 * j + 4 * lane) : (f32x4){0.f, 0.f, 0.f, 0.f};
+    }
+#pragma unroll
+    for (int u = 0; u < 4; ++u) {
+      const int r = r0 + u * NGW;
+      if (r < MPAD) {
+        float s = 0.f;
+#pragma unroll
+        for (int j = 0; j < 4; ++j) {
+          u32x2 w; w.x = pk2(v[u][j][0], v[u][j][1]); w.y = pk2(v[u][j][2], v[u][j][3]);
+          *(GAS u32x2*)((GAS bf16_t*)Xb0 + (size_t)r * DM + 256 * j + 4 * lane) = w;
+          s += v[u][j][0] * v[u][j][0] + v[u][j][1] * v[u][j][1] + v[u][j][2] * v[u][j][2] + v[u][j][3] * v[u][j][3];
+        }
+        s = wave_sum(s);
+        if (lane == 0) *(GAS f32x4*)((GAS float*)ss + (size_t)r * 4) = (f32x4){s, 0.f, 0.f, 0.f};
+      }
+    }
   }
 }
 
@@ -521,7 +597,7 @@
 constexpr int LDB = 72;
 constexpr int ARRB = 64 * LDB * 2;
 constexpr int LDF = 68;
-constexpr int LDT = 65;
+constexpr int LDT = 68;
 constexpr int L_R1 = 0;
 constexpr int L_R2 = L_R1 + 8 * ARRB;
 constexpr int L_R3 = L_R2 + 4 * ARRB;
@@ -643,9 +719,20 @@
   return acc;
 }
 
+template <int TY>
+__device__ __forceinline__ f32x4 mma_px(const bf16x8 (&xf)[2], const LAS bf16_t* Y, int yt, int lane, f32x4 acc) {
+  const int r = lane & 15, q = lane >> 4;
+#pragma unroll
+  for (int s = 0; s < 2; ++s) {
+    const bf16x8 ya = TY == 1 ? ldfrag_tr(Y, yt, s, lane) : ldfrag(Y + (16 * yt + r) * LDB + 32 * s + 8 * q);
+    acc = __builtin_amdgcn_mfma_f32_16x16x32_bf16(ya, xf[s], acc, 0, 0, 0);
+  }
+  return acc;
+}
 constexpr int L_PRM = L_RWEND;
 static_assert(L_PRM + 640 * 4 <= 163824, "rwkv params LDS");
 
+__device__ __forceinline__ void lds8(const LAS float* p, float* o) { const f32x4 a = *(const LAS f32x4*)p, b = *(const LAS f32x4*)(p + 4); o[0] = a[0]; o[1] = a[1]; o[2] = a[2]; o[3] = a[3]; o[4] = b[0]; o[5] = b[1]; o[6] = b[2]; o[7] = b[3]; }
 template <int MODE>
 __device__ __forceinline__ void rwkv_phase(const Ctx p, int l, LAS unsigned char* lds, int rep) {
   const int tid0 = opaque_tid(p.wv);
@@ -657,7 +744,7 @@
   static_assert(MODE == 0, "only the state pass is kept up to date (token-major operand arrays + transposed reads); the output side is rwkv_phase_lite");
   LAS bf16_t* WT = AT; LAS bf16_t* X1T = B_row; LAS bf16_t* UT = K_row;
   LAS bf16_t* V_row = VT; LAS bf16_t* BC_row = BCT; LAS bf16_t* KC_row = KCT;
-  LAS bf16_t* XW = (LAS bf16_t*)(lds + L_R2); LAS bf16_t* XA = XW + 64 * LDB; LAS bf16_t* XG = XA + 64 * LDB;
+  LAS bf16_t* XW = (LAS bf16_t*)(lds + L_R4); LAS bf16_t* XA = (LAS bf16_t*)(lds + L_R2) + 3 * 64 * LDB; LAS bf16_t* XG = (LAS bf16_t*)(lds + L_R2) + 128 * LDB;
   LAS bf16_t* Aak = (LAS bf16_t*)(lds + L_R2); LAS bf16_t* Arb = Aak + 64 * LDB; LAS bf16_t* Ark = Arb + 64 * LDB; LAS bf16_t* Tb = Ark + 64 * LDB;
   LAS float* F0 = (LAS float*)(lds + L_R3); LAS float* F1 = F0 + 64 * LDF;
   LAS float* Tf = (LAS float*)(lds + L_R3); LAS float* Zf = Tf + 64 * LDT;
@@ -696,9 +783,15 @@
         for (int s = 0; s < 4; ++s) fg[jj][s] = *(const bf16x8*)(g2T + (16 * (jt0_ + jj) + fr) * 128 + 32 * s + 8 * fq);
       }
     }
+#define RW_STAGE1A(kk, tidx) do { int seq_, chunk_, item_; rw_item_ids<LIST>(h, (kk), seq_, chunk_, item_); const int ntok_ = (chunk_ == 0) ? 16 : 64; const int grp = (tidx) & 15; \
+    _Pragma("unroll") for (int u = 0; u < 2; ++u) { const int tt = ((tidx) >> 4) + 32 * u; float cur[8], prv[8], o[8]; unpack8(pf.lc[u], cur); unpack8(pf.lp[u], prv); const bool valid = tt < ntok_; \
+      _Pragma("unroll") for (int i = 0; i < 8; ++i) { const float pm = cur[i] + (prv[i] - cur[i]) * muL[i]; const float sg = __builtin_amdgcn_rcpf(1.f + __expf(-2.f * pm)); o[i] = grp < 8 ? 2.f * sg - 1.f : pm; if (!valid) o[i] = 0.f; } \
+      u32x4 w; w.x = pk2(o[0], o[1]); w.y = pk2(o[2], o[3]); w.z = pk2(o[4], o[5]); w.w = pk2(o[6], o[7]); \
+      if (grp < 8) *(LAS u32x4*)(XW + tt * LDB + 8 * grp) = w; else *(LAS u32x4*)(XA + tt * LDB + 8 * (grp - 8)) = w; } } while (0)
   RwPref pf;
   int jj = 0;
   if (jj < nmine * rep) rw_prefetch<MODE, LIST>(p, l, h, RW_KTH(jj % nmine), tid0, pf);
+  if (jj < nmine * rep) RW_STAGE1A(RW_KTH(jj % nmine), tid0);
   __syncthreads();
 #pragma unroll 1
   for (; jj < nmine * rep; ++jj) {
@@ -711,28 +804,6 @@
     const int it_ = wave >> 1, jt0_ = (wave & 1) * 2;
     const bool sto = (MODE == 0);
     {
-      const int grp = MODE == 1 ? (tid & 31) : (tid & 15);
-#pragma unroll
-      for (int u = 0; u < (MODE == 1 ? 4 : 2); ++u) {
-        const int tt = MODE == 1 ? ((tid >> 5) + 16 * u) : ((tid >> 4) + 32 * u);
-        float cur[8], prv[8], o[8];
-        unpack8(pf.lc[u], cur); unpack8(pf.lp[u], prv);
-        const bool valid = tt < ntok;
-#pragma unroll
-        for (int i = 0; i < 8; ++i) {
-          const float pm = cur[i] + (prv[i] - cur[i]) * muL[i];
-          const float sg = __builtin_amdgcn_rcpf(1.f + __expf(grp < 8 ? -2.f * pm : -pm));
-          o[i] = grp < 8 ? 2.f * sg - 1.f : (grp < 16 ? pm : sg);
-          if (!valid) o[i] = 0.f;
-        }
-        u32x4 w; w.x = pk2(o[0], o[1]); w.y = pk2(o[2], o[3]); w.z = pk2(o[4], o[5]); w.w = pk2(o[6], o[7]);
-        if (grp < 8) *(LAS u32x4*)(XW + tt * LDB + 8 * grp) = w;
-        else if (grp < 16) *(LAS u32x4*)(XA + tt * LDB + 8 * (grp - 8)) = w;
-        else if (MODE == 1) *(LAS u32x4*)(XG + tt * LDG + 8 * (grp - 16)) = w;
-      }
-    }
-    __syncthreads();
-    {
 #pragma unroll
       for (int jj = 0; jj < 2; ++jj) {
         const int jt = jt0_ + jj;
@@ -761,24 +832,26 @@
       for (int part = 0; part < 3; ++part) {
         float cur[8], prv[8];
         unpack8(pf.rc[part], cur); unpack8(pf.rp[part], prv);
-#pragma unroll
-        for (int i = 0; i < 8; ++i) { const float pm = cur[i] + (prv[i] - cur[i]) * prm[part * 64 + c0 + i]; if (part == 0) rr[i] = pm; else if (part == 1) kraw[i] = pm; else vv[i] = pm; }
+        float mu8[8]; lds8(prm + part * 64 + c0, mu8);
+#pragma unroll
+        for (int i = 0; i < 8; ++i) { const float pm = cur[i] + (prv[i] - cur[i]) * mu8[i]; if (part == 0) rr[i] = pm; else if (part == 1) kraw[i] = pm; else vv[i] = pm; }
       }
       const f32x4 dw0 = *(const LAS f32x4*)(F0 + t * LDF + c0), dw1 = *(const LAS f32x4*)(F0 + t * LDF + c0 + 4);
       const f32x4 da0 = *(const LAS f32x4*)(F1 + t * LDF + c0), da1 = *(const LAS f32x4*)(F1 + t * LDF + c0 + 4);
       float nrm = 0.f, bon = 0.f, av[8];
+      float pw0[8], pa0[8], pkk[8], pka[8], prk[8];
+      lds8(prm + 192 + c0, pw0); lds8(prm + 256 + c0, pa0); lds8(prm + 320 + c0, pkk); lds8(prm + 384 + c0, pka); lds8(prm + 448 + c0, prk);
 #pragma unroll
       for (int i = 0; i < 8; ++i) {
         const float dwv = i < 4 ? dw0[i & 3] : dw1[i & 3], dav = i < 4 ? da0[i & 3] : da1[i & 3];
-        lw[i] = valid ? -0.60653065971263342f * sigmoidf_(prm[192 + c0 + i] + dwv) : 0.f;
-        av[i] = sigmoidf_(prm[256 + c0 + i] + dav);
-        nk[i] = kraw[i] * prm[320 + c0 + i];
+        lw[i] = valid ? -0.60653065971263342f * sigmoidf_(pw0[i] + dwv) : 0.f;
+        av[i] = sigmoidf_(pa0[i] + dav);
+        nk[i] = kraw[i] * pkk[i];
         nrm += nk[i] * nk[i];
-        k2[i] = kraw[i] * (1.f + (av[i] - 1.f) * prm[384 + c0 + i]);
-        bon += rr[i] * k2[i] * prm[448 + c0 + i];
-      }
-      nrm += __shfl_xor(nrm, 1); nrm += __shfl_xor(nrm, 2); nrm += __shfl_xor(nrm, 4);
-      bon += __shfl_xor(bon, 1); bon += __shfl_xor(bon, 2); bon += __shfl_xor(bon, 4);
+        k2[i] = kraw[i] * (1.f + (av[i] - 1.f) * pka[i]);
+        bon += rr[i] * k2[i] * prk[i];
+      }
+      nrm = sum8_all(nrm); bon = sum8_all(bon);
       const float rn = rsqrtf(nrm + 1e-12f);
 #pragma unroll
       for (int i = 0; i < 8; ++i) { nk[i] *= rn; kb[i] = nk[i] * av[i]; }
@@ -805,9 +878,10 @@
     {
       const f32x4 cu0 = *(const LAS f32x4*)(F0 + t * LDF + c0), cu1 = *(const LAS f32x4*)(F0 + t * LDF + c0 + 4);
       float oa[8], ob[8], ok[8], orr[8], obc[8], okc[8];
+      float cc8[8]; lds8(cumC + c0, cc8);
 #pragma unroll
       for (int i = 0; i < 8; ++i) {
-        const float cu = i < 4 ? cu0[i & 3] : cu1[i & 3], cc = cumC[c0 + i];
+        const float cu = i < 4 ? cu0[i & 3] : cu1[i & 3], cc = cc8[i];
         const float ec = __expf(cu), em1 = __expf(cu - lw[i]), ei = __expf(-cu), eC = __expf(cc - cu);
         oa[i] = -nk[i] * em1; ob[i] = kb[i] * ei; ok[i] = k2[i] * ei; orr[i] = rr[i] * ec; obc[i] = kb[i] * eC; okc[i] = k2[i] * eC;
       }
@@ -828,49 +902,35 @@
     __syncthreads();
     {
       const int it = wave >> 1, jt0 = (wave & 1) * 2;
+      bf16x8 xA[2];
+#pragma unroll
+      for (int sx = 0; sx < 2; ++sx) xA[sx] = ldfrag(A_row + (16 * it + fr) * LDB + 32 * sx + 8 * fq);
 #pragma unroll
       for (int jj = 0; jj < 2; ++jj) {
         const int jt = jt0 + jj, i = 16 * it + fr, j0 = 16 * jt + 4 * fq;
-        f32x4 z = (f32x4){0.f, 0.f, 0.f, 0.f};
-        f32x4 ab = z, ak = z;
-        if (jt <= it) {
-          if (MODE == 0) ab = mma_nt<64>(A_row + 16 * it * LDB, LDB, B_row + 16 * jt * LDB, LDB, lane, ab);
-          ak = mma_nt<64>(A_row + 16 * it * LDB, LDB, K_row + 16 * jt * LDB, LDB, lane, ak);
-        }
-#pragma unroll
-        for (int u = 0; u < 4; ++u) { if (j0 + u >= i) { ab[u] = 0.f; ak[u] = 0.f; } if (MODE == 0) Tf[i * LDT + j0 + u] = ab[u]; }
-        *(LAS u32x2*)(Aak + i * LDB + j0) = pack4(ak);
-        if (MODE == 1 || sto) {
-          f32x4 rb = z, rk = z;
-          if (jt <= it) {
-            rb = mma_nt<64>(R_row + 16 * it * LDB, LDB, B_row + 16 * jt * LDB, LDB, lane, rb);
-            rk = mma_nt<64>(R_row + 16 * it * LDB, LDB, K_row + 16 * jt * LDB, LDB, lane, rk);
-          }
-#pragma unroll
-          for (int u = 0; u < 4; ++u) if (j0 + u > i) { rb[u] = 0.f; rk[u] = 0.f; }
-          *(LAS u32x2*)(Arb + i * LDB + j0) = pack4(rb);
-          *(LAS u32x2*)(Ark + i * LDB + j0) = pack4(rk);
-        }
-      }
-    }
-    if (MODE == 1) *(LAS u32x4*)(Tb + t * LDB + c0) = trec;
-    __syncthreads();
-    if (MODE == 0) {
-    if (tid < 64) {
-      const int b = tid >> 4, j = tid & 15; const LAS float* Ab = Tf + (16 * b) * LDT + 16 * b;
-      float x[16];
-#pragma unroll
-      for (int i = 0; i < 16; ++i) {
-        float s = (i == j) ? 1.f : 0.f;
-#pragma unroll
-        for (int m = 0; m < i; ++m) s += Ab[i * LDT + m] * x[m];
-        x[i] = (i < j) ? 0.f : s;
-      }
-#pragma unroll
-      for (int i = 0; i < 16; ++i) Tf[(16 * b + i) * LDT + 16 * b + j] = x[i];
+        f32x4 ab = (f32x4){0.f, 0.f, 0.f, 0.f};
+        if (jt <= it) ab = mma_px<0>(xA, B_row, jt, lane, ab);
+#pragma unroll
+        for (int u = 0; u < 4; ++u) if (j0 + u >= i) ab[u] = 0.f;
+        *(LAS f32x4*)(Tf + i * LDT + j0) = ab;
+      }
     }
     __syncthreads();
     if (wave < 2) {
+      if (lane < 32) {
+        const int bb = 2 * wave + (lane >> 4), j = lane & 15; LAS float* Ab = Tf + (16 * bb) * LDT + 16 * bb;
+        float x[16];
+#pragma unroll
+        for (int i = 0; i < 16; ++i) {
+          float s = (i == j) ? 1.f : 0.f;
+#pragma unroll
+          for (int m = 0; m < i; ++m) s += Ab[i * LDT + m] * x[m];
+          x[i] = (i < j) ? 0.f : s;
+        }
+#pragma unroll
+        for (int i = 0; i < 16; ++i) Ab[i * LDT + j] = x[i];
+      }
+      asm volatile("s_waitcnt lgkmcnt(0)" ::: "memory");
       const int r0 = 32 * wave + 16, cb = 32 * wave, lm = lane & 15, lk = lane >> 4;
       f32x4 z = (f32x4){0.f, 0.f, 0.f, 0.f};
 #pragma unroll
@@ -883,8 +943,37 @@
       for (int ks = 0; ks < 4; ++ks) o = __builtin_amdgcn_mfma_f32_16x16x4f32(Tf[(r0 + lm) * LDT + r0 + 4 * ks + lk], Zf[(r0 + 4 * ks + lk) * LDT + cb + lm], o, 0, 0, 0);
 #pragma unroll
       for (int r = 0; r < 4; ++r) Tf[(r0 + 4 * lk + r) * LDT + cb + lm] = o[r];
+    } else {
+#pragma unroll 1
+      for (int pass = (wave == 3 ? 0 : 1); pass < 2; ++pass) {
+        const int it = pass == 0 ? 0 : (wave >> 1), jtb = pass == 0 ? 0 : (wave & 1) * 2, jte = pass == 0 ? 4 : jtb + 2;
+        bf16x8 xA[2], xR[2];
+#pragma unroll
+        for (int sx = 0; sx < 2; ++sx) { xA[sx] = ldfrag(A_row + (16 * it + fr) * LDB + 32 * sx + 8 * fq); xR[sx] = ldfrag(R_row + (16 * it + fr) * LDB + 32 * sx + 8 * fq); }
+#pragma unroll 1
+        for (int jt = jtb; jt < jte; ++jt) {
+          const int i = 16 * it + fr, j0 = 16 * jt + 4 * fq;
+          f32x4 z = (f32x4){0.f, 0.f, 0.f, 0.f};
+          f32x4 ak = z, rb = z, rk = z;
+          if (jt <= it) {
+#pragma unroll
+            for (int sx = 0; sx < 2; ++sx) {
+              const bf16x8 yK = ldfrag(K_row + (16 * jt + fr) * LDB + 32 * sx + 8 * fq), yB = ldfrag(B_row + (16 * jt + fr) * LDB + 32 * sx + 8 * fq);
+              ak = __builtin_amdgcn_mfma_f32_16x16x32_bf16(yK, xA[sx], ak, 0, 0, 0);
+              rb = __builtin_amdgcn_mfma_f32_16x16x32_bf16(yB, xR[sx], rb, 0, 0, 0);
+              rk = __builtin_amdgcn_mfma_f32_16x16x32_bf16(yK, xR[sx], rk, 0, 0, 0);
+            }
+          }
+#pragma unroll
+          for (int u = 0; u < 4; ++u) { if (j0 + u >= i) ak[u] = 0.f; if (j0 + u > i) { rb[u] = 0.f; rk[u] = 0.f; } }
+          *(LAS u32x2*)(Aak + i * LDB + j0) = pack4(ak);
+          *(LAS u32x2*)(Arb + i * LDB + j0) = pack4(rb);
+          *(LAS u32x2*)(Ark + i * LDB + j0) = pack4(rk);
+        }
+      }
     }
     __syncthreads();
+    {
     if (wave < 4) {
       const int ti = wave >> 1, tj = wave & 1, lm = lane & 15, lk = lane >> 4;
       f32x4 z = (f32x4){0.f, 0.f, 0.f, 0.f};
@@ -899,9 +988,7 @@
         const int idx = w4 + 256 * q;
         if (idx < 384) {
           const int row = idx < 256 ? (idx >> 3) : 32 + ((idx - 256) >> 2), ch = idx < 256 ? (idx & 7) : 4 + ((idx - 256) & 3);
-          float o[8];
-#pragma unroll
-          for (int i = 0; i < 8; ++i) o[i] = Tf[row * LDT + 8 * ch + i];
+          float o[8]; lds8(Tf + row * LDT + 8 * ch, o);
           u32x4 w; w.x = pk2(o[0], o[1]); w.y = pk2(o[2], o[3]); w.z = pk2(o[4], o[5]); w.w = pk2(o[6], o[7]);
           *(LAS u32x4*)(Tb + row * LDB + 8 * ch) = w;
         }
@@ -915,6 +1002,16 @@
       for (int ks = 0; ks < 8; ++ks) o = __builtin_amdgcn_mfma_f32_16x16x4f32(Tf[(32 + 16 * ti + lm) * LDT + 32 + 4 * ks + lk], Zf[(32 + 4 * ks + lk) * LDT + 16 * tj + lm], o, 0, 0, 0);
 #pragma unroll
       for (int r = 0; r < 4; ++r) Tb[(32 + 16 * ti + 4 * lk + r) * LDB + 16 * tj + lm] = (bf16_t)f2bf(o[r]);
+    } else {
+      const int it = wave - 4;
+      bf16x8 xv[2];
+#pragma unroll
+      for (int sx = 0; sx < 2; ++sx) xv[sx] = ldfrag_tr(V_row, it, sx, lane);
+#pragma unroll
+      for (int jt = 0; jt < 4; ++jt) {
+        const f32x4 x1 = mma_px<0>(xv, Aak, jt, lane, (f32x4){0.f, 0.f, 0.f, 0.f});
+        *(LAS u32x2*)(X1T + (16 * it + fr) * LDB + 16 * jt + 4 * fq) = pack4(x1);
+      }
     }
     __syncthreads();
     }
@@ -927,23 +1024,16 @@
     }
     {
       const int it = wave >> 1, jt0 = (wave & 1) * 2;
+      bf16x8 xa[2], xx[2];
+#pragma unroll
+      for (int sx = 0; sx < 2; ++sx) { xa[sx] = ldfrag_tr(A_row, it, sx, lane); xx[sx] = ldfrag(X1T + (16 * it + fr) * LDB + 32 * sx + 8 * fq); }
 #pragma unroll
       for (int jj = 0; jj < 2; ++jj) {
         const int jt = jt0 + jj, i = 16 * it + fr, j0 = 16 * jt + 4 * fq;
         f32x4 z = (f32x4){0.f, 0.f, 0.f, 0.f};
-        const f32x4 wt = mma_tt<true, false>(A_row, it, Tb, jt, lane, z);
-        const f32x4 x1 = mma_tt<true, false>(V_row, it, Aak, jt, lane, z);
+        const f32x4 wt = mma_px<0>(xa, Tb, jt, lane, z);
+        const f32x4 ut = mma_px<0>(xx, Tb, jt, lane, z);
         *(LAS u32x2*)(WT + i * LDB + j0) = pack4(wt);
-        *(LAS u32x2*)(X1T + i * LDB + j0) = pack4(x1);
-      }
-    }
-    __syncthreads();
-    {
-      const int it = wave >> 1, jt0 = (wave & 1) * 2;
-#pragma unroll
-      for (int jj = 0; jj < 2; ++jj) {
-        const int jt = jt0 + jj, i = 16 * it + fr, j0 = 16 * jt + 4 * fq;
-        const f32x4 ut = mma_nt<64>(X1T + 16 * it * LDB, LDB, Tb + 16 * jt * LDB, LDB, lane, (f32x4){0.f, 0.f, 0.f, 0.f});
         *(LAS u32x2*)(UT + i * LDB + j0) = pack4(ut);
       }
     }
@@ -953,24 +1043,30 @@
       u32x2 recp[4][2];
 #pragma unroll
       for (int a_ = 0; a_ < 4; ++a_) { recp[a_][0] = (u32x2){0u, 0u}; recp[a_][1] = (u32x2){0u, 0u}; }
+      bf16x8 xbc[2], xut[2], xvt[2], xrb[2], xrk[2];
+#pragma unroll
+      for (int sx = 0; sx < 2; ++sx) {
+        xbc[sx] = ldfrag_tr(BC_row, it, sx, lane); xvt[sx] = ldfrag_tr(V_row, it, sx, lane);
+        xut[sx] = ldfrag(UT + (16 * it + fr) * LDB + 32 * sx + 8 * fq); xrb[sx] = ldfrag(Arb + (16 * it + fr) * LDB + 32 * sx + 8 * fq); xrk[sx] = ldfrag(Ark + (16 * it + fr) * LDB + 32 * sx + 8 * fq);
+      }
 #pragma unroll
       for (int jj = 0; jj < 2; ++jj) {
         const int jt = jt0 + jj, i = 16 * it + fr, j0 = 16 * jt + 4 * fq;
         f32x4 z = (f32x4){0.f, 0.f, 0.f, 0.f};
-        f32x4 mt = mma_tt<true, false>(BC_row, it, WT, jt, lane, z);
+        f32x4 mt = mma_px<0>(xbc, WT, jt, lane, z);
 #pragma unroll
         for (int u = 0; u < 4; ++u) if (j0 + u == i) mt[u] += __expf(cumC[i]);
         recp[0][jj] = pack4(mt);
-        f32x4 nn = mma_tt<false, true>(UT, it, BC_row, jt, lane, z);
-        nn = mma_tt<true, true>(V_row, it, KC_row, jt, lane, nn);
+        f32x4 nn = mma_px<1>(xut, BC_row, jt, lane, z);
+        nn = mma_px<1>(xvt, KC_row, jt, lane, nn);
         recp[1][jj] = pack4(nn);
         if (sto) {
-          f32x4 qh = mma_nt<64>(Arb + 16 * it * LDB, LDB, WT + 16 * jt * LDB, LDB, lane, z);
+          f32x4 qh = mma_px<0>(xrb, WT, jt, lane, z);
           const u32x2 rv = *(const LAS u32x2*)(R_row + i * LDB + j0);
           qh[0] += bflo(rv.x); qh[1] += bfhi(rv.x); qh[2] += bflo(rv.y); qh[3] += bfhi(rv.y);
           recp[2][jj] = pack4(qh);
-          f32x4 yh = mma_nt<64>(Arb + 16 * it * LDB, LDB, UT + 16 * jt * LDB, LDB, lane, z);
-          yh = mma_tt<false, true>(Ark, it, V_row, jt, lane, yh);
+          f32x4 yh = mma_px<0>(xrb, UT, jt, lane, z);
+          yh = mma_px<1>(xrk, V_row, jt, lane, yh);
           recp[3][jj] = pack4(yh);
         }
       }
@@ -1019,11 +1115,11 @@
           y[jt] = a;
           s1 += a[0] + a[1] + a[2] + a[3];
         }
-        s1 += __shfl_xor(s1, 16); s1 += __shfl_xor(s1, 32);
+        s1 = add_xor32(add_xor16(s1));
         const float mean = s1 * (1.f / 64.f);
 #pragma unroll
         for (int jt = 0; jt < 4; ++jt) { y[jt] = y[jt] - mean; s2 += y[jt][0] * y[jt][0] + y[jt][1] * y[jt][1] + y[jt][2] * y[jt][2] + y[jt][3] * y[jt][3]; }
-        s2 += __shfl_xor(s2, 16); s2 += __shfl_xor(s2, 32);
+        s2 = add_xor32(add_xor16(s2));
         const float rs = rsqrtf(s2 * (1.f / 64.f) + GN_EPS);
 #pragma unroll
         for (int jt = 0; jt < 4; ++jt) *(LAS f32x4*)(OUTf + i * LDF + 16 * jt + 4 * fq) = y[jt] * rs;
@@ -1044,6 +1140,7 @@
         *(GAS u32x4*)((GAS bf16_t*)p.out + (size_t)rw_row(seq, chunk, t) * DM + hc0) = w;
       }
     }
+    if (jj + 1 < nmine * rep) { int tidq = tid; asm volatile("" : "+v"(tidq)); RW_STAGE1A(RW_KTH((jj + 1) % nmine), tidq); }
     __syncthreads();
   }
 }
@@ -1077,12 +1174,37 @@
       bonp = bonG[(size_t)item_ * 64 + t2_]; } } while (0)
   glc[0] = glc[1] = glp[0] = glp[1] = vc = vp = (u32x4){0u, 0u, 0u, 0u}; bonp = 0.f;
   if (nmine > 0) LITE_PREFETCH(slot, tid0);
+  bf16x8 s0l[4][2], qhl[2]; u32x2 yhl[4];
+#define LITE_RECLOAD(kk, tidx) do { int seq_, chunk_, item_; rw_item_ids<0>(h, (kk), seq_, chunk_, item_); const int ln_ = (tidx) & 63, wv_ = (tidx) >> 6, fr_ = ln_ & 15, fq_ = ln_ >> 4; \
+    const GAS bf16_t* Qg_ = rw_qrec(p, l, seq_, h, chunk_); const GAS bf16_t* S0g_ = (const GAS bf16_t*)(p.ws + WS_AUX) + (size_t)item_ * 8192 + 4096; \
+    _Pragma("unroll") for (int jt = 0; jt < 4; ++jt) { _Pragma("unroll") for (int s2 = 0; s2 < 2; ++s2) s0l[jt][s2] = *(const GAS bf16x8*)(S0g_ + (16 * jt + fr_) * 64 + 32 * s2 + 8 * fq_); } \
+    _Pragma("unroll") for (int s2 = 0; s2 < 2; ++s2) qhl[s2] = *(const GAS bf16x8*)(Qg_ + (16 * wv_ + fr_) * 64 + 32 * s2 + 8 * fq_); \
+    _Pragma("unroll") for (int s2 = 0; s2 < 2; ++s2) { const u32x4 d = *(const GAS u32x4*)(Qg_ + 4096 + (size_t)(16 * wv_ + fr_) * 64 + 32 * s2 + 8 * fq_); yhl[2 * s2].x = d.x; yhl[2 * s2].y = d.y; yhl[2 * s2 + 1].x = d.z; yhl[2 * s2 + 1].y = d.w; } } while (0)
+#pragma unroll
+  for (int jt = 0; jt < 4; ++jt) { s0l[jt][0] = s0l[jt][1] = (bf16x8){0, 0, 0, 0, 0, 0, 0, 0}; yhl[jt] = (u32x2){0u, 0u}; }
+  qhl[0] = qhl[1] = (bf16x8){0, 0, 0, 0, 0, 0, 0, 0};
+  if (nmine > 0 && (tid0 >> 6) < 4) LITE_RECLOAD(slot, tid0);
   bf16x8 fg2[2][4];
   { const int lane0 = tid0 & 63, wave0 = tid0 >> 6, fr0 = lane0 & 15, fq0 = lane0 >> 4, jt00 = (wave0 & 1) * 2;
 #pragma unroll
     for (int jj = 0; jj < 2; ++jj)
 #pragma unroll
       for (int s2 = 0; s2 < 4; ++s2) fg2[jj][s2] = *(const GAS bf16x8*)(g2T + (16 * (jt00 + jj) + fr0) * 128 + 32 * s2 + 8 * fq0);
+  }
+#define LITE_STAGE1(kk, tidx, vvdst, bondst) do { int seq_, chunk_, item_; rw_item_ids<0>(h, (kk), seq_, chunk_, item_); const int ntok_ = (chunk_ == 0) ? 16 : 64; \
+    _Pragma("unroll") for (int u = 0; u < 2; ++u) { const int tt = ((tidx) >> 4) + 32 * u; float cur[8], prv[8], o[8]; unpack8(glc[u], cur); unpack8(glp[u], prv); \
+      _Pragma("unroll") for (int i = 0; i < 8; ++i) { const float pm = cur[i] + (prv[i] - cur[i]) * muL[i]; o[i] = (tt < ntok_) ? sigmoidf_(pm) : 0.f; } \
+      u32x4 w; w.x = pk2(o[0], o[1]); w.y = pk2(o[2], o[3]); w.z = pk2(o[4], o[5]); w.w = pk2(o[6], o[7]); *(LAS u32x4*)(XG + tt * LDG + 8 * ((tidx) & 15)) = w; } \
+    { float cur[8], prv[8], muv8[8]; unpack8(vc, cur); unpack8(vp, prv); lds8(prm + 128 + 8 * ((tidx) & 7), muv8); \
+      _Pragma("unroll") for (int i = 0; i < 8; ++i) vvdst[i] = cur[i] + (prv[i] - cur[i]) * muv8[i]; } \
+    bondst = bonp; } while (0)
+  float vv2[8], vvn[8]; float bon2 = 0.f, bonn = 0.f;
+#pragma unroll
+  for (int i = 0; i < 8; ++i) { vv2[i] = 0.f; vvn[i] = 0.f; }
+  __syncthreads();
+  if (nmine > 0) {
+    LITE_STAGE1(slot, tid0, vv2, bon2);
+    if (nmine > 1) LITE_PREFETCH(slot + nslot, tid0);
   }
   __syncthreads();
 #pragma unroll 1
@@ -1093,38 +1215,6 @@
     int seq, chunk, item; rw_item_ids<0>(h, k, seq, chunk, item);
     const int ntok = (chunk == 0) ? 16 : 64;
     const int it_ = wave >> 1, jt0_ = (wave & 1) * 2;
-    const GAS bf16_t* Qg = rw_qrec(p, l, seq, h, chunk); const GAS bf16_t* Yg = Qg + 4096;
-    const GAS bf16_t* S0g = (const GAS bf16_t*)(p.ws + WS_AUX) + (size_t)item * 8192 + 4096;
-    bf16x8 s0l[4][2], qhl[2]; u32x2 yhl[4];
-    if (wave < 4) {
-#pragma unroll
-      for (int jt = 0; jt < 4; ++jt)
-#pragma unroll
-        for (int s2 = 0; s2 < 2; ++s2) s0l[jt][s2] = *(const GAS bf16x8*)(S0g + (16 * jt + fr) * 64 + 32 * s2 + 8 * fq);
-#pragma unroll
-      for (int s2 = 0; s2 < 2; ++s2) qhl[s2] = *(const GAS bf16x8*)(Qg + (16 * wave + fr) * 64 + 32 * s2 + 8 * fq);
-#pragma unroll
-      for (int s2 = 0; s2 < 2; ++s2) { const u32x4 d = *(const GAS u32x4*)(Yg + (size_t)(16 * wave + fr) * 64 + 32 * s2 + 8 * fq); yhl[2 * s2].x = d.x; yhl[2 * s2].y = d.y; yhl[2 * s2 + 1].x = d.z; yhl[2 * s2 + 1].y = d.w; }
-    }
-#pragma unroll
-    for (int u = 0; u < 2; ++u) {
-      const int tt = (tid >> 4) + 32 * u;
-      float cur[8], prv[8], o[8];
-      unpack8(glc[u], cur); unpack8(glp[u], prv);
-#pragma unroll
-      for (int i = 0; i < 8; ++i) { const float pm = cur[i] + (prv[i] - cur[i]) * muL[i]; o[i] = (tt < ntok) ? sigmoidf_(pm) : 0.f; }
-      u32x4 w; w.x = pk2(o[0], o[1]); w.y = pk2(o[2], o[3]); w.z = pk2(o[4], o[5]); w.w = pk2(o[6], o[7]);
-      *(LAS u32x4*)(XG + tt * LDG + 8 * (tid & 15)) = w;
-    }
-    float vv2[8]; const float bon2 = bonp;
-    {
-      float cur[8], prv[8];
-      unpack8(vc, cur); unpack8(vp, prv);
-#pragma unroll
-      for (int i = 0; i < 8; ++i) vv2[i] = cur[i] + (prv[i] - cur[i]) * prm[128 + c0 + i];
-    }
-    __syncthreads();
-    if (jj + 1 < nmine) { int tidp = tid; asm volatile("" : "+v"(tidp)); LITE_PREFETCH(slot + (jj + 1) * nslot, tidp); }
 #pragma unroll
     for (int j2 = 0; j2 < 2; ++j2) {
       const int jt = jt0_ + j2;
@@ -1146,28 +1236,40 @@
         y[jt] = a;
         s1 += a[0] + a[1] + a[2] + a[3];
       }
-      s1 += __shfl_xor(s1, 16); s1 += __shfl_xor(s1, 32);
+      s1 = add_xor32(add_xor16(s1));
       const float mean = s1 * (1.f / 64.f);
 #pragma unroll
       for (int jt = 0; jt < 4; ++jt) { y[jt] = y[jt] - mean; s2v += y[jt][0] * y[jt][0] + y[jt][1] * y[jt][1] + y[jt][2] * y[jt][2] + y[jt][3] * y[jt][3]; }
-      s2v += __shfl_xor(s2v, 16); s2v += __shfl_xor(s2v, 32);
+      s2v = add_xor32(add_xor16(s2v));
       const float rs = rsqrtf(s2v * (1.f / 64.f) + GN_EPS);
 #pragma unroll
       for (int jt = 0; jt < 4; ++jt) *(LAS f32x4*)(OUTl + i * LDF + 16 * jt + 4 * fq) = y[jt] * rs;
+      if (jj + 1 < nmine) { int tidr = tid; asm volatile("" : "+v"(tidr)); LITE_RECLOAD(slot + (jj + 1) * nslot, tidr); }
     }
     __syncthreads();
     if (t < ntok) {
       const f32x4 y0 = *(const LAS f32x4*)(OUTl + t * LDF + c0), y1 = *(const LAS f32x4*)(OUTl + t * LDF + c0 + 4);
       float g[8]; unpack8(*(const LAS u32x4*)(Gb + t * LDB + c0), g);
+      float lnw8[8], lnb8[8]; lds8(prm + 512 + c0, lnw8); lds8(prm + 576 + c0, lnb8);
       float o[8];
 #pragma unroll
-      for (int i = 0; i < 8; ++i) { const float yn = i < 4 ? y0[i & 3] : y1[i & 3]; o[i] = (yn * prm[512 + c0 + i] + prm[576 + c0 + i] + bon2 * vv2[i]) * g[i]; }
+      for (int i = 0; i < 8; ++i) { const float yn = i < 4 ? y0[i & 3] : y1[i & 3]; o[i] = (yn * lnw8[i] + lnb8[i] + bon2 * vv2[i]) * g[i]; }
       u32x4 w; w.x = pk2(o[0], o[1]); w.y = pk2(o[2], o[3]); w.z = pk2(o[4], o[5]); w.w = pk2(o[6], o[7]);
       *(GAS u32x4*)((GAS bf16_t*)p.out + (size_t)rw_row(seq, chunk, t) * DM + hc0) = w;
     }
+    if (jj + 1 < nmine) {
+      int tidp = tid; asm volatile("" : "+v"(tidp));
+      LITE_STAGE1(slot + (jj + 1) * nslot, tidp, vvn, bonn);
+      if (jj + 2 < nmine) LITE_PREFETCH(slot + (jj + 2) * nslot, tidp);
+#pragma unroll
+      for (int i = 0; i < 8; ++i) vv2[i] = vvn[i];
+      bon2 = bonn;
+    }
     __syncthreads();
   }
+#undef LITE_STAGE1
 #undef LITE_PREFETCH
+#undef LITE_RECLOAD
 }
 
 __device__ __forceinline__ void rwkv_scan_chain(const Ctx p, int l, int chain, int vt, int lane, bool dry) {
@@ -1260,7 +1362,7 @@
 constexpr int M_S = M_VS + 128 * ML_TP * 2, M_H = M_S + 64 * LDB * 2, M_SC = M_H + 64 * ML_HP * 4;
 constexpr int M_CW = M_SC + (64 * 6 + 256 + 512 + 128 + 16 + 128) * 4;
 constexpr int M_END = M_CW + (5 * 256 + 128) * 4;
-static_assert(M_END <= 163824, "mlstm LDS");
+static_assert(M_END + 8 * 64 * 4 <= 163824, "mlstm LDS (+ per-wave s_ws scratch after M_END)");
 constexpr size_t AGG_BYTES = 128 * 128 * 2 + 128 * 4 + 256;
 constexpr int ML_NG = 14;
 __device__ __forceinline__ int ml_gstart(int g) { return g == 0 ? 0 : (g < 9 ? 4 + 5 * (g - 1) : 44 + 4 * (g - 9)); }
@@ -1411,14 +1513,10 @@
       const bool valid = lane < ntok;
       const float li = valid ? pf.gi + ib : -1e30f;
       const float lf = valid ? -softplusf_(-(pf.gf + fb)) : 0.f;
-      float b = lf;
-#pragma unroll
-      for (int o = 1; o < 64; o <<= 1) { const float v = __shfl_up(b, o); if (lane >= o) b += v; }
+      const float b = wave_scan_add(lf);
       const float a = li - b;
-      float A = fmaxf(a, m);
-#pragma unroll
-      for (int o = 1; o < 64; o <<= 1) { const float v = __shfl_up(A, o); if (lane >= o) A = fmaxf(A, v); }
-      const float AL = __shfl(A, 63), bL = __shfl(b, 63);
+      const float A = wave_scan_max(fmaxf(a, m));
+      const float AL = __builtin_bit_cast(float, __builtin_amdgcn_readlane(__builtin_bit_cast(int, A), 63)), bL = __builtin_bit_cast(float, __builtin_amdgcn_readlane(__builtin_bit_cast(int, b), 63));
       s_ws = __expf(a - AL);
       dec = __expf(m - AL); mnew = bL + AL; asum += bL;
       if (wave == 0) { aj[lane] = a; At[lane] = A; wo[lane] = __expf(m - A); wsv[lane] = s_ws; emt[lane] = __expf(-(b + A)); }
@@ -1427,13 +1525,20 @@
       const int cgp = tid & 31, run = tid >> 5, part2 = cgp >> 4, cc = (cgp & 15) * 8;
       if (MODE == 1 || part2 == 1) {
         unsigned wq[4][4];
+        float cw8[5][8];
+#pragma unroll
+        for (int k5 = 0; k5 < 5; ++k5) {
+          const f32x4 c0v = *(const LAS f32x4*)(cwl + 256 * k5 + part2 * 128 + cc), c1v = *(const LAS f32x4*)(cwl + 256 * k5 + part2 * 128 + cc + 4);
+#pragma unroll
+          for (int i = 0; i < 4; ++i) { cw8[k5][i] = c0v[i]; cw8[k5][4 + i] = c1v[i]; }
+        }
 #pragma unroll
         for (int i2 = 0; i2 < 4; ++i2) {
           float oc[2][4];
 #pragma unroll
           for (int hlf = 0; hlf < 2; ++hlf) {
-            const int i = 2 * i2 + hlf, wcol = part2 * 128 + cc + i;
-            const float w0 = cwl[wcol], w1 = cwl[256 + wcol], w2 = cwl[512 + wcol], w3 = cwl[768 + wcol], bb = cwl[1024 + wcol];
+            const int i = 2 * i2 + hlf;
+            const float w0 = cw8[0][i], w1 = cw8[1][i], w2 = cw8[2][i], w3 = cw8[3][i], bb = cw8[4][i];
             float xv[7];
 #pragma unroll
             for (int rr = 0; rr < 7; ++rr) { const unsigned wd = pf.xr[rr][i2]; xv[rr] = hlf ? bfhi(wd) : bflo(wd); }
@@ -1452,6 +1557,7 @@
         }
         const int s32 = cc >> 5, hh = (cc >> 4) & 1, qq = (cc & 15) >> 2;
         LAS bf16_t* dst = (part2 == 0 ? Qs : Ks);
+        if (MODE == 1) {
 #pragma unroll
         for (int tt = 0; tt < 4; ++tt) {
           u32x2 w0; w0.x = wq[tt][0]; w0.y = wq[tt][1];
@@ -1459,10 +1565,15 @@
           *(LAS u32x2*)(dst + (4 * run + tt) * ML_QP + 32 * s32 + 8 * qq + 4 * hh) = w0;
           *(LAS u32x2*)(dst + (4 * run + tt) * ML_QP + 32 * s32 + 8 * (qq + 1) + 4 * hh) = w1;
         }
+        }
       }
       {
         const int eg = tid & 15, rn = (tid >> 4) & 15, e0 = eg * 8;
-        const float w40 = __shfl(s_ws, 4 * rn), w41 = __shfl(s_ws, 4 * rn + 1), w42 = __shfl(s_ws, 4 * rn + 2), w43 = __shfl(s_ws, 4 * rn + 3);
+        LAS float* wsx = (LAS float*)(lds + M_END) + 64 * wave;
+        wsx[lane] = s_ws;
+        asm volatile("s_waitcnt lgkmcnt(0)" ::: "memory");
+        const f32x4 w4v = *(const LAS f32x4*)(wsx + 4 * rn);
+        const float w40 = w4v[0], w41 = w4v[1], w42 = w4v[2], w43 = w4v[3];
         const int vso = (((rn >> 1) ^ (eg & 7)) << 3) | ((rn & 1) << 2);
         if (tid < 256) {
 #pragma unroll
@@ -1472,7 +1583,7 @@
               const int i = 2 * i2 + hlf;
               float v0 = hlf ? bfhi(pf.vq[0][i2]) : bflo(pf.vq[0][i2]), v1 = hlf ? bfhi(pf.vq[1][i2]) : bflo(pf.vq[1][i2]);
               float v2 = hlf ? bfhi(pf.vq[2][i2]) : bflo(pf.vq[2][i2]), v3 = hlf ? bfhi(pf.vq[3][i2]) : bflo(pf.vq[3][i2]);
-              u32x2 w; w.x = pk2(v0, v1); w.y = pk2(v2, v3); *(LAS u32x2*)(VT + (e0 + i) * ML_TP + vso) = w;
+              if (MODE == 1) { u32x2 w; w.x = pk2(v0, v1); w.y = pk2(v2, v3); *(LAS u32x2*)(VT + (e0 + i) * ML_TP + vso) = w; }
               u32x2 ws2; ws2.x = pk2(v0 * w40, v1 * w41); ws2.y = pk2(v2 * w42, v3 * w43); *(LAS u32x2*)(VS + (e0 + i) * ML_TP + vso) = ws2;
             }
           }
@@ -1498,8 +1609,8 @@
           }
           *(LAS u32x2*)(Sb + i * LDB + j0) = pack4(sc);
         }
-        rs += __shfl_xor(rs, 16); rs += __shfl_xor(rs, 32);
-        if (fq == 0) rsum[(16 * it + fr) * 4 + (wave & 1)] = rs;
+        rs = add_xor32(add_xor16(rs));
+        if (fq == 0) rsum[(wave & 1) * 64 + 16 * it + fr] = rs;
       }
       {
         const int t = tid >> 3, d0 = (tid & 7) * 16;
@@ -1510,7 +1621,7 @@
           { const f32x4 n0 = *(const LAS f32x4*)(nvec + d0 + 8 * u), n1 = *(const LAS f32x4*)(nvec + d0 + 8 * u + 4);
             s += qv[0] * n0[0] + qv[1] * n0[1] + qv[2] * n0[2] + qv[3] * n0[3] + qv[4] * n1[0] + qv[5] * n1[1] + qv[6] * n1[2] + qv[7] * n1[3]; }
         }
-        s += __shfl_xor(s, 1); s += __shfl_xor(s, 2); s += __shfl_xor(s, 4);
+        s = sum8_first(s);
         if ((tid & 7) == 0) qn[t] = s;
       }
       __syncthreads();
@@ -1528,14 +1639,16 @@
           acc = acc * w4;
 #pragma unroll
           for (int s = 0; s < 2; ++s) acc = __builtin_amdgcn_mfma_f32_16x16x32_bf16(ldfrag(Sb + (16 * it + fr) * LDB + 32 * s + 8 * fq), ldfrag(VT + (16 * wave + fr) * ML_TP + 8 * ((4 * s + fq) ^ ((2 * wave + (fr >> 3)) & 7))), acc, 0, 0, 0);
+          const f32x4 qn4 = *(const LAS f32x4*)(qn + 16 * it + 4 * fq), em4 = *(const LAS f32x4*)(emt + 16 * it + 4 * fq);
+          const f32x4 rs0 = *(const LAS f32x4*)(rsum + 16 * it + 4 * fq), rs1 = *(const LAS f32x4*)(rsum + 64 + 16 * it + 4 * fq);
 #pragma unroll
           for (int r = 0; r < 4; ++r) {
             const int t = 16 * it + 4 * fq + r;
-            const float den = wo[t] * qn[t] + rsum[t * 4] + rsum[t * 4 + 1];
-            const float hv = acc[r] * __builtin_amdgcn_rcpf(fmaxf(fabsf(den), emt[t]));
+            const float den = w4[r] * qn4[r] + rs0[r] + rs1[r];
+            const float hv = acc[r] * __builtin_amdgcn_rcpf(fmaxf(fabsf(den), em4[r]));
             Hf[t * ML_HP + 16 * wave + fr] = hv;
             float sq = hv * hv;
-            sq += __shfl_xor(sq, 1); sq += __shfl_xor(sq, 2); sq += __shfl_xor(sq, 4); sq += __shfl_xor(sq, 8);
+            sq = sum16_first(sq);
             p2[it][r] = sq;
           }
         }
@@ -1577,15 +1690,18 @@
     if (MODE == 1) {
       const int t = tid >> 3, e0 = (tid & 7) * 16;
       if (t < ntok) {
-        float ps = 0.f;
-#pragma unroll
-        for (int w = 0; w < 8; ++w) ps += part[t * 8 + w];
+        float ps;
+        { const f32x4 pa = *(const LAS f32x4*)(part + t * 8), pb = *(const LAS f32x4*)(part + t * 8 + 4); ps = ((pa[0] + pa[1]) + (pa[2] + pa[3])) + ((pb[0] + pb[1]) + (pb[2] + pb[3])); }
         const float rs = rsqrtf(ps * (1.f / 128.f) + RMS_EPS);
         const size_t row = (size_t)ml_row(seq, tau0 + t);
         float og[16]; unpack8(og0, og); unpack8(og1, og + 8);
         float o[16];
 #pragma unroll
-        for (int i = 0; i < 16; ++i) o[i] = Hf[t * ML_HP + e0 + i] * rs * cwl[1280 + e0 + i] * sigmoidf_(og[i]);
+        for (int i4 = 0; i4 < 4; ++i4) {
+          const f32x4 hq = *(const LAS f32x4*)(Hf + t * ML_HP + e0 + 4 * i4), nq = *(const LAS f32x4*)(cwl + 1280 + e0 + 4 * i4);
+#pragma unroll
+          for (int i = 0; i < 4; ++i) o[4 * i4 + i] = hq[i] * rs * nq[i] * sigmoidf_(og[4 * i4 + i]);
+        }
         u32x4 w; w.x = pk2(o[0], o[1]); w.y = pk2(o[2], o[3]); w.z = pk2(o[4], o[5]); w.w = pk2(o[6], o[7]);
         GAS bf16_t* mx = (GAS bf16_t*)p.out + row * DM + 512 + hd * 128 + e0;
         *(u32x4*)mx = w;
@@ -1626,20 +1742,32 @@
 }
 
 
-__device__ __forceinline__ void gates_pass(const Ctx p, int l, unsigned* flag, unsigned need) {
+__device__ __forceinline__ void gates_pass(const Ctx p, int l, unsigned* flag, unsigned need, LAS unsigned char* lds) {
   const int tid = opaque_tid(p.wv), lane = tid & 63, wave = tid >> 6, fr = lane & 15, fq = lane >> 4;
+  constexpr int NBLK = R_TOT / 16, WP = DM + 8;
+  if (p.bid * 8 >= NBLK) return;
+  LAS bf16_t* Wl = (LAS bf16_t*)lds;
+  {
+    const GAS bf16_t* W = (const GAS bf16_t*)(p.ws + WS_WIN) + ((size_t)l * NINP + 3840) * DM;
+#pragma unroll
+    for (int i = 0; i < 4; ++i) { const int idx = tid + 512 * i, row = idx >> 7, ch = idx & 127; *(LAS u32x4*)(Wl + row * WP + 8 * ch) = *(const GAS u32x4*)(W + (size_t)row * DM + 8 * ch); }
+  }
+  __syncthreads();
   const int blk = p.bid * 8 + wave;
-  if (blk >= R_TOT / 16) return;
+  if (blk >= NBLK) return;
   if (blk >= R_SAMP / 16 && need) {
     unsigned sp = 0;
     while ((unsigned)__builtin_amdgcn_readfirstlane(__hip_atomic_load(flag, __ATOMIC_RELAXED, __HIP_MEMORY_SCOPE_AGENT)) < need) { __builtin_amdgcn_s_sleep(2); if (++sp > (1u << 22)) break; }
     __builtin_amdgcn_fence(__ATOMIC_ACQUIRE, "agent");
   }
   const GAS bf16_t* X = (const GAS bf16_t*)(p.ws + WS_XB0) + (size_t)(16 * blk + fr) * DM + 8 * fq;
-  const GAS bf16_t* W = (const GAS bf16_t*)(p.ws + WS_WIN) + ((size_t)l * NINP + 3840 + fr) * DM + 8 * fq;
+  bf16x8 xa[32];
+#pragma unroll
+  for (int s = 0; s < 32; ++s) xa[s] = *(const GAS bf16x8*)(X + 32 * s);
+  __builtin_amdgcn_sched_barrier(0);
   f32x4 acc = (f32x4){0.f, 0.f, 0.f, 0.f};
-#pragma unroll 8
-  for (int s = 0; s < DM / 32; ++s) acc = __builtin_amdgcn_mfma_f32_16x16x32_bf16(*(const GAS bf16x8*)(W + 32 * s), *(const GAS bf16x8*)(X + 32 * s), acc, 0, 0, 0);
+#pragma unroll
+  for (int s = 0; s < 32; ++s) acc = __builtin_amdgcn_mfma_f32_16x16x32_bf16(*(const LAS bf16x8*)(Wl + fr * WP + 32 * s + 8 * fq), xa[s], acc, 0, 0, 0);
   if (fq < 2) {
     const int row = 16 * blk + fr;
     const float rs = row_rstd((const GAS float*)(p.ws + WS_SS) + (size_t)(2 * l) * MPAD * 4, row);
@@ -1782,8 +1910,8 @@
   for (int rep = 0; rep < 1 + PROBE_PRO; ++rep) { phase_prologue(p, lds); __syncthreads(); }
 #endif
   if (threadIdx.x < 35) ((const float**)(p.ws + WS_TAB))[threadIdx.x] = p.in[threadIdx.x];
-  grid.sync();
   Ctx cx0; cx0.out = (GAS float*)p.out; cx0.ws = (GAS unsigned char*)p.ws; cx0.in = (const gcf_t GAS*)(p.ws + WS_TAB); cx0.wv = __builtin_amdgcn_readfirstlane(threadIdx.x >> 6); cx0.bid = blockIdx.x; cx0.nblk = gridDim.x; cx0.pad_ = 0;
+  if (p.ph_lo) grid.sync(); else GSYNC();
 #pragma unroll 1
   for (int l0 = 0; l0 < DEPTH; ++l0) {
     {
@@ -1791,12 +1919,24 @@
       unsigned* flag = (unsigned*)ws + XF_FLAG0 + 64 * (2 * l);
       const unsigned need = l > 0 ? 16u : 0u;
       if (l > 0 && c >= G - 16) convert_special<false>(cx, (const GAS float*)(ws + WS_SLAB_OUT), 4, Xb1, Xb0, ss + (size_t)(2 * l) * MPAD * 4, flag, nullptr);
+      if (l == 0) {
+        constexpr int NIN = (MPAD / 256) * (3840 / 256);
+        const int lo = NIN % G;
+        const int tidq = opaque_tid(cx.wv), waveq = tidq >> 6, laneq = tidq & 63;
+        if (lo && c >= lo) {
+          convert_weights(cx.in[11], cx.in[10], cx.in[28], cx.in[30], cx.in[29], cx.in[33], ws, 0, WI_IN, WI_IN + WI_P0, (c - lo) * 8 + waveq, (G - lo) * 8, (LAS float*)lds, laneq);
+          __syncthreads();
+        } else if (!lo) {
+          convert_weights(cx.in[11], cx.in[10], cx.in[28], cx.in[30], cx.in[29], cx.in[33], ws, 0, WI_IN, WI_IN + WI_P0, c * 8 + waveq, G * 8, (LAS float*)lds, laneq);
+          __syncthreads();
+        }
+      }
       pg8::Gemm g{(const bf16_t*)Xb0, (const bf16_t*)(ws + WS_WIN) + (size_t)l * NINP * DM, MPAD, 3840, DM, DM};
       pg8::WaitOrder S; S.init(MPAD, 3840, DM, G, c); S.flag = flag; S.need = need; S.wv = cx.wv;
       pg8::EpiScaleBf16 E{BIG, PLD, PLD, ss + (size_t)(2 * l) * MPAD * 4};
       for (int rep = 0; rep < 1 + PROBE_GEMM; ++rep)
       pg8::gemm_phase<pg8::EpiScaleBf16, pg8::WaitOrder>(lds, g, S, E, cx.wv);
-      gates_pass(cx, l, flag, need);
+      gates_pass(cx, l, flag, need, lds);
     }
     GSYNC();
     {
```

Result: faster. 1.483 ms (median of 2 runs) (-10.4%).
